# Optimization experiments

Measured on AMD Instinct MI355X. Metric: run time of the kernel, lower is better.

The kernel has to match this reference:

```python
"""One inference step of a hybrid autoregressive decoder trunk (DEPTH layers, here 1).

Each layer: adaLN modulation from a per-sequence conditioning vector c; sandwich RMSNorm around
the mixer and around the FFN. The mixer uses parallel head groups: one combined input projection
whose columns feed (a) sliding-window grouped-query attention (window 128, learned per-head sinks,
ALiBi distance penalty, banded 128-blocks) and (b) a Mamba-2 SSD mixer (depthwise causal conv on
x/B/C, SiLU, grouped B/C, chunked scan, gated RMSNorm). The two group outputs are concatenated and
passed through one output projection. Channel mixer: dense SwiGLU FFN.

Inputs: x_prompt (BATCH, SEQ, D_MODEL); x_sample (DEC_BATCH, DEC_SEQ, D_MODEL);
  cache_k, cache_v (DEPTH, DEC_BATCH, WBUF, N_KV_HEADS, HEAD_DIM), WBUF = min(WINDOW, PAST_LEN),
    rows for positions PAST_LEN-WBUF .. PAST_LEN-1;
  state_conv (DEPTH, DEC_BATCH, CONV_W-1, CONV_DIM) last pre-conv x/B/C rows;
  state_ssm (DEPTH, DEC_BATCH, N_SSM_HEADS, SSM_HEAD_DIM, D_STATE);
  c_prompt (BATCH, D_MODEL); c_sample (DEC_BATCH, D_MODEL); per-layer weights with leading DEPTH axis.
Returns (y_prompt, y_sample, k_prompt, v_prompt, conv_prompt, ssm_prompt,
         k_sample, v_sample, conv_sample, ssm_sample):
  y_prompt (BATCH, SEQ, D_MODEL); y_sample (DEC_BATCH, DEC_SEQ, D_MODEL);
  k_prompt, v_prompt (DEPTH, BATCH, WBUF, N_KV_HEADS, HEAD_DIM) last WBUF prompt rows;
  conv_prompt (DEPTH, BATCH, CONV_W-1, CONV_DIM); ssm_prompt (DEPTH, BATCH, N_SSM_HEADS, SSM_HEAD_DIM, D_STATE);
  k_sample, v_sample (DEPTH, DEC_BATCH, WBUF, N_KV_HEADS, HEAD_DIM) updated window buffers;
  conv_sample (DEPTH, DEC_BATCH, CONV_W-1, CONV_DIM); ssm_sample (DEPTH, DEC_BATCH, N_SSM_HEADS, SSM_HEAD_DIM, D_STATE).
"""
import math
import jax, jax.numpy as jnp
from jax import lax
import numpy as np

D_MODEL = 2048
BATCH = 1
SEQ = 16384
DEPTH = 1
DEC_BATCH = 128
DEC_SEQ = 1
PAST_LEN = 16384

D_MIX = D_MODEL
ATT_W = D_MIX // 2
HEAD_DIM = 64
N_HEADS = ATT_W // HEAD_DIM
N_KV_HEADS = 4
Q_PER_KV = N_HEADS // N_KV_HEADS
WINDOW = 128
ATT_BLOCK = WINDOW
SSM_W = D_MIX - ATT_W
SSM_HEAD_DIM = 64
N_SSM_HEADS = SSM_W // SSM_HEAD_DIM
N_SSM_GROUPS = 2
SSM_HEADS_PER_GROUP = N_SSM_HEADS // N_SSM_GROUPS
D_STATE = 128
CONV_W = 4
CONV_DIM = SSM_W + 2 * N_SSM_GROUPS * D_STATE
SSD_CHUNK = 128
D_FF = -(-8 * D_MODEL // (3 * 256)) * 256
IN_W = ATT_W + 2 * N_KV_HEADS * HEAD_DIM + SSM_W + CONV_DIM + N_SSM_HEADS
EPS = 1e-6


def _rmsnorm(x, g):
    xf = x.astype(jnp.float32)
    y = xf * lax.rsqrt(jnp.mean(xf * xf, axis=-1, keepdims=True) + EPS)
    return (y * g.astype(jnp.float32)).astype(x.dtype)


def _alibi_slopes():
    s = 2.0 ** (-8.0 * np.arange(1, N_HEADS + 1) / N_HEADS)
    return jnp.asarray(s.astype(np.float32)).reshape(N_KV_HEADS, Q_PER_KV)


def _sink_attend(q, k, v, dist, valid, sinks):
    f32 = jnp.float32
    s = jnp.einsum('...tkgd,...skd->...kgts', q.astype(f32), k.astype(f32)) * (HEAD_DIM ** -0.5)
    s = s - _alibi_slopes()[:, :, None, None] * dist[..., None, None, :, :].astype(f32)
    s = jnp.where(valid[..., None, None, :, :], s, -jnp.inf)
    sink = sinks.astype(f32)[:, :, None, None]
    m = jnp.maximum(jnp.max(s, axis=-1, keepdims=True), sink)
    p = jnp.exp(s - m)
    denom = jnp.sum(p, axis=-1, keepdims=True) + jnp.exp(sink - m)
    return jnp.einsum('...kgts,...skd->...tkgd', p / denom, v.astype(f32))


def _attn_prompt(q, k, v, sinks):
    b, L = q.shape[:2]
    nb = L // ATT_BLOCK
    qb = q.reshape(b, nb, ATT_BLOCK, N_KV_HEADS, Q_PER_KV, HEAD_DIM)

    def with_prev(z):
        z = z.reshape(b, nb, ATT_BLOCK, N_KV_HEADS, HEAD_DIM)
        prev = jnp.pad(z[:, :-1], ((0, 0), (1, 0), (0, 0), (0, 0), (0, 0)))
        return jnp.concatenate([prev, z], axis=2)

    a = jnp.arange(ATT_BLOCK)[:, None]
    j = jnp.arange(2 * ATT_BLOCK)[None, :]
    dist = a + ATT_BLOCK - j
    blk = jnp.arange(nb)[:, None, None]
    valid = (dist >= 0) & (dist < WINDOW) & ((blk > 0) | (j >= ATT_BLOCK))
    o = _sink_attend(qb, with_prev(k), with_prev(v), dist[None], valid, sinks)
    return o.reshape(b, L, ATT_W)


def _attn_sample(q, k, v, past_k, past_v, sinks):
    db, L = q.shape[:2]
    wb = past_k.shape[1]
    kk = jnp.concatenate([past_k.astype(k.dtype), k], axis=1)
    vv = jnp.concatenate([past_v.astype(v.dtype), v], axis=1)
    dist = jnp.arange(L)[:, None] + wb - jnp.arange(wb + L)[None, :]
    valid = (dist >= 0) & (dist < WINDOW)
    o = _sink_attend(q, kk, vv, dist, valid, sinks)
    return o.reshape(db, L, ATT_W), kk[:, L:], vv[:, L:]


def _causal_conv(xbc, prefix, w, b):
    L = xbc.shape[1]
    xp = jnp.concatenate([prefix.astype(xbc.dtype), xbc], axis=1)
    y = sum(xp[:, i:i + L] * w[i] for i in range(CONV_W)) + b
    return jax.nn.silu(y), xp[:, L:]


def _ssd(x, dt, a, bmat, cmat, h0):
    b, L = x.shape[:2]
    T = min(SSD_CHUNK, L)
    pad = -(-L // T) * T - L
    if pad:
        x = jnp.pad(x, ((0, 0), (0, pad), (0, 0), (0, 0)))
        dt = jnp.pad(dt, ((0, 0), (0, pad), (0, 0)))
        bmat = jnp.pad(bmat, ((0, 0), (0, pad), (0, 0), (0, 0)))
        cmat = jnp.pad(cmat, ((0, 0), (0, pad), (0, 0), (0, 0)))
    Lp = L + pad
    nc = Lp // T
    G, R, P, N = N_SSM_GROUPS, SSM_HEADS_PER_GROUP, SSM_HEAD_DIM, D_STATE
    X = (x * dt[..., None]).reshape(b, nc, T, G, R, P)
    acum = jnp.cumsum((dt * a).reshape(b, nc, T, G, R), axis=2)
    Bc = bmat.reshape(b, nc, T, G, N)
    Cc = cmat.reshape(b, nc, T, G, N)
    acum_t = jnp.moveaxis(acum, 2, -1)
    seg = acum_t[..., :, None] - acum_t[..., None, :]
    causal = jnp.tril(jnp.ones((T, T), dtype=bool))
    lmat = jnp.exp(jnp.where(causal, seg, -jnp.inf))
    cb = jnp.einsum('bclgn,bcsgn->bcgls', Cc, Bc)
    y_diag = jnp.einsum('bcgrls,bcsgrp->bclgrp', cb[:, :, :, None] * lmat, X)
    decay_end = jnp.exp(acum[:, :, -1:] - acum)
    chunk_states = jnp.einsum('bclgn,bclgrp->bcgrpn', Bc, X * decay_end[..., None])
    chunk_decay = jnp.exp(acum[:, :, -1])

    def step(h, inp):
        s_c, d_c = inp
        return h * d_c[..., None, None] + s_c, h

    h_final, h_prev = lax.scan(step, h0.reshape(b, G, R, P, N),
                               (jnp.moveaxis(chunk_states, 1, 0), jnp.moveaxis(chunk_decay, 1, 0)))
    h_prev = jnp.moveaxis(h_prev, 0, 1)
    y_off = jnp.einsum('bclgn,bcgrpn->bclgrp', Cc, h_prev) * jnp.exp(acum)[..., None]
    y = (y_diag + y_off).reshape(b, Lp, N_SSM_HEADS, P)[:, :L]
    return y, h_final.reshape(b, N_SSM_HEADS, P, N)


def _mixer(u, past_k, past_v, conv_prefix, h0, w_in, attn_sinks, g_attn_out, conv_w, conv_b,
           dt_bias, a_log, d_skip, g_ssm_out, w_out):
    f32 = jnp.float32
    b, L, _ = u.shape
    kv_w = N_KV_HEADS * HEAD_DIM
    cuts = [ATT_W, ATT_W + kv_w, ATT_W + 2 * kv_w, ATT_W + 2 * kv_w + SSM_W,
            ATT_W + 2 * kv_w + SSM_W + CONV_DIM]
    q, k, v, z, xbc, dt_raw = jnp.split(u @ w_in, cuts, axis=-1)
    q = q.reshape(b, L, N_KV_HEADS, Q_PER_KV, HEAD_DIM)
    k = k.reshape(b, L, N_KV_HEADS, HEAD_DIM)
    v = v.reshape(b, L, N_KV_HEADS, HEAD_DIM)
    sinks = attn_sinks.reshape(N_KV_HEADS, Q_PER_KV)
    if past_k is None:
        att = _attn_prompt(q, k, v, sinks)
        wbuf = min(WINDOW, L)
        new_k, new_v = k[:, L - wbuf:], v[:, L - wbuf:]
    else:
        att, new_k, new_v = _attn_sample(q, k, v, past_k, past_v, sinks)
    att = _rmsnorm(att.astype(u.dtype), g_attn_out)
    xbc, new_conv = _causal_conv(xbc, conv_prefix, conv_w, conv_b)
    gn = N_SSM_GROUPS * D_STATE
    xs, bm, cm = jnp.split(xbc, [SSM_W, SSM_W + gn], axis=-1)
    xs = xs.astype(f32).reshape(b, L, N_SSM_HEADS, SSM_HEAD_DIM)
    dt = jax.nn.softplus(dt_raw.astype(f32) + dt_bias.astype(f32))
    a = -jnp.exp(a_log.astype(f32))
    y, h_new = _ssd(xs, dt, a,
                    bm.astype(f32).reshape(b, L, N_SSM_GROUPS, D_STATE),
                    cm.astype(f32).reshape(b, L, N_SSM_GROUPS, D_STATE),
                    h0.astype(f32))
    y = y + d_skip.astype(f32)[:, None] * xs
    y = y.reshape(b, L, SSM_W) * jax.nn.silu(z.astype(f32))
    ssm = _rmsnorm(y, g_ssm_out).astype(u.dtype)
    out = jnp.concatenate([att, ssm], axis=-1) @ w_out
    return out, new_k, new_v, new_conv, h_new


def _layer(x, c, past_k, past_v, conv_prefix, h0, w_ada, b_ada, g_pre_mix, g_post_mix, w_in,
           attn_sinks, g_attn_out, conv_w, conv_b, dt_bias, a_log, d_skip, g_ssm_out, w_out,
           g_pre_ffn, g_post_ffn, w_gate, w_up, w_down):
    mod = (jax.nn.silu(c) @ w_ada + b_ada)[:, None, :]
    sh1, sc1, gt1, sh2, sc2, gt2 = jnp.split(mod, 6, axis=-1)
    u = _rmsnorm(x, g_pre_mix) * (1 + sc1) + sh1
    mix, nk, nv, nconv, nh = _mixer(u, past_k, past_v, conv_prefix, h0, w_in, attn_sinks,
                                    g_attn_out, conv_w, conv_b, dt_bias, a_log, d_skip,
                                    g_ssm_out, w_out)
    x = x + gt1 * _rmsnorm(mix, g_post_mix)
    u = _rmsnorm(x, g_pre_ffn) * (1 + sc2) + sh2
    f = (jax.nn.silu(u @ w_gate) * (u @ w_up)) @ w_down
    x = x + gt2 * _rmsnorm(f, g_post_ffn)
    return x, nk, nv, nconv, nh


def setup_inputs(seed: int = 0) -> dict:
    key = jax.random.key(seed)
    ks = iter(jax.random.split(key, 40))
    f32 = jnp.float32

    def nrm(shape, scale):
        return jax.random.normal(next(ks), shape, f32) * scale

    def gain(shape):
        return 1.0 + nrm(shape, 0.02)

    wbuf = min(WINDOW, PAST_LEN)
    dt0 = jnp.exp(jax.random.uniform(next(ks), (DEPTH, N_SSM_HEADS), f32,
                                     math.log(1e-3), math.log(1e-1)))
    return {
        'x_prompt': nrm((BATCH, SEQ, D_MODEL), 1.0),
        'x_sample': nrm((DEC_BATCH, DEC_SEQ, D_MODEL), 1.0),
        'cache_k': nrm((DEPTH, DEC_BATCH, wbuf, N_KV_HEADS, HEAD_DIM), 1.0),
        'cache_v': nrm((DEPTH, DEC_BATCH, wbuf, N_KV_HEADS, HEAD_DIM), 1.0),
        'state_conv': nrm((DEPTH, DEC_BATCH, CONV_W - 1, CONV_DIM), 1.0),
        'state_ssm': nrm((DEPTH, DEC_BATCH, N_SSM_HEADS, SSM_HEAD_DIM, D_STATE), 0.5),
        'c_prompt': nrm((BATCH, D_MODEL), 1.0),
        'c_sample': nrm((DEC_BATCH, D_MODEL), 1.0),
        'w_ada': nrm((DEPTH, D_MODEL, 6 * D_MODEL), 0.5 * D_MODEL ** -0.5),
        'b_ada': nrm((DEPTH, 6 * D_MODEL), 0.01),
        'g_pre_mix': gain((DEPTH, D_MODEL)),
        'g_post_mix': gain((DEPTH, D_MODEL)),
        'w_in': nrm((DEPTH, D_MODEL, IN_W), D_MODEL ** -0.5),
        'attn_sinks': nrm((DEPTH, N_HEADS), 1.0),
        'g_attn_out': gain((DEPTH, ATT_W)),
        'conv_w': nrm((DEPTH, CONV_W, CONV_DIM), CONV_W ** -0.5),
        'conv_b': nrm((DEPTH, CONV_DIM), 0.02),
        'dt_bias': dt0 + jnp.log(-jnp.expm1(-dt0)),
        'a_log': jnp.log(jax.random.uniform(next(ks), (DEPTH, N_SSM_HEADS), f32, 1.0, 16.0)),
        'd_skip': 1.0 + nrm((DEPTH, N_SSM_HEADS), 0.1),
        'g_ssm_out': gain((DEPTH, SSM_W)),
        'w_out': nrm((DEPTH, D_MIX, D_MODEL), D_MIX ** -0.5),
        'g_pre_ffn': gain((DEPTH, D_MODEL)),
        'g_post_ffn': gain((DEPTH, D_MODEL)),
        'w_gate': nrm((DEPTH, D_MODEL, D_FF), D_MODEL ** -0.5),
        'w_up': nrm((DEPTH, D_MODEL, D_FF), D_MODEL ** -0.5),
        'w_down': nrm((DEPTH, D_FF, D_MODEL), D_FF ** -0.5),
    }


def reference(x_prompt, x_sample, cache_k, cache_v, state_conv, state_ssm, c_prompt, c_sample,
              w_ada, b_ada, g_pre_mix, g_post_mix, w_in, attn_sinks, g_attn_out, conv_w, conv_b,
              dt_bias, a_log, d_skip, g_ssm_out, w_out, g_pre_ffn, g_post_ffn, w_gate, w_up, w_down):
    weights = (w_ada, b_ada, g_pre_mix, g_post_mix, w_in, attn_sinks, g_attn_out, conv_w, conv_b,
               dt_bias, a_log, d_skip, g_ssm_out, w_out, g_pre_ffn, g_post_ffn, w_gate, w_up, w_down)
    yp, ys = x_prompt, x_sample
    bp = x_prompt.shape[0]
    kp_l, vp_l, cp_l, hp_l, ks_l, vs_l, cs_l, hs_l = [], [], [], [], [], [], [], []
    for l in range(DEPTH):
        lw = [w[l] for w in weights]
        conv0 = jnp.zeros((bp, CONV_W - 1, CONV_DIM), yp.dtype)
        h0 = jnp.zeros((bp, N_SSM_HEADS, SSM_HEAD_DIM, D_STATE), jnp.float32)
        yp, kp, vp, cp, hp = _layer(yp, c_prompt, None, None, conv0, h0, *lw)
        ys, ksm, vsm, csm, hsm = _layer(ys, c_sample, cache_k[l], cache_v[l], state_conv[l],
                                        state_ssm[l], *lw)
        kp_l.append(kp); vp_l.append(vp); cp_l.append(cp); hp_l.append(hp)
        ks_l.append(ksm); vs_l.append(vsm); cs_l.append(csm); hs_l.append(hsm)
    k_prompt = jnp.stack(kp_l).astype(cache_k.dtype)
    v_prompt = jnp.stack(vp_l).astype(cache_v.dtype)
    conv_prompt = jnp.stack(cp_l).astype(state_conv.dtype)
    ssm_prompt = jnp.stack(hp_l).astype(state_ssm.dtype)
    k_sample = jnp.stack(ks_l).astype(cache_k.dtype)
    v_sample = jnp.stack(vs_l).astype(cache_v.dtype)
    conv_sample = jnp.stack(cs_l).astype(state_conv.dtype)
    ssm_sample = jnp.stack(hs_l).astype(state_ssm.dtype)
    return (yp, ys, k_prompt, v_prompt, conv_prompt, ssm_prompt,
            k_sample, v_sample, conv_sample, ssm_sample)
```

## Files before the change

### kernel.hip

```cpp
#include <hip/hip_runtime.h>
#include <cstdio>
#include <cstdint>

#ifndef MK_N_LAUNCHES
#define MK_N_LAUNCHES 1
#endif

#ifndef PROBE_MASK
#define PROBE_MASK 0u
#endif
#ifndef PROBE_SUB
#define PROBE_SUB 0u
#endif
#define LAS __attribute__((address_space(3)))
#define GAS __attribute__((address_space(1)))
typedef unsigned short bf16;
typedef short bf16x8 __attribute__((ext_vector_type(8)));
typedef float f32x2 __attribute__((ext_vector_type(2)));
typedef float f32x4 __attribute__((ext_vector_type(4)));
typedef float f32x16 __attribute__((ext_vector_type(16)));
typedef unsigned u32x2 __attribute__((ext_vector_type(2)));
typedef unsigned u32x4 __attribute__((ext_vector_type(4)));
typedef __bf16 bf16x2_t __attribute__((ext_vector_type(2)));
typedef int i32x4 __attribute__((ext_vector_type(4)));

constexpr int DM = 2048;
constexpr int LP = 16384;
constexpr int NB = 128;
constexpr int MT = LP + NB;
constexpr int MP = 16640;
constexpr int INW = 4112;
constexpr int NPROJ = 4096;
constexpr int DFF = 5632;
constexpr int CONVD = 1536;
constexpr float EPS = 1e-6f;
constexpr float LOG2E = 1.4426950408889634f;
constexpr int C_Q = 0, C_K = 1024, C_V = 1280, C_Z = 1536, C_X = 2560, C_B = 3584, C_C = 3840;
constexpr size_t PSLAB = (size_t)16384 * 64;
constexpr size_t PBC0 = (size_t)3584 * 16384;
__host__ __device__ __forceinline__ size_t proj_q(int head) { return (size_t)head * PSLAB; }
__host__ __device__ __forceinline__ size_t proj_k(int kvh) { return (size_t)(16 + kvh) * PSLAB; }
__host__ __device__ __forceinline__ size_t proj_v(int kvh) { return (size_t)(20 + kvh) * PSLAB; }
__host__ __device__ __forceinline__ size_t proj_z(int h) { return (size_t)(24 + h) * PSLAB; }
__host__ __device__ __forceinline__ size_t proj_x(int h) { return (size_t)(40 + h) * PSLAB; }
__host__ __device__ __forceinline__ size_t proj_b(int g) { return PBC0 + (size_t)g * 2 * PSLAB; }
__host__ __device__ __forceinline__ size_t proj_c(int g) { return PBC0 + (size_t)(2 + g) * 2 * PSLAB; }
constexpr size_t O_Y = 0, O_KP = 33816576, O_VP = 33849344, O_CP = 33882112, O_HP = 33886720, O_KS = 34017792, O_VS = 38212096, O_CS = 42406400, O_HS = 42996224;

constexpr size_t MiB = 1u << 20;
constexpr size_t WS_CTL = 0, CTL_ZERO_BYTES = 1 * MiB;
constexpr size_t WS_DT = 1 * MiB;
constexpr size_t WS_SSQA = WS_DT + (size_t)MT * 16 * 4;
constexpr size_t WS_SSQS = WS_SSQA + (size_t)MT * 16 * 4;
constexpr size_t WS_SSQ2 = WS_SSQS + (size_t)MT * 16 * 4;
constexpr size_t WS_SSQ2S = WS_SSQ2 + (size_t)LP * 32 * 4;
constexpr size_t WS_SSQ4 = WS_SSQ2S + 65536;
constexpr size_t WS_SSQ4S = WS_SSQ4 + (size_t)LP * 32 * 4;
constexpr size_t WS_DECAY = WS_SSQ4S + 65536;
constexpr size_t WS_WDT = WS_DECAY + 8192;
static_assert(WS_WDT + 131072 <= 8 * MiB + 524288, "small arrays");
constexpr size_t WS_MODF = 8 * MiB + 524288;
constexpr size_t WS_TAIL = 12 * MiB + 786432;
static_assert(WS_MODF + (size_t)129 * 8192 * 4 <= WS_TAIL && WS_TAIL + (size_t)256 * 4096 * 4 <= 17 * MiB, "ws head");
constexpr size_t WS_MODP = 17 * MiB;
constexpr size_t WS_WIN = 66 * MiB;
constexpr size_t WS_WOUT = 82 * MiB;
constexpr size_t WS_WGU = 90 * MiB;
constexpr size_t WS_WD = 134 * MiB;
constexpr size_t WS_U = 156 * MiB;
constexpr size_t WS_F = 333 * MiB;
constexpr size_t WS_U8 = 156 * MiB;
constexpr size_t WS_WGU8 = 189 * MiB;
constexpr size_t WS_ASC = 512 * 1024;
constexpr size_t WS_WSC = 640 * 1024;
constexpr size_t WS_ASC1 = 896 * 1024;
constexpr size_t WS_WSC1 = 976 * 1024;
constexpr size_t WS_U18 = 351 * MiB;
constexpr size_t WS_WIN8 = 416 * MiB;
constexpr size_t WS_HSC = 704 * 1024;
constexpr size_t WS_WSCD = 832 * 1024;
constexpr size_t WS_WD8 = 66 * MiB;
constexpr size_t WS_H8 = 90 * MiB;
static_assert(WS_H8 + (size_t)MT * DFF <= 189 * MiB && WS_WD8 + (size_t)DM * DFF <= 90 * MiB, "int8 overlays");
constexpr size_t WS_PROJ = 221 * MiB;
constexpr size_t WS_X1 = 221 * MiB;
constexpr size_t WS_MIXOUT = 286 * MiB;
constexpr size_t WS_H = 333 * MiB;
constexpr size_t WS_MIX = 351 * MiB;
constexpr size_t WS_STATES = 416 * MiB;
constexpr size_t WS_HPREV = 480 * MiB;
constexpr size_t WS_END = 512 * MiB;
static_assert(WS_H + (size_t)MT * DFF * 2 <= WS_END && WS_MIXOUT + (size_t)MT * DM * 2 <= WS_MIX && WS_X1 + (size_t)MT * DM * 2 <= WS_MIXOUT && WS_PROJ + (size_t)MT * NPROJ * 2 <= WS_MIX && WS_MODP + (size_t)8 * 129 * 12288 * 4 <= WS_WIN, "ws map");
constexpr int CW_BAR = 4096;

constexpr int RING_BYTES = 131072;
constexpr int TBL_OFF = RING_BYTES;
constexpr int P1PRM_OFF = RING_BYTES;
constexpr int LDSCTL_OFF = RING_BYTES + 16384, MISC_OFF = LDSCTL_OFF + 320;
constexpr int LDS_BYTES = 147456 + 512;

#define LDS_WAIT() asm volatile("s_waitcnt lgkmcnt(0)" ::: "memory")
#define VM_WAIT() asm volatile("s_waitcnt vmcnt(0)" ::: "memory")
__device__ __forceinline__ unsigned cvtpk(float lo, float hi) { f32x2 v = {lo, hi}; bf16x2_t b = __builtin_convertvector(v, bf16x2_t); return __builtin_bit_cast(unsigned, b); }
__device__ __forceinline__ unsigned pack_i8(float a, float b, float c, float d) {
    const int ia = (int)__builtin_rintf(fminf(fmaxf(a, -127.f), 127.f)), ib = (int)__builtin_rintf(fminf(fmaxf(b, -127.f), 127.f));
    const int ic = (int)__builtin_rintf(fminf(fmaxf(c, -127.f), 127.f)), id = (int)__builtin_rintf(fminf(fmaxf(d, -127.f), 127.f));
    return (unsigned)(ia & 255) | ((unsigned)(ib & 255) << 8) | ((unsigned)(ic & 255) << 16) | ((unsigned)(id & 255) << 24);
}
__device__ __forceinline__ float bflo(unsigned u) { return __uint_as_float(u << 16); }
__device__ __forceinline__ float bfhi(unsigned u) { return __uint_as_float(u & 0xffff0000u); }
__device__ __forceinline__ float silu_f(float x) { return x * __builtin_amdgcn_rcpf(1.f + __expf(-x)); }
__device__ __forceinline__ float wave_sum(float v) {
#pragma unroll
    for (int o = 1; o < 64; o <<= 1) v += __shfl_xor(v, o);
    return v;
}
__device__ __forceinline__ float wave_max(float v) {
#pragma unroll
    for (int o = 1; o < 64; o <<= 1) v = fmaxf(v, __shfl_xor(v, o));
    return v;
}

namespace pg8 {
typedef unsigned short bf16_t;
constexpr int BM = 256, BK = 64, HALF = 128, HTB = HALF * BK * 2, STAGE_BYTES = 8 * HTB, NXCD = 8, WGM = 8;
__host__ __device__ __forceinline__ int lds_byte(int r, int c) { const int st = (r >> 4) * 2 + (c >> 5), rr = r & 15, cc = c & 31, ob = rr * 64 + cc * 2; return st * 1024 + (ob ^ (((ob >> 9) & 1) << 5)); }
__host__ __device__ __forceinline__ void stage_rc(int b, int& R, int& C) { const int st = b / 1024, sb = b % 1024, swz = sb ^ (((sb >> 9) & 1) << 5); R = (st >> 1) * 16 + swz / 64; C = (st & 1) * 32 + (swz % 64) / 2; }
__host__ __device__ __forceinline__ int perm32(int rho) { const int n = rho >> 4, i = rho & 15; return 8 * (i >> 2) + 4 * n + (i & 3); }
struct Unit { int pm, pn; };
struct Gemm { const bf16_t* A; const bf16_t* Bt; int M, N, K; unsigned long long nmap; };
struct StaticOrder {
    int nM, nN, nwg, G, c, wgm;
    __host__ __device__ void init(int M, int N, int G_, int c_, int wgm_ = WGM) { nM = M / BM; nN = N / BM; nwg = nM * nN; G = G_; c = c_; wgm = wgm_; }
    __host__ __device__ bool next(int i, Unit& u) const {
        const long L = (long)i * G + c; if (L >= nwg) return false;
        int wgid = (int)L; { const int q = nwg / NXCD, r = nwg % NXCD, xcd = wgid % NXCD, off = wgid / NXCD; wgid = (xcd < r ? xcd * (q + 1) : r * (q + 1) + (xcd - r) * q) + off; }
        const int nig = wgm * nN, gid = wgid / nig, fm = gid * wgm, gsz = (nM - fm) < wgm ? (nM - fm) : wgm;
        u.pm = fm + ((wgid % nig) % gsz); u.pn = (wgid % nig) / gsz; return true;
    }
};


template <bool I8_>
struct EpiProj {
    static constexpr bool MID = false;
    bf16_t* O; int ldc; float* tail; const float* asc; const float* wsc;
    __device__ __forceinline__ void begin(const Unit&, int, LAS unsigned char*) const {}
    __device__ __forceinline__ void mid(f32x4 (&)[2][2][4][2], int, int, int, LAS unsigned char*) const {}
    __device__ __forceinline__ void operator()(const f32x4 (&acc)[2][2][4][2], const Unit& u, int, int wr, int wc, int fr, int fq, LAS unsigned char*) const {
        const int row0 = u.pm * BM + wr * 64 + fr, col0 = u.pn * BM + wc * 32 + 8 * fq;
#pragma unroll
        for (int ai = 0; ai < 2; ++ai)
#pragma unroll
            for (int m = 0; m < 4; ++m) {
                const int row = row0 + ai * HALF + m * 16;
#pragma unroll
                for (int bj = 0; bj < 2; ++bj) {
                    const int col = col0 + bj * HALF;
                    f32x4 v0, v1;
                    if (I8_) { const float sa = asc[row]; const f32x4 w0 = *(const f32x4*)(wsc + col), w1 = *(const f32x4*)(wsc + col + 4);
                      const i32x4 i0 = __builtin_bit_cast(i32x4, acc[ai][bj][m][0]), i1 = __builtin_bit_cast(i32x4, acc[ai][bj][m][1]);
#pragma unroll
                      for (int j = 0; j < 4; ++j) { v0[j] = (float)i0[j] * (sa * w0[j]); v1[j] = (float)i1[j] * (sa * w1[j]); } }
                    else { v0 = acc[ai][bj][m][0]; v1 = acc[ai][bj][m][1]; }
                    u32x4 w; w.x = cvtpk(v0[0], v0[1]); w.y = cvtpk(v0[2], v0[3]); w.z = cvtpk(v1[0], v1[1]); w.w = cvtpk(v1[2], v1[3]);
                    bf16_t* dst = (col < 3584) ? O + (size_t)(col >> 6) * PSLAB + (size_t)row * 64 + (col & 63)
                                               : O + PBC0 + (size_t)((col - 3584) >> 7) * 2 * PSLAB + (size_t)row * 128 + (col & 127);
                    *(u32x4*)dst = w;
                    if (u.pm == 63 && ai == 1) { float* tp = tail + (size_t)(row - (LP - 128)) * NPROJ + col0 + bj * HALF; *(f32x4*)tp = v0; *(f32x4*)(tp + 4) = v1; }
                }
            }
    }
};
struct EpiSwiGLU {
    static constexpr bool MID = false;
    bf16_t* O; int ldc; const float* asc; const float* wsc;
    __device__ __forceinline__ void begin(const Unit&, int, LAS unsigned char*) const {}
    __device__ __forceinline__ void mid(f32x4 (&)[2][2][4][2], int, int, int, LAS unsigned char*) const {}
    __device__ __forceinline__ void operator()(const f32x4 (&acc)[2][2][4][2], const Unit& u, int, int wr, int wc, int fr, int fq, LAS unsigned char*) const {
        const int row0 = u.pm * BM + wr * 64 + fr, col0 = u.pn * HALF + wc * 32 + 8 * fq;
#pragma unroll
        for (int ai = 0; ai < 2; ++ai)
#pragma unroll
            for (int m = 0; m < 4; ++m) {
                bf16_t* rowp = O + (size_t)(row0 + ai * HALF + m * 16) * ldc + col0;
                const float sa = asc[row0 + ai * HALF + m * 16];
                float h[8];
#pragma unroll
                for (int n = 0; n < 2; ++n) {
                    const int wr0 = u.pn * BM + wc * 32 + 8 * fq + 4 * n;
                    const f32x4 sg = *(const f32x4*)(wsc + wr0), su = *(const f32x4*)(wsc + wr0 + HALF);
                    const i32x4 gi = __builtin_bit_cast(i32x4, acc[ai][0][m][n]), ui = __builtin_bit_cast(i32x4, acc[ai][1][m][n]);
#pragma unroll
                    for (int j = 0; j < 4; ++j) { const float g = (float)gi[j] * (sa * sg[j]), up = (float)ui[j] * (sa * su[j]); h[n * 4 + j] = silu_f(g) * up; }
                }
                u32x4 w; w.x = cvtpk(h[0], h[1]); w.y = cvtpk(h[2], h[3]); w.z = cvtpk(h[4], h[5]); w.w = cvtpk(h[6], h[7]);
                *(u32x4*)rowp = w;
            }
    }
};
template <bool MID_, bool I8_ = false>
struct EpiRowSsq {
    static constexpr bool MID = MID_;
    bf16_t* O; int ldc; float* ssq; const float* ssqa; const float* ssqs; const float* asc; const float* wsc;
    __device__ __forceinline__ void begin(const Unit& u, int ui, LAS unsigned char* lds) const {
        if (MID_) {
            const int tid = threadIdx.x;
            if (tid < 256) {
                const int row = u.pm * BM + tid;
                const f32x4* pa = (const f32x4*)(ssqa + (size_t)row * 16); const f32x4* ps = (const f32x4*)(ssqs + (size_t)row * 16);
                float sa = 0.f, ss = 0.f;
#pragma unroll
                for (int i = 0; i < 4; ++i) { const f32x4 a = pa[i], s = ps[i]; sa += (a[0] + a[1]) + (a[2] + a[3]); ss += (s[0] + s[1]) + (s[2] + s[3]); }
                const float ra = 1.0f / sqrtf(sa * (1.0f / 1024.0f) + EPS), rs = 1.0f / sqrtf(ss * (1.0f / 1024.0f) + EPS);
                LAS f32x2* T = (LAS f32x2*)(lds + TBL_OFF) + (ui & 1) * 256;
                T[tid] = (f32x2){ra / rs, rs};
            }
        }
    }
    __device__ __forceinline__ void mid(f32x4 (&acc)[2][2][4][2], int ui, int wr, int fr, LAS unsigned char* lds) const {
        if (MID_) {
            const LAS f32x2* T = (const LAS f32x2*)(lds + TBL_OFF) + (ui & 1) * 256;
#pragma unroll
            for (int ai = 0; ai < 2; ++ai)
#pragma unroll
                for (int m = 0; m < 4; ++m) { const float r = T[ai * HALF + wr * 64 + m * 16 + fr].x;
#pragma unroll
                    for (int bj = 0; bj < 2; ++bj)
#pragma unroll
                        for (int n = 0; n < 2; ++n) acc[ai][bj][m][n] = acc[ai][bj][m][n] * r; }
        }
    }
    __device__ __forceinline__ void operator()(const f32x4 (&acc)[2][2][4][2], const Unit& u, int ui, int wr, int wc, int fr, int fq, LAS unsigned char* lds) const {
        const LAS f32x2* T = (const LAS f32x2*)(lds + TBL_OFF) + (ui & 1) * 256;
        const int col0 = u.pn * BM + wc * 32 + 8 * fq;
#pragma unroll
        for (int ai = 0; ai < 2; ++ai)
#pragma unroll
            for (int m = 0; m < 4; ++m) {
                const int rt = ai * HALF + wr * 64 + m * 16 + fr, row = u.pm * BM + rt;
                float sc = 1.f; if (MID_) sc = T[rt].y;
                bf16_t* rowp = O + (size_t)row * ldc + col0; float q = 0.f;
#pragma unroll
                for (int bj = 0; bj < 2; ++bj) {
                    f32x4 v0, v1;
                    if (I8_) { const float sa = asc[row]; const f32x4 w0 = *(const f32x4*)(wsc + col0 + bj * HALF), w1 = *(const f32x4*)(wsc + col0 + bj * HALF + 4);
                        const i32x4 i0 = __builtin_bit_cast(i32x4, acc[ai][bj][m][0]), i1 = __builtin_bit_cast(i32x4, acc[ai][bj][m][1]);
#pragma unroll
                        for (int j = 0; j < 4; ++j) { v0[j] = (float)i0[j] * (sa * w0[j]); v1[j] = (float)i1[j] * (sa * w1[j]); } }
                    else { v0 = acc[ai][bj][m][0] * sc; v1 = acc[ai][bj][m][1] * sc; }
                    q += (v0[0] * v0[0] + v0[1] * v0[1]) + (v0[2] * v0[2] + v0[3] * v0[3]) + (v1[0] * v1[0] + v1[1] * v1[1]) + (v1[2] * v1[2] + v1[3] * v1[3]);
                    u32x4 w; w.x = cvtpk(v0[0], v0[1]); w.y = cvtpk(v0[2], v0[3]); w.z = cvtpk(v1[0], v1[1]); w.w = cvtpk(v1[2], v1[3]);
                    *(u32x4*)(rowp + bj * HALF) = w;
                }
                q += __shfl_xor(q, 16); q += __shfl_xor(q, 32);
                if (fq == 0) ssq[(size_t)row * 32 + u.pn * 4 + wc] = q;
            }
    }
};

template <class Epi, bool ALIGN_EPI = true, bool I8 = false>
__device__ __forceinline__ void gemm_phase(LAS unsigned char* lds, const Gemm g, const StaticOrder& S, const Epi& E) {
    const int tid = threadIdx.x, wid = __builtin_amdgcn_readfirstlane(tid >> 6), lane = tid & 63, wr = wid >> 2, wc = wid & 3, fr = lane & 15, fq = lane >> 4;
    const int K = g.K, nt = K / BK;
    unsigned voffA[2], voffB[2];
#pragma unroll
    for (int i = 0; i < 2; ++i) { int R, C; stage_rc(tid * 16 + i * 8192, R, C); const int Rb = (R & ~31) + perm32(R & 31);
        voffA[i] = (unsigned)(R * K + C) * 2u; voffB[i] = (unsigned)(Rb * K + C) * 2u; }
    const size_t kstep = (size_t)(BK * 2);
    const size_t hstep = (size_t)HALF * K * 2;
    const size_t tstep = 2 * hstep;
    const unsigned ldsw = (unsigned)wid * 1024u;
    const int aoff = lds_byte(wr * 64 + fr, fq * 8), boff = lds_byte(wc * 32 + fr, fq * 8);
#define PG8_SA(b, h) (((b) * 2 + (h)) * HTB)
#define PG8_SB(b, h) ((4 + (b) * 2 + (h)) * HTB)
#define PG8_STAGE(bufoff, gbase, voff) do { _Pragma("unroll") for (int _i = 0; _i < 2; ++_i) \
        __builtin_amdgcn_global_load_lds((const unsigned*)((const char*)(gbase) + (voff)[_i]), (LAS unsigned*)(lds + (bufoff) + ldsw + _i * 8192), 16, 0, 0); } while (0)
#define PG8_LDA(dst, b, h) do { _Pragma("unroll") for (int m = 0; m < 4; ++m) _Pragma("unroll") for (int k = 0; k < 2; ++k) dst[m][k] = *(const LAS bf16x8*)(lds + PG8_SA(b, h) + aoff + m * 2048 + k * 1024); } while (0)
#define PG8_LDB(dst, b, h) do { _Pragma("unroll") for (int n = 0; n < 2; ++n) _Pragma("unroll") for (int k = 0; k < 2; ++k) dst[n][k] = *(const LAS bf16x8*)(lds + PG8_SB(b, h) + boff + n * 2048 + k * 1024); } while (0)
#define PG8_MMA(ai, bj, At, Bt) do { __builtin_amdgcn_s_setprio(1); _Pragma("unroll") for (int m = 0; m < 4; ++m) _Pragma("unroll") for (int n = 0; n < 2; ++n) _Pragma("unroll") for (int k = 0; k < 2; ++k) \
        { if constexpr (I8) acc[ai][bj][m][n] = __builtin_bit_cast(f32x4, __builtin_amdgcn_mfma_i32_16x16x64_i8(__builtin_bit_cast(i32x4, Bt[n][k]), __builtin_bit_cast(i32x4, At[m][k]), __builtin_bit_cast(i32x4, acc[ai][bj][m][n]), 0, 0, 0)); \
          else acc[ai][bj][m][n] = __builtin_amdgcn_mfma_f32_16x16x32_bf16(Bt[n][k], At[m][k], acc[ai][bj][m][n], 0, 0, 0); } __builtin_amdgcn_s_setprio(0); } while (0)
#define PG8_WAIT_V(n) asm volatile("s_waitcnt vmcnt(" #n ")" ::: "memory")
#define PG8_WAIT_L(n) asm volatile("s_waitcnt lgkmcnt(" #n ")" ::: "memory")
#define PG8_BAR __builtin_amdgcn_s_barrier()
#define PG8_SCHED __builtin_amdgcn_sched_barrier(0)
    Unit cur, nxt; int ui = 0;
    if (!S.next(0, cur)) return;
    f32x4 acc[2][2][4][2];
#pragma unroll
    for (int a = 0; a < 2; ++a)
#pragma unroll
        for (int b = 0; b < 2; ++b)
#pragma unroll
            for (int m = 0; m < 4; ++m)
#pragma unroll
                for (int n = 0; n < 2; ++n) acc[a][b][m][n] = (f32x4){0.f, 0.f, 0.f, 0.f};
    bf16x8 At[4][2], B0[2][2], B1[2][2];
    const unsigned long long nmap = g.nmap;
#define PG8_PN(u_) (nmap ? (int)((nmap >> (4 * (u_).pn)) & 15ull) : (u_).pn)
    cur.pn = PG8_PN(cur);
    const char* cA = (const char*)g.A + (size_t)cur.pm * tstep; const char* cB = (const char*)g.Bt + (size_t)cur.pn * tstep;
    E.begin(cur, 0, lds);
    PG8_STAGE(PG8_SB(0, 0), cB, voffB); PG8_STAGE(PG8_SB(0, 1), cB + hstep, voffB); PG8_STAGE(PG8_SA(0, 0), cA, voffA); PG8_STAGE(PG8_SA(0, 1), cA + hstep, voffA);
    if (wr == 1) PG8_BAR;
    PG8_WAIT_V(2); PG8_BAR;
    PG8_STAGE(PG8_SB(1, 0), cB + kstep, voffB); PG8_STAGE(PG8_SA(1, 0), cA + kstep, voffA); PG8_STAGE(PG8_SB(1, 1), cB + hstep + kstep, voffB);
    PG8_WAIT_V(6); PG8_BAR;
    for (;;) {
        const bool has_next = S.next(ui + 1, nxt); if (has_next) nxt.pn = PG8_PN(nxt);
        const char* nA = has_next ? (const char*)g.A + (size_t)nxt.pm * tstep : cA; const char* nB = has_next ? (const char*)g.Bt + (size_t)nxt.pn * tstep : cB;
        for (int t = 0; t < nt; t += 2) {
            const bool last = (t == nt - 2);
            const char* a1 = cA + (size_t)(t + 1) * kstep;
            const char* a2 = last ? nA : cA + (size_t)(t + 2) * kstep; const char* b2 = last ? nB : cB + (size_t)(t + 2) * kstep;
            const char* a3 = a2 + kstep; const char* b3 = b2 + kstep;
            if constexpr (Epi::MID) { if (t == (nt >> 1)) E.mid(acc, ui, wr, fr, lds); }
            PG8_LDB(B0, 0, 0); PG8_LDB(B1, 0, 1); PG8_SCHED; PG8_LDA(At, 0, 0); PG8_STAGE(PG8_SA(1, 1), a1 + hstep, voffA);
            PG8_WAIT_V(8); PG8_WAIT_L(0); PG8_BAR; PG8_MMA(0, 0, At, B0); PG8_MMA(0, 1, At, B1); PG8_BAR; PG8_SCHED;
            PG8_LDA(At, 0, 1); PG8_STAGE(PG8_SB(0, 0), b2, voffB); PG8_STAGE(PG8_SB(0, 1), b2 + hstep, voffB); PG8_STAGE(PG8_SA(0, 0), a2, voffA);
            PG8_WAIT_V(8); PG8_WAIT_L(0); PG8_BAR; PG8_MMA(1, 0, At, B0); PG8_MMA(1, 1, At, B1); PG8_BAR; PG8_SCHED;
            PG8_LDB(B0, 1, 0); PG8_LDB(B1, 1, 1); PG8_SCHED; PG8_LDA(At, 1, 0); PG8_STAGE(PG8_SA(0, 1), a2 + hstep, voffA);
            PG8_WAIT_V(8); PG8_WAIT_L(0); PG8_BAR; PG8_MMA(0, 0, At, B0); PG8_MMA(0, 1, At, B1); PG8_BAR; PG8_SCHED;
            PG8_LDA(At, 1, 1); PG8_STAGE(PG8_SB(1, 0), b3, voffB); PG8_STAGE(PG8_SB(1, 1), b3 + hstep, voffB); PG8_STAGE(PG8_SA(1, 0), a3, voffA);
            PG8_WAIT_V(8); PG8_WAIT_L(0); PG8_BAR; PG8_MMA(1, 0, At, B0); PG8_MMA(1, 1, At, B1); PG8_BAR; PG8_SCHED;
        }
        if constexpr (ALIGN_EPI) { if (wr == 0) PG8_BAR; }
        E(acc, cur, ui, wr, wc, fr, fq, lds);
        if (!has_next) break;
#pragma unroll
        for (int a = 0; a < 2; ++a)
#pragma unroll
            for (int b = 0; b < 2; ++b)
#pragma unroll
                for (int m = 0; m < 4; ++m)
#pragma unroll
                    for (int n = 0; n < 2; ++n) acc[a][b][m][n] = (f32x4){0.f, 0.f, 0.f, 0.f};
        cur = nxt; cA = nA; cB = nB; ++ui;
        E.begin(cur, ui, lds);
        if constexpr (ALIGN_EPI) { if (wr == 1) PG8_BAR; }
    }
    PG8_WAIT_V(0);
    if constexpr (!ALIGN_EPI) { if (wr == 0) PG8_BAR; }
    PG8_BAR;
#undef PG8_PN
#undef PG8_SA
#undef PG8_SB
#undef PG8_STAGE
#undef PG8_LDA
#undef PG8_LDB
#undef PG8_MMA
#undef PG8_WAIT_V
#undef PG8_WAIT_L
#undef PG8_BAR
#undef PG8_SCHED
}
}

#define RLX_AGENT __ATOMIC_RELAXED, __HIP_MEMORY_SCOPE_AGENT
#define XB_TMO      128
#define XB_XCNT(j)  (256  + 64 * (j))
#define XB_XSUB(j)  (1280 + 64 * (j))
#define XB_XGEN(j)  (2304 + 64 * (j))
#define XB_TOP      3328
#define XB_TOPGEN   3392
#define XCD_BAR_WORDS 3456
#define XB_SPIN_CAP (1u << 22)
__device__ __forceinline__ unsigned xb_ld(unsigned* p)              { return __hip_atomic_load(p, __ATOMIC_RELAXED, __HIP_MEMORY_SCOPE_AGENT); }
__device__ __forceinline__ unsigned xb_add(unsigned* p, unsigned v) { return __hip_atomic_fetch_add(p, v, __ATOMIC_RELAXED, __HIP_MEMORY_SCOPE_AGENT); }
__device__ __forceinline__ unsigned xb_xcc_id() { return (unsigned)__builtin_amdgcn_s_getreg((3 << 11) | 20) & 0xFu; }
#define XB_SPIN(cond, bar) do { unsigned _sp = 0; while (cond) { __builtin_amdgcn_s_sleep(1); \
    if ((++_sp & 255u) == 0u) { if (xb_ld(&(bar)[XB_TMO])) break; if (_sp > XB_SPIN_CAP) { atomicAdd(&(bar)[XB_TMO], 1u); break; } } } } while (0)
struct XcdBarrier { unsigned* bar; unsigned x; volatile LAS unsigned* st; };
__device__ __forceinline__ XcdBarrier xcd_barrier_post(unsigned* bar, volatile LAS unsigned* st) {
    XcdBarrier b; b.bar = bar; b.x = xb_xcc_id(); b.st = st;
    if (threadIdx.x == 0) (void)xb_add(&bar[XB_XCNT(b.x)], 1u);
    return b;
}
__device__ __forceinline__ void xcd_barrier_complete(unsigned* bar, unsigned x, unsigned& nloc, unsigned& nx) {
    const unsigned G = gridDim.x * gridDim.y * gridDim.z;
    unsigned sum, cnt, mine, sp = 0u;
    for (;;) {
        sum = 0u; cnt = 0u; mine = 0u;
#pragma unroll
        for (unsigned j = 0; j < 16; ++j) { const unsigned c = xb_ld(&bar[XB_XCNT(j)]); sum += c; cnt += (c > 0u) ? 1u : 0u; mine = (j == x) ? c : mine; }
        if (sum == G) break;
        __builtin_amdgcn_s_sleep(1);
        if ((++sp & 255u) == 0u) { if (xb_ld(&bar[XB_TMO])) break; if (sp > XB_SPIN_CAP) { atomicAdd(&bar[XB_TMO], 1u); break; } }
    }
    nloc = mine > 0u ? mine : 1u; nx = cnt > 0u ? cnt : 1u;
}
__device__ __forceinline__ void xcd_barrier(const XcdBarrier& b) {
    asm volatile("s_waitcnt vmcnt(0)" ::: "memory");
    __syncthreads();
    if (threadIdx.x == 0) {
        unsigned* bar = b.bar;
        __builtin_amdgcn_s_waitcnt(0);
        unsigned nloc = b.st[0], nx = b.st[1];
        if (nloc == 0u) { xcd_barrier_complete(bar, b.x, nloc, nx); b.st[0] = nloc; b.st[1] = nx; }
        const unsigned old = xb_add(&bar[XB_XSUB(b.x)], 1u);
        const unsigned gen = old / nloc;
        if (old + 1u == (gen + 1u) * nloc) {
            __builtin_amdgcn_fence(__ATOMIC_RELEASE, "agent");
            asm volatile("s_waitcnt vmcnt(0)" ::: "memory");
            const unsigned og = xb_add(&bar[XB_TOP], 1u);
            const unsigned tg = og / nx;
            if (og + 1u == (tg + 1u) * nx) xb_add(&bar[XB_TOPGEN], 1u);
            else XB_SPIN(xb_ld(&bar[XB_TOPGEN]) == tg, bar);
            __builtin_amdgcn_fence(__ATOMIC_ACQUIRE, "agent");
            xb_add(&bar[XB_XGEN(b.x)], 1u);
            asm volatile("s_waitcnt vmcnt(0)" ::: "memory");
        } else {
            XB_SPIN(xb_ld(&bar[XB_XGEN(b.x)]) == gen, bar);
            __builtin_amdgcn_fence(__ATOMIC_ACQUIRE, "agent");
            asm volatile("s_waitcnt vmcnt(0)" ::: "memory");
        }
    }
    __syncthreads();
}

struct Frame {
    LAS unsigned char* lds;
    int tid, lane, wave, G, bid;
    const float *xp, *xs, *cache_k, *cache_v, *state_conv, *state_ssm, *c_prompt, *c_sample, *w_ada, *b_ada, *g_pre_mix, *g_post_mix, *w_in, *sinks, *g_att,
        *conv_w, *conv_b, *dt_bias, *a_log, *d_skip, *g_ssm, *w_out, *g_pre_ffn, *g_post_ffn, *w_gate, *w_up, *w_down;
    float* out;
    signed char *U8, *Wgu8, *H8, *Wd8, *Win8, *U18; float *ASC, *WSC, *HSC, *WSCD, *ASC1, *WSC1;
    bf16 *X1, *WinT, *WoutT, *WguT, *WdT, *U, *PROJ, *MIX, *MIXOUT, *HB, *FB, *HPREV;
    float *MODP, *MODF, *DT, *SSQA, *SSQS, *SSQ2, *SSQ4, *SSQ2S, *SSQ4S, *TAIL, *DECAY, *WDT; bf16* STATES;
};

struct TrItem { const float* src; bf16* dst; int ldw, ldt; };
constexpr int TI_IN = 4096, TI_OUT = 2048, TI_G = 5632, TI_U = 5632, TI_D = 5632;
__device__ __forceinline__ TrItem tr_decode(const Frame& F, int it) {
    TrItem t;
    if (it < TI_IN) { const int kb = it >> 7, nb = it & 127; t.src = F.w_in + (size_t)(64 * kb) * INW + 32 * nb; t.ldw = INW; t.dst = F.WinT + (size_t)(32 * nb) * DM + 64 * kb; t.ldt = DM; return t; } it -= TI_IN;
    if (it < TI_OUT) { const int kb = it >> 6, nb = it & 63; t.src = F.w_out + (size_t)(64 * kb) * DM + 32 * nb; t.ldw = DM; t.dst = F.WoutT + (size_t)(32 * nb) * DM + 64 * kb; t.ldt = DM; return t; } it -= TI_OUT;
    if (it < TI_G) { const int kb = it / 176, nb = it % 176, n0 = 32 * nb; t.src = F.w_gate + (size_t)(64 * kb) * DFF + n0; t.ldw = DFF; t.dst = F.WguT + (size_t)((n0 >> 7) * 256 + (n0 & 127)) * DM + 64 * kb; t.ldt = DM; return t; } it -= TI_G;
    if (it < TI_U) { const int kb = it / 176, nb = it % 176, n0 = 32 * nb; t.src = F.w_up + (size_t)(64 * kb) * DFF + n0; t.ldw = DFF; t.dst = F.WguT + (size_t)((n0 >> 7) * 256 + 128 + (n0 & 127)) * DM + 64 * kb; t.ldt = DM; return t; } it -= TI_U;
    { const int kb = it >> 6, nb = it & 63; t.src = F.w_down + (size_t)(64 * kb) * DM + 32 * nb; t.ldw = DM; t.dst = F.WdT + (size_t)(32 * nb) * DFF + 64 * kb; t.ldt = DFF; return t; }
}
__device__ __forceinline__ void tr_load(const TrItem& t, int lane, float (&tv)[32]) {
    const float* p = t.src + (size_t)(lane >> 5) * t.ldw + (lane & 31);
#pragma unroll
    for (int i = 0; i < 32; ++i) tv[i] = __builtin_nontemporal_load(p + (size_t)(2 * i) * t.ldw);
}
__device__ __forceinline__ void tr_store(const TrItem& t, int lane, const float (&tv)[32], LAS float* scr) {
#pragma unroll
    for (int i = 0; i < 32; ++i) { const int kk = 2 * i + (lane >> 5); scr[kk * 33 + (lane & 31)] = tv[i]; }
    LDS_WAIT(); asm volatile("" ::: "memory");
    const int c = lane & 7;
#pragma unroll
    for (int j = 0; j < 4; ++j) { const int n = (lane >> 3) + 8 * j; const LAS float* s = scr + (8 * c) * 33 + n;
        u32x4 o; o.x = cvtpk(s[0 * 33], s[1 * 33]); o.y = cvtpk(s[2 * 33], s[3 * 33]); o.z = cvtpk(s[4 * 33], s[5 * 33]); o.w = cvtpk(s[6 * 33], s[7 * 33]);
        *(u32x4*)(t.dst + (size_t)n * t.ldt + 8 * c) = o; }
    LDS_WAIT(); asm volatile("" ::: "memory");
}
__device__ __forceinline__ void transpose_range(Frame& F, int base, int first, int end, int step, LAS float* scr) {
    int it = first; if (it >= end) return;
    float ta[32], tb[32];
    TrItem ia = tr_decode(F, base + it), ib = ia;
    tr_load(ia, F.lane, ta);
#pragma unroll 1
    for (; it < end; it += 2 * step) {
        const int i1 = it + step, i2 = i1 + step;
        if (i1 < end) { ib = tr_decode(F, base + i1); tr_load(ib, F.lane, tb); }
        tr_store(ia, F.lane, ta, scr);
        if (i2 < end) { ia = tr_decode(F, base + i2); tr_load(ia, F.lane, ta); }
        if (i1 < end) tr_store(ib, F.lane, tb, scr);
    }
}
__device__ __forceinline__ void mod_kslab(Frame& F, int vb, int cs0, int ncs) {
    LAS unsigned char* lds = F.lds;
    const int tid = F.tid, lane = F.lane, w = F.wave, fr = lane & 15, fq = lane >> 4, nf = w & 3, kh = w >> 2;
    const int kslab = vb & 7, cgroup = vb >> 3, k0 = kslab * 256;
#pragma unroll 3
    for (int i = 0; i < 9; ++i) {
        const int id = tid + 512 * i, row = id >> 5, ch = id & 31;
        f32x4 a = (f32x4){0.f, 0.f, 0.f, 0.f}, b = a;
        if (row <= 128) { const float* src = (row < 128 ? F.c_sample + (size_t)row * DM : F.c_prompt) + k0 + 8 * ch; a = *(const f32x4*)src; b = *(const f32x4*)(src + 4); }
        u32x4 o; o.x = cvtpk(a[0] / (1.f + __expf(-a[0])), a[1] / (1.f + __expf(-a[1]))); o.y = cvtpk(a[2] / (1.f + __expf(-a[2])), a[3] / (1.f + __expf(-a[3])));
        o.z = cvtpk(b[0] / (1.f + __expf(-b[0])), b[1] / (1.f + __expf(-b[1]))); o.w = cvtpk(b[2] / (1.f + __expf(-b[2])), b[3] / (1.f + __expf(-b[3])));
        *(LAS u32x4*)(lds + row * 512 + ((ch ^ (row & 15)) * 16)) = o;
    }
    __syncthreads();
    LAS unsigned char* tile = lds + 73728 + w * 2048;
    LAS f32x4* red = (LAS f32x4*)(lds + 90112);
    float* outp = F.MODP + (size_t)kslab * 129 * 12288;
    const float* wbase = F.w_ada + (size_t)(k0 + kh * 128 + (lane >> 2)) * 12288 + (lane & 3) * 4 + 16 * nf;
    f32x4 wv[4][2], wn[4][2];
    const int csb = cs0 + cgroup * ncs;
    { const float* wp = wbase + csb * 64;
#pragma unroll
      for (int sx = 0; sx < 4; ++sx) { wn[sx][0] = __builtin_nontemporal_load((const f32x4*)(wp + (size_t)(32 * sx) * 12288)); wn[sx][1] = __builtin_nontemporal_load((const f32x4*)(wp + (size_t)(32 * sx + 16) * 12288)); } }
#pragma unroll 1
    for (int u = 0; u < ncs; ++u) {
        const int n0 = (csb + u) * 64 + 16 * nf;
#pragma unroll
        for (int sx = 0; sx < 4; ++sx) { wv[sx][0] = wn[sx][0]; wv[sx][1] = wn[sx][1]; }
        if (u + 1 < ncs) { const float* wp = wbase + (csb + u + 1) * 64;
#pragma unroll
            for (int sx = 0; sx < 4; ++sx) { wn[sx][0] = __builtin_nontemporal_load((const f32x4*)(wp + (size_t)(32 * sx) * 12288)); wn[sx][1] = __builtin_nontemporal_load((const f32x4*)(wp + (size_t)(32 * sx + 16) * 12288)); } }
        f32x4 acc[9];
#pragma unroll
        for (int i = 0; i < 9; ++i) acc[i] = (f32x4){0.f, 0.f, 0.f, 0.f};
#pragma unroll
        for (int sp = 0; sp < 2; ++sp) {
#pragma unroll
            for (int t = 0; t < 2; ++t) { const int sx = 2 * sp + t; LAS unsigned char* tb = tile + t * 1024;
                *(LAS u32x2*)(tb + (lane >> 2) * 32 + (lane & 3) * 8) = (u32x2){cvtpk(wv[sx][0][0], wv[sx][0][1]), cvtpk(wv[sx][0][2], wv[sx][0][3])};
                *(LAS u32x2*)(tb + (16 + (lane >> 2)) * 32 + (lane & 3) * 8) = (u32x2){cvtpk(wv[sx][1][0], wv[sx][1][1]), cvtpk(wv[sx][1][2], wv[sx][1][3])}; }
            LDS_WAIT();
#pragma unroll
            for (int t = 0; t < 2; ++t) { const int sx = 2 * sp + t; const LAS unsigned char* tb = tile + t * 1024;
                unsigned e[8];
#pragma unroll
                for (int j = 0; j < 8; ++j) e[j] = *(const LAS unsigned short*)(tb + (8 * fq + j) * 32 + fr * 2);
                const u32x4 bw = (u32x4){e[0] | (e[1] << 16), e[2] | (e[3] << 16), e[4] | (e[5] << 16), e[6] | (e[7] << 16)};
                const bf16x8 bfrag = __builtin_bit_cast(bf16x8, bw);
                const int chunk = kh * 16 + 4 * sx + fq;
#pragma unroll
                for (int mf = 0; mf < 9; ++mf) { const bf16x8 af = *(const LAS bf16x8*)(lds + (16 * mf + fr) * 512 + ((chunk ^ fr) * 16));
                    acc[mf] = __builtin_amdgcn_mfma_f32_16x16x32_bf16(bfrag, af, acc[mf], 0, 0, 0); } }
            LDS_WAIT();
        }
        if (kh == 1) {
#pragma unroll
            for (int mf = 0; mf < 9; ++mf) red[(nf * 9 + mf) * 64 + lane] = acc[mf];
        }
        __syncthreads();
        if (kh == 0) {
#pragma unroll
            for (int mf = 0; mf < 9; ++mf) { const int m = 16 * mf + fr; const f32x4 o = acc[mf] + red[(nf * 9 + mf) * 64 + lane];
                if (m < 129) *(f32x4*)(outp + (size_t)m * 12288 + n0 + 4 * fq) = o; }
        }
        __syncthreads();
    }
}
__device__ __forceinline__ f32x4 mod4(const Frame& F, int mrow, int idx4) {
    f32x4 s = ((const f32x4*)F.b_ada)[idx4];
    const f32x4* p = (const f32x4*)F.MODP + (size_t)mrow * 3072 + idx4;
#pragma unroll
    for (int k = 0; k < 8; ++k) s += __builtin_nontemporal_load(p + (size_t)k * 129 * 3072);
    return s;
}
__device__ __forceinline__ void ph0(Frame& F) {
    const int gt = F.bid * 512 + F.tid, NT = F.G * 512;
    for (int i = gt; i < 16 * DM; i += NT) { const int h = i & 15, k = i >> 4; F.WDT[h * DM + k] = F.w_in[(size_t)k * INW + NPROJ + h]; }
    for (int vb = F.bid; vb < 256; vb += F.G) mod_kslab(F, vb, 0, 2);
    LAS float* scr = (LAS float*)(F.lds + F.wave * 16384);
    transpose_range(F, 0, F.bid * 8 + F.wave, TI_IN + TI_OUT, F.G * 8, scr);
}
__device__ __forceinline__ void prep_late(Frame& F) {
    for (int vb = F.bid; vb < 256; vb += F.G) mod_kslab(F, vb, 64, 4);
    LAS float* scr = (LAS float*)(F.lds + F.wave * 16384);
    transpose_range(F, TI_IN + TI_OUT, F.bid * 8 + F.wave, TI_G + TI_U + TI_D, F.G * 8, scr);
    __syncthreads();
}

template <int NCH>
__device__ __forceinline__ void quant_row(const bf16* src, signed char* dst, float* scale_out, int lane) {
    const u32x4* s4 = (const u32x4*)src; u32x4 v[NCH]; float amax = 0.f;
#pragma unroll
    for (int j = 0; j < NCH; ++j) { v[j] = __builtin_nontemporal_load(s4 + lane + 64 * j);
#pragma unroll
        for (int e = 0; e < 4; ++e) amax = fmaxf(amax, fmaxf(fabsf(bflo(v[j][e])), fabsf(bfhi(v[j][e])))); }
    amax = fmaxf(wave_max(amax), 1e-30f);
    const float qs = 127.0f / amax;
    if (lane == 0) *scale_out = amax * (1.0f / 127.0f);
    u32x2* d = (u32x2*)dst;
#pragma unroll
    for (int j = 0; j < NCH; ++j) d[lane + 64 * j] = (u32x2){pack_i8(bflo(v[j].x) * qs, bfhi(v[j].x) * qs, bflo(v[j].y) * qs, bfhi(v[j].y) * qs), pack_i8(bflo(v[j].z) * qs, bfhi(v[j].z) * qs, bflo(v[j].w) * qs, bfhi(v[j].w) * qs)};
}
__device__ __forceinline__ void row_load8(const float* p, int lane, f32x4 (&x)[8]) {
    const f32x4* xr = (const f32x4*)p;
#pragma unroll
    for (int j = 0; j < 8; ++j) x[j] = __builtin_nontemporal_load(xr + lane + 64 * j);
}
__device__ __forceinline__ void dt_from_row(const Frame& F, int r, const f32x4 (&v)[8], const LAS f32x4* W4) {
    const int lane = F.lane;
    float p[16];
#pragma unroll
    for (int h = 0; h < 16; ++h) p[h] = 0.f;
#pragma unroll
    for (int j = 0; j < 8; ++j) {
#pragma unroll
        for (int hg = 0; hg < 2; ++hg) {
            f32x4 w[8];
#pragma unroll
            for (int i = 0; i < 8; ++i) w[i] = W4[(hg * 8 + i) * 512 + lane + 64 * j];
#pragma unroll
            for (int i = 0; i < 8; ++i) p[hg * 8 + i] += (v[j][0] * w[i][0] + v[j][1] * w[i][1]) + (v[j][2] * w[i][2] + v[j][3] * w[i][3]);
            __builtin_amdgcn_sched_barrier(0);
        }
    }
    float q8[8], q4[4], q2[2], q1;
    { const bool up = (lane & 32) != 0;
#pragma unroll
      for (int i = 0; i < 8; ++i) { const float send = up ? p[i] : p[i + 8], keep = up ? p[i + 8] : p[i]; q8[i] = keep + __shfl_xor(send, 32); } }
    { const bool up = (lane & 16) != 0;
#pragma unroll
      for (int i = 0; i < 4; ++i) { const float send = up ? q8[i] : q8[i + 4], keep = up ? q8[i + 4] : q8[i]; q4[i] = keep + __shfl_xor(send, 16); } }
    { const bool up = (lane & 8) != 0;
#pragma unroll
      for (int i = 0; i < 2; ++i) { const float send = up ? q4[i] : q4[i + 2], keep = up ? q4[i + 2] : q4[i]; q2[i] = keep + __shfl_xor(send, 8); } }
    { const bool up = (lane & 4) != 0; const float send = up ? q2[0] : q2[1], keep = up ? q2[1] : q2[0]; q1 = keep + __shfl_xor(send, 4); }
    q1 += __shfl_xor(q1, 2); q1 += __shfl_xor(q1, 1);
    if ((lane & 3) == 0) { const int h = ((lane >> 5) & 1) * 8 + ((lane >> 4) & 1) * 4 + ((lane >> 3) & 1) * 2 + ((lane >> 2) & 1);
        const float x = q1 + F.dt_bias[h]; F.DT[(size_t)r * 16 + h] = x > 20.f ? x : log1pf(expf(x)); }
}
template <bool LDSP>
__device__ __forceinline__ void ph1_proc(const Frame& F, int r, f32x4 (&v)[8], int mrow, const LAS f32x4* W4, const LAS f32x4* PT) {
    const int lane = F.lane; float ss = 0.f;
#pragma unroll
    for (int j = 0; j < 8; ++j) ss += (v[j][0] * v[j][0] + v[j][1] * v[j][1]) + (v[j][2] * v[j][2] + v[j][3] * v[j][3]);
    ss = wave_sum(ss);
    const float rs = 1.0f / sqrtf(ss * (1.0f / DM) + EPS);
    u32x2* orow = (u32x2*)(F.U + (size_t)r * DM);
#pragma unroll
    for (int j = 0; j < 8; ++j) {
        f32x4 pa, pb;
        if (LDSP) { pa = PT[lane + 64 * j]; pb = PT[512 + lane + 64 * j]; }
        else { pa = ((const f32x4*)F.g_pre_mix)[lane + 64 * j] * (mod4(F, mrow, 512 + lane + 64 * j) + 1.0f); pb = mod4(F, mrow, lane + 64 * j); }
        v[j] = (v[j] * rs) * pa + pb; orow[lane + 64 * j] = (u32x2){cvtpk(v[j][0], v[j][1]), cvtpk(v[j][2], v[j][3])};
        if (!LDSP && (j & 1)) asm volatile("" ::: "memory"); }
    if (LDSP) {
        float amax = 0.f;
#pragma unroll
        for (int j = 0; j < 8; ++j) amax = fmaxf(amax, fmaxf(fmaxf(fabsf(v[j][0]), fabsf(v[j][1])), fmaxf(fabsf(v[j][2]), fabsf(v[j][3]))));
        amax = fmaxf(wave_max(amax), 1e-20f);
        const float qs = 127.0f / amax;
        if (lane == 0) F.ASC1[r] = amax * (1.0f / 127.0f);
        unsigned* o8 = (unsigned*)(F.U18 + (size_t)r * DM);
#pragma unroll
        for (int j = 0; j < 8; ++j) o8[lane + 64 * j] = pack_i8(v[j][0] * qs, v[j][1] * qs, v[j][2] * qs, v[j][3] * qs);
    }
    dt_from_row(F, r, v, W4);
}
__device__ __forceinline__ void ph1(Frame& F) {
    LAS f32x4* W4 = (LAS f32x4*)F.lds;
    LAS f32x4* PT = (LAS f32x4*)(F.lds + P1PRM_OFF);
    for (int i = F.tid; i < 16 * 512; i += 512) W4[i] = ((const f32x4*)F.WDT)[i];
    { const int i = F.tid; PT[i] = ((const f32x4*)F.g_pre_mix)[i] * (mod4(F, 128, 512 + i) + 1.0f); PT[512 + i] = mod4(F, 128, i); }
    __syncthreads();
    const int gw = F.bid * 8 + F.wave, NGW = F.G * 8, lane = F.lane;
    {
        f32x4 xa[8], xb[8];
        int r = gw;
        if (r < LP) row_load8(F.xp + (size_t)r * DM, lane, xa);
#pragma unroll 1
        for (; r < LP; r += 2 * NGW) {
            const int r1 = r + NGW, r2 = r1 + NGW;
            if (r1 < LP) row_load8(F.xp + (size_t)r1 * DM, lane, xb);
            ph1_proc<true>(F, r, xa, 128, W4, PT);
            if (r2 < LP) row_load8(F.xp + (size_t)r2 * DM, lane, xa);
            if (r1 < LP) ph1_proc<true>(F, r1, xb, 128, W4, PT);
        }
    }
    for (int n = gw; n < NPROJ; n += NGW) quant_row<4>(F.WinT + (size_t)n * DM, F.Win8 + (size_t)n * DM, F.WSC1 + n, lane);
    for (int r = LP + gw; r < MT; r += NGW) {
        f32x4 v[8];
        row_load8(F.xs + (size_t)(r - LP) * DM, lane, v);
        ph1_proc<false>(F, r, v, r - LP, W4, PT);
    }
}

template <int NCH>
__device__ __forceinline__ void conv_block(const bf16* base, int pitch, bool halo_valid, const float* cw, const float* cb, float (&out)[8][NCH]) {
    float w[4][NCH], b[NCH];
#pragma unroll
    for (int e = 0; e < NCH; e += 4) {
        const f32x4 bb = *(const f32x4*)(cb + e);
#pragma unroll
        for (int q = 0; q < 4; ++q) b[e + q] = bb[q];
#pragma unroll
        for (int i = 0; i < 4; ++i) { const f32x4 ww = *(const f32x4*)(cw + i * CONVD + e);
#pragma unroll
            for (int q = 0; q < 4; ++q) w[i][e + q] = ww[q]; }
    }
#pragma unroll
    for (int tt = 0; tt < 8; ++tt)
#pragma unroll
        for (int e = 0; e < NCH; ++e) out[tt][e] = b[e];
#pragma unroll
    for (int i = 0; i < 11; ++i) {
        float r[NCH];
        if (i < 3 && !halo_valid) {
#pragma unroll
            for (int e = 0; e < NCH; ++e) r[e] = 0.f;
        } else {
            if constexpr (NCH == 8) { const u32x4 q = __builtin_nontemporal_load((const u32x4*)(base + (long)i * pitch));
                r[0] = bflo(q.x); r[1] = bfhi(q.x); r[2] = bflo(q.y); r[3] = bfhi(q.y); r[4] = bflo(q.z); r[5] = bfhi(q.z); r[6] = bflo(q.w); r[7] = bfhi(q.w); }
            else { const u32x2 q = *(const u32x2*)(base + (long)i * pitch); r[0] = bflo(q.x); r[1] = bfhi(q.x); r[2] = bflo(q.y); r[3] = bfhi(q.y); }
        }
#pragma unroll
        for (int tt = 0; tt < 8; ++tt) { const int j = i - tt; if (j >= 0 && j <= 3) {
#pragma unroll
            for (int e = 0; e < NCH; ++e) out[tt][e] += w[j][e] * r[e]; } }
    }
#pragma unroll
    for (int tt = 0; tt < 8; ++tt)
#pragma unroll
        for (int e = 0; e < NCH; ++e) out[tt][e] = silu_f(out[tt][e]);
}
__device__ __forceinline__ void conv8_load(const bf16* base, int pitch, bool halo_valid, u32x4 (&raw)[11]) {
#pragma unroll
    for (int i = 0; i < 11; ++i) { raw[i] = (u32x4){0u, 0u, 0u, 0u}; if (i >= 3 || halo_valid) raw[i] = *(const u32x4*)(base + (long)i * pitch); }
}
__device__ __forceinline__ void conv8_apply(const u32x4 (&raw)[11], const float* cw, const float* cb, float (&out)[8][8]) {
    float w[4][8], b[8];
#pragma unroll
    for (int e = 0; e < 8; e += 4) { const f32x4 bb = *(const f32x4*)(cb + e);
#pragma unroll
        for (int q = 0; q < 4; ++q) b[e + q] = bb[q];
#pragma unroll
        for (int i = 0; i < 4; ++i) { const f32x4 ww = *(const f32x4*)(cw + i * CONVD + e);
#pragma unroll
            for (int q = 0; q < 4; ++q) w[i][e + q] = ww[q]; } }
#pragma unroll
    for (int tt = 0; tt < 8; ++tt)
#pragma unroll
        for (int e = 0; e < 8; ++e) out[tt][e] = b[e];
#pragma unroll
    for (int i = 0; i < 11; ++i) {
        const float r[8] = {bflo(raw[i].x), bfhi(raw[i].x), bflo(raw[i].y), bfhi(raw[i].y), bflo(raw[i].z), bfhi(raw[i].z), bflo(raw[i].w), bfhi(raw[i].w)};
#pragma unroll
        for (int tt = 0; tt < 8; ++tt) { const int j = i - tt; if (j >= 0 && j <= 3) {
#pragma unroll
            for (int e = 0; e < 8; ++e) out[tt][e] += w[j][e] * r[e]; } }
    }
#pragma unroll
    for (int tt = 0; tt < 8; ++tt)
#pragma unroll
        for (int e = 0; e < 8; ++e) out[tt][e] = silu_f(out[tt][e]);
}
__device__ __forceinline__ void conv4_load(const bf16* base, int pitch, bool halo_valid, u32x2 (&raw)[11]) {
#pragma unroll
    for (int i = 0; i < 11; ++i) { raw[i] = (u32x2){0u, 0u}; if (i >= 3 || halo_valid) raw[i] = __builtin_nontemporal_load((const u32x2*)(base + (long)i * pitch)); }
}
__device__ __forceinline__ void conv4_apply(const u32x2 (&raw)[11], const float* cw, const float* cb, float (&out)[8][4]) {
    float w[4][4], b[4];
    { const f32x4 bb = *(const f32x4*)cb;
#pragma unroll
      for (int q = 0; q < 4; ++q) b[q] = bb[q];
#pragma unroll
      for (int i = 0; i < 4; ++i) { const f32x4 ww = *(const f32x4*)(cw + i * CONVD);
#pragma unroll
          for (int q = 0; q < 4; ++q) w[i][q] = ww[q]; } }
#pragma unroll
    for (int tt = 0; tt < 8; ++tt)
#pragma unroll
        for (int e = 0; e < 4; ++e) out[tt][e] = b[e];
#pragma unroll
    for (int i = 0; i < 11; ++i) {
        const float r[4] = {bflo(raw[i].x), bfhi(raw[i].x), bflo(raw[i].y), bfhi(raw[i].y)};
#pragma unroll
        for (int tt = 0; tt < 8; ++tt) { const int j = i - tt; if (j >= 0 && j <= 3) {
#pragma unroll
            for (int e = 0; e < 4; ++e) out[tt][e] += w[j][e] * r[e]; } }
    }
#pragma unroll
    for (int tt = 0; tt < 8; ++tt)
#pragma unroll
        for (int e = 0; e < 4; ++e) out[tt][e] = silu_f(out[tt][e]);
}
__device__ __forceinline__ float chunk_acum(const Frame& F, int c, int h, float& d0, float& d1, float& ac0, float& ac1) {
    const float a = -expf(F.a_log[h]);
    const int t = c * 128 + 2 * F.lane;
    d0 = F.DT[(size_t)t * 16 + h]; d1 = F.DT[(size_t)(t + 1) * 16 + h];
    float v = (d0 + d1) * a;
#pragma unroll
    for (int o = 1; o < 64; o <<= 1) { const float n = __shfl_up(v, o); if (F.lane >= o) v += n; }
    ac1 = v; ac0 = v - d1 * a;
    return __shfl(v, 63);
}

__device__ __forceinline__ void ssd_a_item(Frame& F, int c, int g) {
    LAS unsigned char* lds = F.lds;
    const int lane = F.lane, hh = F.wave, h = g * 8 + hh, t0 = c * 128;
    LAS float* coef = (LAS float*)(lds + 98304) + hh * 128;
    u32x4 rawB[11], rawX[11];
    const int bco = F.tid & 15, bto = (F.tid >> 4) & 15, xco = lane & 3, xto = lane >> 2;
    if (F.tid < 256) conv8_load(F.PROJ + proj_b(g) + (long)(t0 + 8 * bto - 3) * 128 + 8 * bco, 128, (c > 0) || (bto > 0), rawB);
    conv8_load(F.PROJ + proj_x(h) + (long)(t0 + 8 * xto - 3) * 64 + 8 * xco, 64, (c > 0) || (xto > 0), rawX);
    {
        float d0, d1, ac0, ac1; const float tot = chunk_acum(F, c, h, d0, d1, ac0, ac1);
        coef[2 * lane] = d0 * __expf(tot - ac0); coef[2 * lane + 1] = d1 * __expf(tot - ac1);
        if (lane == 0) F.DECAY[c * 16 + h] = __expf(tot);
    }
    if (F.tid < 256) {
        const int co = bco, to = bto; float o[8][8];
        const int ch = 1024 + g * 128 + 8 * co;
        conv8_apply(rawB, F.conv_w + ch, F.conv_b + ch, o);
#pragma unroll
        for (int e = 0; e < 8; ++e) { const int n = 8 * co + e;
            u32x4 w; w.x = cvtpk(o[0][e], o[1][e]); w.y = cvtpk(o[2][e], o[3][e]); w.z = cvtpk(o[4][e], o[5][e]); w.w = cvtpk(o[6][e], o[7][e]);
            *(LAS u32x4*)(lds + n * 256 + ((to ^ (n & 15)) * 16)) = w; }
    }
    __syncthreads();
    LAS unsigned char* xt = lds + 32768 + hh * 8192;
    const int fr = lane & 15, fq = lane >> 4;
#pragma unroll 1
    for (int ph = 0; ph < 2; ++ph) {
        {
            const int co = xco, to = xto; float o[8][8];
            const int ch = h * 64 + 32 * ph + 8 * co;
            conv8_apply(rawX, F.conv_w + ch, F.conv_b + ch, o);
            if (ph == 0) conv8_load(F.PROJ + proj_x(h) + (long)(t0 + 8 * xto - 3) * 64 + 32 + 8 * xco, 64, (c > 0) || (xto > 0), rawX);
            float cf[8];
#pragma unroll
            for (int tt = 0; tt < 8; ++tt) cf[tt] = coef[8 * to + tt];
#pragma unroll
            for (int e = 0; e < 8; ++e) { const int pl = 8 * co + e;
                u32x4 w; w.x = cvtpk(o[0][e] * cf[0], o[1][e] * cf[1]); w.y = cvtpk(o[2][e] * cf[2], o[3][e] * cf[3]); w.z = cvtpk(o[4][e] * cf[4], o[5][e] * cf[5]); w.w = cvtpk(o[6][e] * cf[6], o[7][e] * cf[7]);
                *(LAS u32x4*)(xt + pl * 256 + ((to ^ (pl & 15)) * 16)) = w; }
        }
        LDS_WAIT();
        f32x4 acc[8][2];
#pragma unroll
        for (int nf = 0; nf < 8; ++nf) { acc[nf][0] = (f32x4){0.f, 0.f, 0.f, 0.f}; acc[nf][1] = (f32x4){0.f, 0.f, 0.f, 0.f}; }
#pragma unroll
        for (int ks = 0; ks < 4; ++ks) {
            bf16x8 xb[2];
#pragma unroll
            for (int pf = 0; pf < 2; ++pf) { const int p = 16 * pf + fr; xb[pf] = *(const LAS bf16x8*)(xt + p * 256 + (((4 * ks + fq) ^ (p & 15)) * 16)); }
#pragma unroll
            for (int nf = 0; nf < 8; ++nf) { const int n = 16 * nf + fr; const bf16x8 ba = *(const LAS bf16x8*)(lds + n * 256 + (((4 * ks + fq) ^ (n & 15)) * 16));
                acc[nf][0] = __builtin_amdgcn_mfma_f32_16x16x32_bf16(ba, xb[0], acc[nf][0], 0, 0, 0);
                acc[nf][1] = __builtin_amdgcn_mfma_f32_16x16x32_bf16(ba, xb[1], acc[nf][1], 0, 0, 0); }
        }
        bf16* sb = F.STATES + ((size_t)(c * 16 + h) * 64 + 32 * ph) * 128;
#pragma unroll
        for (int nf = 0; nf < 8; ++nf)
#pragma unroll
            for (int pf = 0; pf < 2; ++pf) *(u32x2*)(sb + (size_t)(16 * pf + fr) * 128 + 16 * nf + 4 * fq) = (u32x2){cvtpk(acc[nf][pf][0], acc[nf][pf][1]), cvtpk(acc[nf][pf][2], acc[nf][pf][3])};
        LDS_WAIT();
    }
    __syncthreads();
}

__device__ __forceinline__ void attn_stage(Frame& F, int qb, int kvh, LAS unsigned char* lds) {
    const int tid = F.tid;
    if (tid >= 256) {
        const int t2 = tid - 256;
#pragma unroll
        for (int i = 0; i < 8; ++i) { const int idx = t2 + 256 * i, key = idx >> 3, ch = idx & 7; const int row = qb * 128 - 128 + key;
            u32x4 v = (u32x4){0u, 0u, 0u, 0u};
            if (row >= 0) v = *(const u32x4*)(F.PROJ + proj_k(kvh) + (size_t)row * 64 + ch * 8);
            *(LAS u32x4*)(lds + key * 128 + ((ch ^ ((key >> 1) & 7)) * 16)) = v; }
    } else {
        const int ko = tid >> 3, dq = tid & 7; u32x4 v[8];
#pragma unroll
        for (int i = 0; i < 8; ++i) { const int row = qb * 128 - 128 + 8 * ko + i; v[i] = (u32x4){0u, 0u, 0u, 0u};
            if (row >= 0) v[i] = *(const u32x4*)(F.PROJ + proj_v(kvh) + (size_t)row * 64 + dq * 8); }
#pragma unroll
        for (int e = 0; e < 8; ++e) { const int d = 8 * dq + e; u32x4 w;
            const int sh = (e & 1) * 16;
#define VSEL(i) ((e < 2 ? v[i].x : e < 4 ? v[i].y : e < 6 ? v[i].z : v[i].w) >> sh & 0xffffu)
            w.x = VSEL(0) | (VSEL(1) << 16); w.y = VSEL(2) | (VSEL(3) << 16); w.z = VSEL(4) | (VSEL(5) << 16); w.w = VSEL(6) | (VSEL(7) << 16);
#undef VSEL
            *(LAS u32x4*)(lds + 32768 + d * 512 + ((ko ^ (d & 31)) * 16)) = w; }
    }
}
__device__ __forceinline__ void attn_compute(Frame& F, int qb, int kvh, LAS unsigned char* lds) {
    const int lane = F.lane;
    const int g = F.wave >> 1, head = kvh * 4 + g, qhalf = F.wave & 1, ql = lane & 31, hi = lane >> 5;
    const float slope2 = LOG2E * exp2f(-0.5f * (float)(head + 1)), sink2 = F.sinks[head] * LOG2E;
    const f32x4* ga4 = (const f32x4*)(F.g_att + head * 64);
#pragma unroll 1
    for (int pass = 0; pass < 2; ++pass) {
        const int a0 = qhalf * 64 + pass * 32, a = a0 + ql; const size_t qrow = (size_t)qb * 128 + a;
        bf16x8 qf[4];
#pragma unroll
        for (int ks = 0; ks < 4; ++ks) qf[ks] = *(const bf16x8*)(F.PROJ + proj_q(head) + qrow * 64 + 16 * ks + 8 * hi);
        f32x16 st[5];
#pragma unroll
        for (int kt = 0; kt < 5; ++kt) {
            f32x16 s = {};
            const int key = a0 + 32 * kt + ql;
#pragma unroll
            for (int ks = 0; ks < 4; ++ks) { const bf16x8 kf = *(const LAS bf16x8*)(lds + key * 128 + (((2 * ks + hi) ^ ((key >> 1) & 7)) * 16));
                s = __builtin_amdgcn_mfma_f32_32x32x16_bf16(kf, qf[ks], s, 0, 0, 0); }
            st[kt] = s;
        }
        float m = sink2;
#pragma unroll
        for (int kt = 0; kt < 5; ++kt)
#pragma unroll
            for (int r = 0; r < 16; ++r) { const int j = a0 + 32 * kt + (r & 3) + 8 * (r >> 2) + 4 * hi; const int dist = a + 128 - j;
                const bool valid = (dist >= 0) && (dist < 128) && (qb > 0 || j >= 128);
                const float s2 = valid ? st[kt][r] * (0.125f * LOG2E) - slope2 * (float)dist : -INFINITY;
                st[kt][r] = s2; m = fmaxf(m, s2); }
        m = fmaxf(m, __shfl_xor(m, 32));
        float l = 0.f;
#pragma unroll
        for (int kt = 0; kt < 5; ++kt)
#pragma unroll
            for (int r = 0; r < 16; ++r) { const float p = __builtin_amdgcn_exp2f(st[kt][r] - m); st[kt][r] = p; l += p; }
        l += __shfl_xor(l, 32);
        l += __builtin_amdgcn_exp2f(sink2 - m);
        f32x16 o0 = {}, o1 = {};
#pragma unroll
        for (int kt = 0; kt < 5; ++kt)
#pragma unroll
            for (int s = 0; s < 2; ++s) {
                u32x4 pw; pw.x = cvtpk(st[kt][8 * s + 0], st[kt][8 * s + 1]); pw.y = cvtpk(st[kt][8 * s + 2], st[kt][8 * s + 3]); pw.z = cvtpk(st[kt][8 * s + 4], st[kt][8 * s + 5]); pw.w = cvtpk(st[kt][8 * s + 6], st[kt][8 * s + 7]);
                const bf16x8 pf = __builtin_bit_cast(bf16x8, pw);
                const int kc = ((a0 + 32 * kt) >> 3) + 2 * s;
#pragma unroll
                for (int db = 0; db < 2; ++db) { const int d = 32 * db + ql;
                    const u32x2 lo = *(const LAS u32x2*)(lds + 32768 + d * 512 + ((kc ^ (d & 31)) * 16) + 8 * hi);
                    const u32x2 hi2 = *(const LAS u32x2*)(lds + 32768 + d * 512 + (((kc + 1) ^ (d & 31)) * 16) + 8 * hi);
                    const u32x4 vw = (u32x4){lo.x, lo.y, hi2.x, hi2.y};
                    const bf16x8 vf = __builtin_bit_cast(bf16x8, vw);
                    if (db == 0) o0 = __builtin_amdgcn_mfma_f32_32x32x16_bf16(vf, pf, o0, 0, 0, 0); else o1 = __builtin_amdgcn_mfma_f32_32x32x16_bf16(vf, pf, o1, 0, 0, 0); }
            }
        const float inv = 1.0f / l; float ssq = 0.f;
#pragma unroll
        for (int r = 0; r < 16; ++r) { o0[r] *= inv; o1[r] *= inv; ssq += o0[r] * o0[r] + o1[r] * o1[r]; }
        ssq += __shfl_xor(ssq, 32);
        if (hi == 0) F.SSQA[qrow * 16 + head] = ssq;
        bf16* orow = F.MIX + qrow * DM + head * 64;
#pragma unroll
        for (int rq = 0; rq < 4; ++rq) {
            const int d0 = 8 * rq + 4 * hi;
            { const f32x4 gg = ga4[d0 >> 2]; *(u32x2*)(orow + d0) = (u32x2){cvtpk(o0[4 * rq] * gg[0], o0[4 * rq + 1] * gg[1]), cvtpk(o0[4 * rq + 2] * gg[2], o0[4 * rq + 3] * gg[3])}; }
            { const f32x4 gg = ga4[(32 + d0) >> 2]; *(u32x2*)(orow + 32 + d0) = (u32x2){cvtpk(o1[4 * rq] * gg[0], o1[4 * rq + 1] * gg[1]), cvtpk(o1[4 * rq + 2] * gg[2], o1[4 * rq + 3] * gg[3])}; }
        }
    }
}

__device__ __forceinline__ void sample_attn_pair(Frame& F, int item0) {
    const int lane = F.lane, w = F.wave, it = item0 + (w >> 2), kq = w & 3, b = it >> 2, kvh = it & 3;
    LAS float* pl = (LAS float*)(F.lds + w * 512);
    LAS float* part = (LAS float*)(F.lds + 4096 + w * 1088);
    const float* trow = F.TAIL + (size_t)(128 + b) * NPROJ;
    const float* q = trow + C_Q + kvh * 256;
    const float* Kc = F.cache_k + ((size_t)b * 128 * 4 + kvh) * 64; const float* Vc = F.cache_v + ((size_t)b * 128 * 4 + kvh) * 64;
    float* Ko = F.out + O_KS + ((size_t)b * 128 * 4 + kvh) * 64; float* Vo = F.out + O_VS + ((size_t)b * 128 * 4 + kvh) * 64;
    const int key = 32 * kq + (lane & 31), dh = lane >> 5;
    f32x4 kv[8];
#pragma unroll
    for (int i = 0; i < 8; ++i) kv[i] = __builtin_nontemporal_load((const f32x4*)(Kc + (size_t)key * 256 + 32 * dh + 4 * i));
    float vv[32];
#pragma unroll
    for (int j = 0; j < 32; ++j) vv[j] = __builtin_nontemporal_load(Vc + (size_t)(32 * kq + j) * 256 + lane);
    float s[4] = {0.f, 0.f, 0.f, 0.f};
#pragma unroll
    for (int i = 0; i < 8; ++i) {
        if (key >= 1) *(f32x4*)(Ko + (size_t)(key - 1) * 256 + 32 * dh + 4 * i) = kv[i];
#pragma unroll
        for (int g = 0; g < 4; ++g) { const f32x4 qv = *(const f32x4*)(q + g * 64 + 32 * dh + 4 * i);
            s[g] += (kv[i][0] * qv[0] + kv[i][1] * qv[1]) + (kv[i][2] * qv[2] + kv[i][3] * qv[3]); }
    }
    float mloc[4], lloc[4];
#pragma unroll
    for (int g = 0; g < 4; ++g) {
        const int head = kvh * 4 + g; const float slope2 = LOG2E * exp2f(-0.5f * (float)(head + 1));
        float sc = s[g] + __shfl_xor(s[g], 32);
        sc = (key >= 1) ? sc * (0.125f * LOG2E) - slope2 * (float)(128 - key) : -INFINITY;
        float m = sc;
#pragma unroll
        for (int o = 1; o < 32; o <<= 1) m = fmaxf(m, __shfl_xor(m, o));
        m = fmaxf(m, -1e30f);
        const float p = __builtin_amdgcn_exp2f(sc - m);
        float l = p;
#pragma unroll
        for (int o = 1; o < 32; o <<= 1) l += __shfl_xor(l, o);
        if (dh == 0) pl[(lane & 31) * 4 + g] = p;
        mloc[g] = m; lloc[g] = l;
    }
    LDS_WAIT();
    float o[4] = {0.f, 0.f, 0.f, 0.f};
#pragma unroll
    for (int j = 0; j < 32; ++j) {
        const int kj = 32 * kq + j;
        if (kj >= 1) Vo[(size_t)(kj - 1) * 256 + lane] = vv[j];
        const f32x4 pj = *(const LAS f32x4*)(pl + j * 4);
        o[0] += pj[0] * vv[j]; o[1] += pj[1] * vv[j]; o[2] += pj[2] * vv[j]; o[3] += pj[3] * vv[j];
    }
    if (lane < 4) { part[lane] = (lane == 0) ? mloc[0] : (lane == 1) ? mloc[1] : (lane == 2) ? mloc[2] : mloc[3];
                    part[4 + lane] = (lane == 0) ? lloc[0] : (lane == 1) ? lloc[1] : (lane == 2) ? lloc[2] : lloc[3]; }
#pragma unroll
    for (int g = 0; g < 4; ++g) part[16 + g * 64 + lane] = o[g];
    __syncthreads();
    if (kq == 0) {
        const float kn = trow[C_K + kvh * 64 + lane], vn = trow[C_V + kvh * 64 + lane];
        Ko[127 * 256 + lane] = kn; Vo[127 * 256 + lane] = vn;
        const size_t row = (size_t)LP + b;
#pragma unroll
        for (int g = 0; g < 4; ++g) {
            const int head = kvh * 4 + g; const float sink2 = F.sinks[head] * LOG2E;
            const float sn = wave_sum(kn * q[g * 64 + lane]) * (0.125f * LOG2E);
            float m = fmaxf(sn, sink2);
#pragma unroll
            for (int qq = 0; qq < 4; ++qq) m = fmaxf(m, part[qq * 272 + g]);
            float l = __builtin_amdgcn_exp2f(sn - m) + __builtin_amdgcn_exp2f(sink2 - m), ov = __builtin_amdgcn_exp2f(sn - m) * vn;
#pragma unroll
            for (int qq = 0; qq < 4; ++qq) { const float f = __builtin_amdgcn_exp2f(part[qq * 272 + g] - m); l += f * part[qq * 272 + 4 + g]; ov += f * part[qq * 272 + 16 + g * 64 + lane]; }
            ov = ov / l;
            const float ssq = wave_sum(ov * ov);
            if (lane == 0) F.SSQA[row * 16 + head] = ssq;
            F.MIX[row * DM + head * 64 + lane] = (bf16)(cvtpk(ov * F.g_att[head * 64 + lane], 0.f) & 0xffffu);
        }
    }
    __syncthreads();
}
__device__ __forceinline__ void sample_ssd_item(Frame& F, int b, int h) {
    const int lane = F.lane, g = h >> 3, nq = lane & 15, prow = lane >> 4;
    const float* trow = F.TAIL + (size_t)(128 + b) * NPROJ;
    const float* sc = F.state_conv + (size_t)b * 3 * CONVD;
    float xs_l;
    { const int ch = h * 64 + lane;
      float y = F.conv_b[ch] + sc[ch] * F.conv_w[ch] + sc[CONVD + ch] * F.conv_w[CONVD + ch] + sc[2 * CONVD + ch] * F.conv_w[2 * CONVD + ch] + trow[C_X + ch] * F.conv_w[3 * CONVD + ch];
      xs_l = silu_f(y); }
    float Bv[8], Cv[8];
#pragma unroll
    for (int e = 0; e < 8; ++e) {
        { const int ch = 1024 + g * 128 + 8 * nq + e;
          float y = F.conv_b[ch] + sc[ch] * F.conv_w[ch] + sc[CONVD + ch] * F.conv_w[CONVD + ch] + sc[2 * CONVD + ch] * F.conv_w[2 * CONVD + ch] + trow[C_X + ch] * F.conv_w[3 * CONVD + ch];
          Bv[e] = silu_f(y); }
        { const int ch = 1280 + g * 128 + 8 * nq + e;
          float y = F.conv_b[ch] + sc[ch] * F.conv_w[ch] + sc[CONVD + ch] * F.conv_w[CONVD + ch] + sc[2 * CONVD + ch] * F.conv_w[2 * CONVD + ch] + trow[C_X + ch] * F.conv_w[3 * CONVD + ch];
          Cv[e] = silu_f(y); }
    }
    const size_t row = (size_t)LP + b;
    const float dt = F.DT[row * 16 + h], a = -expf(F.a_log[h]), dec = expf(dt * a), dsk = F.d_skip[h];
    const float* h0 = F.state_ssm + ((size_t)(b * 16 + h) * 64) * 128; float* ho = F.out + O_HS + ((size_t)(b * 16 + h) * 64) * 128;
    float ykeep = 0.f;
#pragma unroll 4
    for (int st = 0; st < 16; ++st) {
        const int p = 4 * st + prow; const float xp = __shfl(xs_l, p) * dt;
        const f32x4 a0 = __builtin_nontemporal_load((const f32x4*)(h0 + (size_t)p * 128 + 8 * nq)), a1 = __builtin_nontemporal_load((const f32x4*)(h0 + (size_t)p * 128 + 8 * nq + 4));
        f32x4 n0, n1; float part = 0.f;
#pragma unroll
        for (int e = 0; e < 4; ++e) { n0[e] = a0[e] * dec + xp * Bv[e]; n1[e] = a1[e] * dec + xp * Bv[4 + e]; part += n0[e] * Cv[e] + n1[e] * Cv[4 + e]; }
        *(f32x4*)(ho + (size_t)p * 128 + 8 * nq) = n0; *(f32x4*)(ho + (size_t)p * 128 + 8 * nq + 4) = n1;
        part += __shfl_xor(part, 1); part += __shfl_xor(part, 2); part += __shfl_xor(part, 4); part += __shfl_xor(part, 8);
        if (nq == st) ykeep = part;
    }
    const int pm = 4 * nq + prow;
    const float xm = __shfl(xs_l, pm), z = trow[C_Z + h * 64 + pm];
    const float y = (ykeep + dsk * xm) * silu_f(z);
    const float ssq = wave_sum(y * y);
    if (lane == 0) F.SSQS[row * 16 + h] = ssq;
    F.MIX[row * DM + 1024 + h * 64 + pm] = (bf16)(cvtpk(y * F.g_ssm[h * 64 + pm], 0.f) & 0xffffu);
}

__device__ __forceinline__ void ph3(Frame& F) {
    for (int rep = 0; rep < 1 + ((PROBE_SUB >> 0) & 1); ++rep)
    for (int it = F.bid; it < 256; it += F.G) ssd_a_item(F, it >> 1, it & 1);
    for (int rep = 0; rep < 1 + ((PROBE_SUB >> 1) & 1); ++rep)
    for (int it = F.bid; it < 512; it += 2 * F.G) {
        const int it2 = it + F.G;
        attn_stage(F, it >> 2, it & 3, F.lds);
        if (it2 < 512) attn_stage(F, it2 >> 2, it2 & 3, F.lds + 65536);
        __syncthreads();
        attn_compute(F, it >> 2, it & 3, F.lds);
        if (it2 < 512) attn_compute(F, it2 >> 2, it2 & 3, F.lds + 65536);
        __syncthreads();
    }
    for (int rep = 0; rep < 1 + ((PROBE_SUB >> 2) & 1); ++rep)
    for (int wi = F.bid * 8 + F.wave; wi < NB * 16; wi += F.G * 8) sample_ssd_item(F, wi >> 4, wi & 15);
    for (int rep = 0; rep < 1 + ((PROBE_SUB >> 3) & 1); ++rep)
    for (int it = F.bid; it < NB * 2; it += F.G) sample_attn_pair(F, 2 * it);
    for (int i = F.bid * 512 + F.tid; i < 129 * 2048; i += F.G * 512) { const int m = i >> 11, c = i & 2047; ((f32x4*)F.MODF)[i] = mod4(F, m, 1024 + c); }
    const int gt = F.bid * 512 + F.tid, NT = F.G * 512;
    for (int i = gt; i < 32768; i += NT) { const int j = i >> 8, cc = i & 255; F.out[O_KP + i] = F.TAIL[(size_t)j * NPROJ + C_K + cc]; F.out[O_VP + i] = F.TAIL[(size_t)j * NPROJ + C_V + cc]; }
    for (int i = gt; i < 3 * CONVD; i += NT) { const int r = i / CONVD, ch = i % CONVD; F.out[O_CP + i] = F.TAIL[(size_t)(125 + r) * NPROJ + C_X + ch]; }
    for (int i = gt; i < NB * 3 * CONVD; i += NT) { const int b = i / (3 * CONVD), r = (i / CONVD) % 3, ch = i % CONVD;
        F.out[O_CS + i] = (r < 2) ? F.state_conv[(size_t)(b * 3 + r + 1) * CONVD + ch] : F.TAIL[(size_t)(128 + b) * NPROJ + C_X + ch]; }
}

__device__ __forceinline__ void ph4(Frame& F) {
    for (int e = F.bid * 512 + F.tid; e < 131072; e += F.G * 512) {
        const int h = e >> 13; float hv = 0.f;
#pragma unroll 1
        for (int c0 = 0; c0 < 128; c0 += 32) {
            float s[32], d[32];
#pragma unroll
            for (int i = 0; i < 32; ++i) { s[i] = __uint_as_float((unsigned)__builtin_nontemporal_load(F.STATES + (size_t)(c0 + i) * 131072 + e) << 16); d[i] = F.DECAY[(c0 + i) * 16 + h]; }
#pragma unroll
            for (int i = 0; i < 32; ++i) { F.HPREV[(size_t)(c0 + i) * 131072 + e] = (bf16)(cvtpk(hv, 0.f) & 0xffffu); hv = hv * d[i] + s[i]; }
        }
        F.out[O_HP + e] = hv;
    }
}

__device__ __forceinline__ void ssd_c_item(Frame& F, int c, int g) {
    LAS unsigned char* lds = F.lds;
    const int lane = F.lane, w = F.wave, tid = F.tid, t0 = c * 128, fr = lane & 15, fq = lane >> 4;
    LAS float* acl = (LAS float*)(lds + 98304); LAS float* dtl = (LAS float*)(lds + 102400);
    {
        float d0, d1, ac0, ac1; (void)chunk_acum(F, c, g * 8 + w, d0, d1, ac0, ac1);
        acl[w * 128 + 2 * lane] = ac0; acl[w * 128 + 2 * lane + 1] = ac1; dtl[w * 128 + 2 * lane] = d0; dtl[w * 128 + 2 * lane + 1] = d1;
    }
    {
        const int isC = tid >> 8, t2 = tid & 255, co = t2 & 15, to = t2 >> 4; float o[8][8];
        const int ch = (isC ? 1280 : 1024) + g * 128 + 8 * co;
        conv_block<8>(F.PROJ + (isC ? proj_c(g) : proj_b(g)) + (long)(t0 + 8 * to - 3) * 128 + 8 * co, 128, (c > 0) || (to > 0), F.conv_w + ch, F.conv_b + ch, o);
        LAS unsigned char* img = lds + (isC ? 0 : 32768);
#pragma unroll
        for (int tt = 0; tt < 8; ++tt) { const int t = 8 * to + tt;
            u32x4 wv; wv.x = cvtpk(o[tt][0], o[tt][1]); wv.y = cvtpk(o[tt][2], o[tt][3]); wv.z = cvtpk(o[tt][4], o[tt][5]); wv.w = cvtpk(o[tt][6], o[tt][7]);
            *(LAS u32x4*)(img + t * 256 + ((co ^ (t & 15)) * 16)) = wv; }
    }
    __syncthreads();
    f32x4 cb[8];
#pragma unroll
    for (int sf = 0; sf < 8; ++sf) cb[sf] = (f32x4){0.f, 0.f, 0.f, 0.f};
    {
        const int l = 16 * w + fr;
#pragma unroll
        for (int ks = 0; ks < 4; ++ks) {
            const bf16x8 cf = *(const LAS bf16x8*)(lds + l * 256 + (((4 * ks + fq) ^ (l & 15)) * 16));
#pragma unroll
            for (int sf = 0; sf < 8; ++sf) if (sf <= w) { const int s = 16 * sf + fr;
                const bf16x8 bfr = *(const LAS bf16x8*)(lds + 32768 + s * 256 + (((4 * ks + fq) ^ (s & 15)) * 16));
                cb[sf] = __builtin_amdgcn_mfma_f32_16x16x32_bf16(bfr, cf, cb[sf], 0, 0, 0); }
        }
    }
    __syncthreads();
    const int l = 16 * w + fr; const size_t trow = (size_t)t0 + l;
    const int co4 = tid & 15, cto = (tid >> 4) & 15;
    u32x2 rawc[11], rawn[11];
    if (tid < 256) conv4_load(F.PROJ + proj_x(g * 8) + (long)(t0 + 8 * cto - 3) * 64 + 4 * co4, 64, (c > 0) || (cto > 0), rawc);
    const int hp_p = tid >> 3, hp_c = (tid & 7) * 2;
    u32x4 hq0, hq1; u32x2 zw[4], zn[4];
    { const bf16* hp = F.HPREV + ((size_t)(c * 16 + g * 8) * 64) * 128 + (size_t)hp_p * 128 + hp_c * 8;
      hq0 = *(const u32x4*)hp; hq1 = *(const u32x4*)(hp + 8);
      const bf16* zp = F.PROJ + proj_z(g * 8) + trow * 64;
#pragma unroll
      for (int pf = 0; pf < 4; ++pf) zn[pf] = __builtin_nontemporal_load((const u32x2*)(zp + 16 * pf + 4 * fq));
      *(LAS u32x4*)(lds + 106496 + hp_p * 256 + ((hp_c ^ (hp_p & 15)) * 16)) = hq0; *(LAS u32x4*)(lds + 106496 + hp_p * 256 + (((hp_c + 1) ^ (hp_p & 15)) * 16)) = hq1; }
    __syncthreads();
#pragma unroll 1
    for (int hh = 0; hh < 8; ++hh) {
        const int h = g * 8 + hh;
        if (hh < 7) {
            const bf16* hp = F.HPREV + ((size_t)(c * 16 + h + 1) * 64) * 128 + (size_t)hp_p * 128 + hp_c * 8;
            hq0 = *(const u32x4*)hp; hq1 = *(const u32x4*)(hp + 8);
        }
#pragma unroll
        for (int pf = 0; pf < 4; ++pf) zw[pf] = zn[pf];
        if (hh < 7) { const bf16* zp = F.PROJ + proj_z(h + 1) + trow * 64;
#pragma unroll
            for (int pf = 0; pf < 4; ++pf) zn[pf] = __builtin_nontemporal_load((const u32x2*)(zp + 16 * pf + 4 * fq)); }
        if (tid < 256 && hh < 7) conv4_load(F.PROJ + proj_x(h + 1) + (long)(t0 + 8 * cto - 3) * 64 + 4 * co4, 64, (c > 0) || (cto > 0), rawn);
        {
            const float al = acl[hh * 128 + l];
#pragma unroll
            for (int sf = 0; sf < 8; ++sf) if (sf <= (w | 1)) {
                const int s0 = 16 * sf + 4 * fq; float mv[4];
#pragma unroll
                for (int r = 0; r < 4; ++r) { const int sx = s0 + r; mv[r] = (sf <= w && sx <= l) ? cb[sf][r] * __expf(al - acl[hh * 128 + sx]) : 0.f; }
                *(LAS u32x2*)(lds + 32768 + l * 256 + (((s0 >> 3) ^ (l & 15)) * 16) + (s0 & 7) * 2) = (u32x2){cvtpk(mv[0], mv[1]), cvtpk(mv[2], mv[3])};
            }
        }
        f32x4 y1[4], y2[4];
#pragma unroll
        for (int pf = 0; pf < 4; ++pf) { y1[pf] = (f32x4){0.f, 0.f, 0.f, 0.f}; y2[pf] = (f32x4){0.f, 0.f, 0.f, 0.f}; }
#pragma unroll
        for (int ks = 0; ks < 4; ++ks) {
            const bf16x8 cf = *(const LAS bf16x8*)(lds + l * 256 + (((4 * ks + fq) ^ (l & 15)) * 16));
#pragma unroll
            for (int pf = 0; pf < 4; ++pf) { const int p = 16 * pf + fr; const bf16x8 hfr = *(const LAS bf16x8*)(lds + 106496 + p * 256 + (((4 * ks + fq) ^ (p & 15)) * 16));
                y2[pf] = __builtin_amdgcn_mfma_f32_16x16x32_bf16(hfr, cf, y2[pf], 0, 0, 0); }
        }
        if (tid < 256) {
            float o[8][4];
            const int ch = h * 64 + 4 * co4;
            conv4_apply(rawc, F.conv_w + ch, F.conv_b + ch, o);
#pragma unroll
            for (int tt = 0; tt < 8; ++tt) { const int t = 8 * cto + tt;
                *(LAS u32x2*)(lds + 81920 + t * 128 + co4 * 8) = (u32x2){cvtpk(o[tt][0], o[tt][1]), cvtpk(o[tt][2], o[tt][3])}; }
            float dv[8];
#pragma unroll
            for (int tt = 0; tt < 8; ++tt) dv[tt] = dtl[hh * 128 + 8 * cto + tt];
#pragma unroll
            for (int e = 0; e < 4; ++e) { const int p = 4 * co4 + e;
                u32x4 wv; wv.x = cvtpk(o[0][e] * dv[0], o[1][e] * dv[1]); wv.y = cvtpk(o[2][e] * dv[2], o[3][e] * dv[3]); wv.z = cvtpk(o[4][e] * dv[4], o[5][e] * dv[5]); wv.w = cvtpk(o[6][e] * dv[6], o[7][e] * dv[7]);
                *(LAS u32x4*)(lds + 65536 + p * 256 + ((cto ^ (p & 15)) * 16)) = wv; }
#pragma unroll
            for (int i = 0; i < 11; ++i) rawc[i] = rawn[i];
        }
        __syncthreads();
#pragma unroll
        for (int ks = 0; ks < 4; ++ks) {
            if (32 * ks <= 16 * w + 15) {
                const bf16x8 mf = *(const LAS bf16x8*)(lds + 32768 + l * 256 + (((4 * ks + fq) ^ (l & 15)) * 16));
#pragma unroll
                for (int pf = 0; pf < 4; ++pf) { const int p = 16 * pf + fr; const bf16x8 xf = *(const LAS bf16x8*)(lds + 65536 + p * 256 + (((4 * ks + fq) ^ (p & 15)) * 16));
                    y1[pf] = __builtin_amdgcn_mfma_f32_16x16x32_bf16(xf, mf, y1[pf], 0, 0, 0); }
            }
        }
        {
            const float ea = __expf(acl[hh * 128 + l]), dsk = F.d_skip[h]; float ssq = 0.f;
            bf16* op = F.MIX + trow * DM + 1024 + h * 64;
#pragma unroll
            for (int pf = 0; pf < 4; ++pf) { const int p0 = 16 * pf + 4 * fq;
                const u32x2 xw = *(const LAS u32x2*)(lds + 81920 + l * 128 + p0 * 2); const f32x4 gs = *(const f32x4*)(F.g_ssm + h * 64 + p0);
                const float xv[4] = {bflo(xw.x), bfhi(xw.x), bflo(xw.y), bfhi(xw.y)}, zv[4] = {bflo(zw[pf].x), bfhi(zw[pf].x), bflo(zw[pf].y), bfhi(zw[pf].y)};
                float yo[4];
#pragma unroll
                for (int r = 0; r < 4; ++r) { const float y = (y1[pf][r] + ea * y2[pf][r] + dsk * xv[r]) * silu_f(zv[r]); ssq += y * y; yo[r] = y * gs[r]; }
                *(u32x2*)(op + p0) = (u32x2){cvtpk(yo[0], yo[1]), cvtpk(yo[2], yo[3])}; }
            ssq += __shfl_xor(ssq, 16); ssq += __shfl_xor(ssq, 32);
            if (fq == 0) F.SSQS[trow * 16 + h] = ssq;
        }
        if (hh < 7) { *(LAS u32x4*)(lds + 106496 + hp_p * 256 + ((hp_c ^ (hp_p & 15)) * 16)) = hq0; *(LAS u32x4*)(lds + 106496 + hp_p * 256 + (((hp_c + 1) ^ (hp_p & 15)) * 16)) = hq1; }
        __syncthreads();
    }
}
__device__ __forceinline__ void ph5(Frame& F) {
    for (int it = F.bid; it < 256; it += F.G) ssd_c_item(F, it >> 1, it & 1);
}

template <int NF, int N, bool I8>
__device__ __forceinline__ void skinny_group(f32x4 (&acc)[NF][2], const bf16* const (&bp)[NF], const bf16* ap, int K) {
    bf16x8 bfr[N][NF], af[N][2];
#pragma unroll
    for (int i = 0; i < N; ++i) {
#pragma unroll
        for (int b = 0; b < NF; ++b) bfr[i][b] = *(const bf16x8*)(bp[b] + i * 32);
#pragma unroll
        for (int mf = 0; mf < 2; ++mf) af[i][mf] = *(const bf16x8*)(ap + (size_t)mf * 16 * K + i * 32);
    }
    __builtin_amdgcn_sched_barrier(0);
#pragma unroll
    for (int i = 0; i < N; ++i)
#pragma unroll
        for (int mf = 0; mf < 2; ++mf)
#pragma unroll
            for (int b = 0; b < NF; ++b) {
                if constexpr (I8) acc[b][mf] = __builtin_bit_cast(f32x4, __builtin_amdgcn_mfma_i32_16x16x64_i8(__builtin_bit_cast(i32x4, bfr[i][b]), __builtin_bit_cast(i32x4, af[i][mf]), __builtin_bit_cast(i32x4, acc[b][mf]), 0, 0, 0));
                else acc[b][mf] = __builtin_amdgcn_mfma_f32_16x16x32_bf16(bfr[i][b], af[i][mf], acc[b][mf], 0, 0, 0);
            }
    __builtin_amdgcn_sched_barrier(0);
}
template <int MODE, bool I8 = false>
__device__ __forceinline__ void skinny_units(Frame& F, const bf16* A, const bf16* Bt, int K, int ngroups) {
    constexpr int NF = (MODE == 1 || MODE == 3) ? 4 : 2;
    const int lane = F.lane, w = F.wave, fr = lane & 15, fq = lane >> 4, kw = K >> 3, nks = kw >> 5;
    LAS f32x4* red = (LAS f32x4*)F.lds;
    for (int unit = F.bid; unit < 4 * ngroups; unit += F.G) {
        const int mg = unit & 3, ng = unit >> 2;
        f32x4 acc[NF][2];
#pragma unroll
        for (int b = 0; b < NF; ++b) { acc[b][0] = (f32x4){0.f, 0.f, 0.f, 0.f}; acc[b][1] = (f32x4){0.f, 0.f, 0.f, 0.f}; }
        const bf16* bp[NF];
#pragma unroll
        for (int b = 0; b < NF; ++b) {
            int brow;
            if (MODE == 3) brow = (ng >> 2) * 256 + (ng & 3) * 32 + (b >> 1) * 128 + (b & 1) * 16;
            else brow = ng * (NF * 16) + b * 16;
            bp[b] = Bt + (size_t)(brow + fr) * K + w * kw + 8 * fq;
        }
        const bf16* ap = A + (size_t)(mg * 32 + fr) * K + w * kw + 8 * fq;
        int ks = 0;
        if (NF == 2) {
#pragma unroll 1
            for (; ks + 8 <= nks; ks += 8) { const bf16* bq[NF];
#pragma unroll
                for (int b = 0; b < NF; ++b) bq[b] = bp[b] + ks * 32;
                skinny_group<NF, (NF == 2 ? 8 : 1), I8>(acc, bq, ap + ks * 32, K); }
        }
#pragma unroll 1
        for (; ks + 4 <= nks; ks += 4) { const bf16* bq[NF];
#pragma unroll
            for (int b = 0; b < NF; ++b) bq[b] = bp[b] + ks * 32;
            skinny_group<NF, 4, I8>(acc, bq, ap + ks * 32, K); }
#pragma unroll 1
        for (; ks < nks; ++ks) { const bf16* bq[NF];
#pragma unroll
            for (int b = 0; b < NF; ++b) bq[b] = bp[b] + ks * 32;
            skinny_group<NF, 1, I8>(acc, bq, ap + ks * 32, K); }
#pragma unroll
        for (int b = 0; b < NF; ++b)
#pragma unroll
            for (int mf = 0; mf < 2; ++mf) red[((w * NF + b) * 2 + mf) * 64 + lane] = acc[b][mf];
        __syncthreads();
        {
            const int b = w >> 1, mf = w & 1, m = mg * 32 + mf * 16 + fr; const size_t row = (size_t)LP + m;
            const bool active = (MODE == 3) ? (w < 4) : (w < 2 * NF);
            if (active) {
                f32x4 s0 = (f32x4){0.f, 0.f, 0.f, 0.f}, s1 = (f32x4){0.f, 0.f, 0.f, 0.f};
#pragma unroll
                for (int ww = 0; ww < 8; ++ww) {
                    if (MODE == 3) { s0 += red[((ww * NF + b) * 2 + mf) * 64 + lane]; s1 += red[((ww * NF + b + 2) * 2 + mf) * 64 + lane]; }
                    else if (MODE == 2) { if (ww < 4) s0 += red[((ww * NF + b) * 2 + mf) * 64 + lane]; else s1 += red[((ww * NF + b) * 2 + mf) * 64 + lane]; }
                    else s0 += red[((ww * NF + b) * 2 + mf) * 64 + lane];
                }
                if (MODE == 1) {
                    const int col = ng * 64 + b * 16 + 4 * fq;
                    *(f32x4*)(F.TAIL + (size_t)(128 + m) * NPROJ + col) = s0;
                } else if (MODE == 3) {
                    const int col = ng * 32 + b * 16 + 4 * fq;
                    float h[4];
                    if (I8) {
                        i32x4 g0 = (i32x4){0, 0, 0, 0}, u0 = (i32x4){0, 0, 0, 0};
#pragma unroll
                        for (int ww = 0; ww < 8; ++ww) { g0 += __builtin_bit_cast(i32x4, red[((ww * NF + b) * 2 + mf) * 64 + lane]); u0 += __builtin_bit_cast(i32x4, red[((ww * NF + b + 2) * 2 + mf) * 64 + lane]); }
                        const int wrow = (ng >> 2) * 256 + (ng & 3) * 32 + b * 16 + 4 * fq; const float sa = F.ASC[row];
                        const f32x4 sg = *(const f32x4*)(F.WSC + wrow), su = *(const f32x4*)(F.WSC + wrow + 128);
#pragma unroll
                        for (int r = 0; r < 4; ++r) { s0[r] = (float)g0[r] * (sa * sg[r]); s1[r] = (float)u0[r] * (sa * su[r]); }
                    }
#pragma unroll
                    for (int r = 0; r < 4; ++r) h[r] = silu_f(s0[r]) * s1[r];
                    *(u32x2*)(F.HB + row * DFF + col) = (u32x2){cvtpk(h[0], h[1]), cvtpk(h[2], h[3])};
                } else {
                    f32x4 v = s0;
                    if (MODE == 4 && I8) {
                        i32x4 t0 = (i32x4){0, 0, 0, 0};
#pragma unroll
                        for (int ww = 0; ww < 8; ++ww) t0 += __builtin_bit_cast(i32x4, red[((ww * NF + b) * 2 + mf) * 64 + lane]);
                        const float sa = F.HSC[row]; const f32x4 wsd = *(const f32x4*)(F.WSCD + ng * 32 + b * 16 + 4 * fq);
#pragma unroll
                        for (int r = 0; r < 4; ++r) v[r] = (float)t0[r] * (sa * wsd[r]);
                    }
                    if (MODE == 2) {
                        const f32x4* pa = (const f32x4*)(F.SSQA + row * 16); const f32x4* ps = (const f32x4*)(F.SSQS + row * 16);
                        float sa = 0.f, ss = 0.f;
#pragma unroll
                        for (int i = 0; i < 4; ++i) { const f32x4 a = pa[i], c = ps[i]; sa += (a[0] + a[1]) + (a[2] + a[3]); ss += (c[0] + c[1]) + (c[2] + c[3]); }
                        const float ra = 1.0f / sqrtf(sa * (1.0f / 1024.0f) + EPS), rs = 1.0f / sqrtf(ss * (1.0f / 1024.0f) + EPS);
                        v = s0 * ra + s1 * rs;
                    }
                    const int col = ng * 32 + b * 16 + 4 * fq;
                    bf16* O = (MODE == 2) ? F.MIXOUT : F.FB; float* SQ = (MODE == 2) ? F.SSQ2S : F.SSQ4S;
                    *(u32x2*)(O + row * DM + col) = (u32x2){cvtpk(v[0], v[1]), cvtpk(v[2], v[3])};
                    float q = (v[0] * v[0] + v[1] * v[1]) + (v[2] * v[2] + v[3] * v[3]);
                    q += __shfl_xor(q, 16); q += __shfl_xor(q, 32);
                    if (fq == 0) SQ[m * 128 + ng * 2 + b] = q;
                }
            }
        }
        __syncthreads();
    }
}

struct P7In { f32x4 x[8]; u32x2 m[8]; float sq; };
__device__ __forceinline__ void p7_load(const Frame& F, int r, const float* xrow, P7In& in) {
    row_load8(xrow, F.lane, in.x);
    const u32x2* mo = (const u32x2*)(F.MIXOUT + (size_t)r * DM);
#pragma unroll
    for (int j = 0; j < 8; ++j) in.m[j] = __builtin_nontemporal_load(mo + F.lane + 64 * j);
    in.sq = (F.lane < 32) ? F.SSQ2[(size_t)r * 32 + F.lane] : 0.f;
}
template <bool LDSP>
__device__ __forceinline__ void p7_proc(const Frame& F, int r, P7In& in, const LAS f32x4* T, const f32x4* mod) {
    const int lane = F.lane;
    const float r1 = 1.0f / sqrtf(wave_sum(in.sq) * (1.0f / DM) + EPS);
    float ss = 0.f; u32x2* o1 = (u32x2*)(F.X1 + (size_t)r * DM);
#pragma unroll
    for (int j = 0; j < 8; ++j) {
        f32x4 cA; if (LDSP) cA = T[lane + 64 * j]; else cA = mod[lane + 64 * j] * ((const f32x4*)F.g_post_mix)[lane + 64 * j];
        const f32x4 mv = (f32x4){bflo(in.m[j].x), bfhi(in.m[j].x), bflo(in.m[j].y), bfhi(in.m[j].y)};
        const f32x4 v = in.x[j] + cA * (mv * r1); in.x[j] = v;
        ss += (v[0] * v[0] + v[1] * v[1]) + (v[2] * v[2] + v[3] * v[3]);
        o1[lane + 64 * j] = (u32x2){cvtpk(v[0], v[1]), cvtpk(v[2], v[3])};
    }
    const float r2 = 1.0f / sqrtf(wave_sum(ss) * (1.0f / DM) + EPS);
    float amax = 0.f;
#pragma unroll
    for (int j = 0; j < 8; ++j) {
        f32x4 cB, cC; if (LDSP) { cB = T[512 + lane + 64 * j]; cC = T[1024 + lane + 64 * j]; }
        else { cB = ((const f32x4*)F.g_pre_ffn)[lane + 64 * j] * (mod[2 * 512 + lane + 64 * j] + 1.0f); cC = mod[512 + lane + 64 * j]; }
        const f32x4 u = (in.x[j] * r2) * cB + cC; in.x[j] = u;
        amax = fmaxf(amax, fmaxf(fmaxf(fabsf(u[0]), fabsf(u[1])), fmaxf(fabsf(u[2]), fabsf(u[3]))));
    }
    amax = fmaxf(wave_max(amax), 1e-20f);
    const float qs = 127.0f / amax;
    if (lane == 0) F.ASC[r] = amax * (1.0f / 127.0f);
    unsigned* orow = (unsigned*)(F.U8 + (size_t)r * DM);
#pragma unroll
    for (int j = 0; j < 8; ++j) orow[lane + 64 * j] = pack_i8(in.x[j][0] * qs, in.x[j][1] * qs, in.x[j][2] * qs, in.x[j][3] * qs);
}
__device__ __forceinline__ void ph7(Frame& F) {
    LAS f32x4* T = (LAS f32x4*)F.lds;
    { const int i = F.tid; const f32x4* mod = (const f32x4*)(F.MODF + (size_t)128 * 8192);
      T[i] = mod[i] * ((const f32x4*)F.g_post_mix)[i]; T[512 + i] = ((const f32x4*)F.g_pre_ffn)[i] * (mod[2 * 512 + i] + 1.0f); T[1024 + i] = mod[512 + i]; }
    __syncthreads();
    const int gw = F.bid * 8 + F.wave, NGW = F.G * 8, lane = F.lane;
    for (int n = gw; n < 2 * DFF; n += NGW) quant_row<4>(F.WguT + (size_t)n * DM, F.Wgu8 + (size_t)n * DM, F.WSC + n, lane);
    for (int n = gw; n < DM; n += NGW) quant_row<11>(F.WdT + (size_t)n * DFF, F.Wd8 + (size_t)n * DFF, F.WSCD + n, lane);
    {
        P7In a, b; int r = gw;
        if (r < LP) p7_load(F, r, F.xp + (size_t)r * DM, a);
#pragma unroll 1
        for (; r < LP; r += 2 * NGW) {
            const int r1 = r + NGW, r2 = r1 + NGW;
            if (r1 < LP) p7_load(F, r1, F.xp + (size_t)r1 * DM, b);
            p7_proc<true>(F, r, a, T, nullptr);
            if (r2 < LP) p7_load(F, r2, F.xp + (size_t)r2 * DM, a);
            if (r1 < LP) p7_proc<true>(F, r1, b, T, nullptr);
        }
    }
    for (int r = LP + gw; r < MT; r += NGW) {
        P7In a; p7_load(F, r, F.xs + (size_t)(r - LP) * DM, a);
        a.sq = F.SSQ2S[(r - LP) * 128 + lane] + F.SSQ2S[(r - LP) * 128 + 64 + lane];
        p7_proc<false>(F, r, a, T, (const f32x4*)(F.MODF + (size_t)(r - LP) * 8192));
    }
}
__device__ __forceinline__ void ph_hq(Frame& F) {
    const int gw = F.bid * 8 + F.wave, NGW = F.G * 8;
#pragma unroll 1
    for (int r = gw; r < MT; r += NGW) quant_row<11>(F.HB + (size_t)r * DFF, F.H8 + (size_t)r * DFF, F.HSC + r, F.lane);
}
struct P10In { u32x2 x[8]; u32x2 f[8]; float sq; };
__device__ __forceinline__ void p10_load(const Frame& F, int r, P10In& in) {
    const u32x2* xo = (const u32x2*)(F.X1 + (size_t)r * DM); const u32x2* fo = (const u32x2*)(F.FB + (size_t)r * DM);
#pragma unroll
    for (int j = 0; j < 8; ++j) { in.x[j] = __builtin_nontemporal_load(xo + F.lane + 64 * j); in.f[j] = __builtin_nontemporal_load(fo + F.lane + 64 * j); }
    in.sq = (F.lane < 32) ? F.SSQ4[(size_t)r * 32 + F.lane] : 0.f;
}
template <bool SAMPLE>
__device__ __forceinline__ void p10_proc(const Frame& F, int r, P10In& in, const f32x4 (&cA)[8]) {
    const float r4 = 1.0f / sqrtf(wave_sum(in.sq) * (1.0f / DM) + EPS);
    f32x4* yr = (f32x4*)(F.out + O_Y + (size_t)r * DM);
#pragma unroll
    for (int j = 0; j < 8; ++j) {
        const f32x4 fv = (f32x4){bflo(in.f[j].x), bfhi(in.f[j].x), bflo(in.f[j].y), bfhi(in.f[j].y)};
        const f32x4 xv = (f32x4){bflo(in.x[j].x), bfhi(in.x[j].x), bflo(in.x[j].y), bfhi(in.x[j].y)};
        f32x4 c; if (SAMPLE) c = ((const f32x4*)(F.MODF + (size_t)(r - LP) * 8192))[3 * 512 + F.lane + 64 * j] * ((const f32x4*)F.g_post_ffn)[F.lane + 64 * j]; else c = cA[j];
        __builtin_nontemporal_store(xv + c * (fv * r4), yr + F.lane + 64 * j);
    }
}
__device__ __forceinline__ void ph10(Frame& F) {
    const int gw = F.bid * 8 + F.wave, NGW = F.G * 8, lane = F.lane;
    f32x4 cA[8];
#pragma unroll
    for (int j = 0; j < 8; ++j) cA[j] = ((const f32x4*)(F.MODF + (size_t)128 * 8192))[3 * 512 + lane + 64 * j] * ((const f32x4*)F.g_post_ffn)[lane + 64 * j];
    {
        P10In a, b; int r = gw;
        if (r < LP) p10_load(F, r, a);
#pragma unroll 1
        for (; r < LP; r += 2 * NGW) {
            const int r1 = r + NGW, r2 = r1 + NGW;
            if (r1 < LP) p10_load(F, r1, b);
            p10_proc<false>(F, r, a, cA);
            if (r2 < LP) p10_load(F, r2, a);
            if (r1 < LP) p10_proc<false>(F, r1, b, cA);
        }
    }
    for (int r = LP + gw; r < MT; r += NGW) {
        P10In a; p10_load(F, r, a); a.sq = F.SSQ4S[(r - LP) * 128 + lane] + F.SSQ4S[(r - LP) * 128 + 64 + lane]; p10_proc<true>(F, r, a, cA);
    }
}

constexpr int N_PHASES = 12;
struct Args { const float* in[27]; float* out; unsigned char* ws; int ph_lo, ph_hi; };
__global__ void __launch_bounds__(512, 2) mk_fwd(Args args) {
    extern __shared__ __attribute__((aligned(16))) unsigned char lds_raw[];
    Frame F;
    F.lds = (LAS unsigned char*)lds_raw;
    F.tid = threadIdx.x; F.lane = F.tid & 63; F.wave = __builtin_amdgcn_readfirstlane(F.tid >> 6);
    F.G = gridDim.x; F.bid = blockIdx.x;
    unsigned char* ws = args.ws;
    F.xp = args.in[0]; F.xs = args.in[1]; F.cache_k = args.in[2]; F.cache_v = args.in[3]; F.state_conv = args.in[4]; F.state_ssm = args.in[5]; F.c_prompt = args.in[6]; F.c_sample = args.in[7];
    F.w_ada = args.in[8]; F.b_ada = args.in[9]; F.g_pre_mix = args.in[10]; F.g_post_mix = args.in[11]; F.w_in = args.in[12]; F.sinks = args.in[13]; F.g_att = args.in[14];
    F.conv_w = args.in[15]; F.conv_b = args.in[16]; F.dt_bias = args.in[17]; F.a_log = args.in[18]; F.d_skip = args.in[19]; F.g_ssm = args.in[20]; F.w_out = args.in[21];
    F.g_pre_ffn = args.in[22]; F.g_post_ffn = args.in[23]; F.w_gate = args.in[24]; F.w_up = args.in[25]; F.w_down = args.in[26];
    F.out = args.out;
    F.X1 = (bf16*)(ws + WS_X1); F.U8 = (signed char*)(ws + WS_U8); F.Wgu8 = (signed char*)(ws + WS_WGU8); F.ASC = (float*)(ws + WS_ASC); F.WSC = (float*)(ws + WS_WSC); F.H8 = (signed char*)(ws + WS_H8); F.Wd8 = (signed char*)(ws + WS_WD8); F.HSC = (float*)(ws + WS_HSC); F.WSCD = (float*)(ws + WS_WSCD); F.Win8 = (signed char*)(ws + WS_WIN8); F.U18 = (signed char*)(ws + WS_U18); F.ASC1 = (float*)(ws + WS_ASC1); F.WSC1 = (float*)(ws + WS_WSC1); F.WinT = (bf16*)(ws + WS_WIN); F.WoutT = (bf16*)(ws + WS_WOUT); F.WguT = (bf16*)(ws + WS_WGU); F.WdT = (bf16*)(ws + WS_WD);
    F.U = (bf16*)(ws + WS_U); F.PROJ = (bf16*)(ws + WS_PROJ); F.MIX = (bf16*)(ws + WS_MIX); F.MIXOUT = (bf16*)(ws + WS_MIXOUT); F.HB = (bf16*)(ws + WS_H); F.FB = (bf16*)(ws + WS_F);
    F.HPREV = (bf16*)(ws + WS_HPREV);
    F.MODP = (float*)(ws + WS_MODP); F.MODF = (float*)(ws + WS_MODF); F.DT = (float*)(ws + WS_DT); F.SSQA = (float*)(ws + WS_SSQA); F.SSQS = (float*)(ws + WS_SSQS); F.SSQ2 = (float*)(ws + WS_SSQ2); F.SSQ4 = (float*)(ws + WS_SSQ4); F.SSQ2S = (float*)(ws + WS_SSQ2S); F.SSQ4S = (float*)(ws + WS_SSQ4S);
    F.TAIL = (float*)(ws + WS_TAIL); F.STATES = (bf16*)(ws + WS_STATES); F.DECAY = (float*)(ws + WS_DECAY); F.WDT = (float*)(ws + WS_WDT);

    for (int u = F.tid; u < (LDS_BYTES - LDSCTL_OFF) / 4; u += 512) ((LAS unsigned*)(F.lds + LDSCTL_OFF))[u] = 0u;
    __syncthreads();
    XcdBarrier bar; bar.bar = (unsigned*)(ws + WS_CTL) + CW_BAR; bar.x = 0; bar.st = nullptr;
    if (MK_N_LAUNCHES == 1) bar = xcd_barrier_post((unsigned*)(ws + WS_CTL) + CW_BAR, (volatile LAS unsigned*)(F.lds + MISC_OFF) + 8);
    const int lo = args.ph_lo, hi = args.ph_hi;
#define IN(k) (lo <= (k) && (k) < hi)
#define SEAM(k) do { if (IN(k) && IN((k) + 1)) xcd_barrier(bar); } while (0)

#define RUN_G1() do { if (F.bid & 1) prep_late(F); { pg8::Gemm g{(const bf16*)F.U18, (const bf16*)F.Win8, LP, 2048, DM / 2, 0x98763210ull}; pg8::StaticOrder S; S.init(LP, 2048, F.G, F.bid); pg8::EpiProj<true> E{F.PROJ, NPROJ, F.TAIL, F.ASC1, F.WSC1}; pg8::gemm_phase<pg8::EpiProj<true>, true, true>(F.lds, g, S, E); }   \
        { pg8::Gemm g{F.U, F.WinT, LP, 2048, DM, 0xFEDCBA54ull}; pg8::StaticOrder S; S.init(LP, 2048, F.G, F.bid); pg8::EpiProj<false> E{F.PROJ, NPROJ, F.TAIL, nullptr, nullptr}; pg8::gemm_phase<pg8::EpiProj<false>>(F.lds, g, S, E); }   \
        for (int rep_ = 0; rep_ < 1 + ((PROBE_SUB >> (7 + 1)) & 1); ++rep_) skinny_units<1>(F, F.U + (size_t)LP * DM, F.WinT, DM, NPROJ / 64); if (!(F.bid & 1)) prep_late(F); } while (0)
#define RUN_G2() do { if (F.bid & 1) { for (int rep_ = 0; rep_ < 1 + ((PROBE_SUB >> (7 + 2)) & 1); ++rep_) skinny_units<2>(F, F.MIX + (size_t)LP * DM, F.WoutT, DM, DM / 32); } { pg8::Gemm g{F.MIX, F.WoutT, LP, DM, DM, 0ull}; pg8::StaticOrder S; S.init(LP, DM, F.G, F.bid, 4); pg8::EpiRowSsq<true> E{F.MIXOUT, DM, F.SSQ2, F.SSQA, F.SSQS, nullptr, nullptr}; pg8::gemm_phase<pg8::EpiRowSsq<true>>(F.lds, g, S, E); } \
        if (!(F.bid & 1)) { for (int rep_ = 0; rep_ < 1 + ((PROBE_SUB >> (7 + 2)) & 1); ++rep_) skinny_units<2>(F, F.MIX + (size_t)LP * DM, F.WoutT, DM, DM / 32); } } while (0)
#define RUN_G3() do { if (F.bid & 1) { for (int rep_ = 0; rep_ < 1 + ((PROBE_SUB >> (7 + 3)) & 1); ++rep_) skinny_units<3, true>(F, (const bf16*)(F.U8 + (size_t)LP * DM), (const bf16*)F.Wgu8, DM / 2, DFF / 32); } { pg8::Gemm g{(const bf16*)F.U8, (const bf16*)F.Wgu8, LP, 2 * DFF, DM / 2, 0ull}; pg8::StaticOrder S; S.init(LP, 2 * DFF, F.G, F.bid); pg8::EpiSwiGLU E{F.HB, DFF, F.ASC, F.WSC}; pg8::gemm_phase<pg8::EpiSwiGLU, true, true>(F.lds, g, S, E); } \
        if (!(F.bid & 1)) { for (int rep_ = 0; rep_ < 1 + ((PROBE_SUB >> (7 + 3)) & 1); ++rep_) skinny_units<3, true>(F, (const bf16*)(F.U8 + (size_t)LP * DM), (const bf16*)F.Wgu8, DM / 2, DFF / 32); } } while (0)
#define RUN_G4() do { if (F.bid & 1) { for (int rep_ = 0; rep_ < 1 + ((PROBE_SUB >> (7 + 4)) & 1); ++rep_) skinny_units<4, true>(F, (const bf16*)(F.H8 + (size_t)LP * DFF), (const bf16*)F.Wd8, DFF / 2, DM / 32); } { pg8::Gemm g{(const bf16*)F.H8, (const bf16*)F.Wd8, LP, DM, DFF / 2, 0ull}; pg8::StaticOrder S; S.init(LP, DM, F.G, F.bid, 4); pg8::EpiRowSsq<false, true> E{F.FB, DM, F.SSQ4, nullptr, nullptr, F.HSC, F.WSCD}; pg8::gemm_phase<pg8::EpiRowSsq<false, true>, true, true>(F.lds, g, S, E); } \
        if (!(F.bid & 1)) { for (int rep_ = 0; rep_ < 1 + ((PROBE_SUB >> (7 + 4)) & 1); ++rep_) skinny_units<4, true>(F, (const bf16*)(F.H8 + (size_t)LP * DFF), (const bf16*)F.Wd8, DFF / 2, DM / 32); } } while (0)
#define PHASE(k, BODY) do { if (IN(k)) { BODY; if (PROBE_MASK & (1u << (k))) { xcd_barrier(bar); BODY; } } SEAM(k); if ((PROBE_SUB >> 7) & 1) SEAM(k); } while (0)
    PHASE(0, ph0(F));
    PHASE(1, ph1(F));
    PHASE(2, RUN_G1());
    PHASE(3, ph3(F));
    PHASE(4, ph4(F));
    PHASE(5, ph5(F));
    PHASE(6, RUN_G2());
    PHASE(7, ph7(F));
    PHASE(8, RUN_G3());
    PHASE(9, ph_hq(F));
    PHASE(10, RUN_G4());
    PHASE(11, ph10(F));
#undef IN
#undef SEAM
}

extern "C" void kernel_launch(void* const* d_in, const int* in_sizes, int n_in, void* d_out, int out_size, void* d_ws, size_t ws_size, hipStream_t stream) {
    static int grid = 0;
    if (grid == 0) {
        if (n_in != 27 || ws_size < WS_END) { fprintf(stderr, "kernel_launch: unexpected n_in %d / ws %zu\n", n_in, ws_size); grid = -1; return; }
        int dev = 0, cus = 0;
        if (hipGetDevice(&dev) != hipSuccess || hipDeviceGetAttribute(&cus, hipDeviceAttributeMultiprocessorCount, dev) != hipSuccess) { grid = -1; return; }
        if (hipFuncSetAttribute((const void*)mk_fwd, hipFuncAttributeMaxDynamicSharedMemorySize, LDS_BYTES) != hipSuccess) { fprintf(stderr, "kernel_launch: hipFuncSetAttribute failed\n"); grid = -1; return; }
        int per_cu = 0;
        (void)hipOccupancyMaxActiveBlocksPerMultiprocessor(&per_cu, (const void*)mk_fwd, 512, LDS_BYTES);
        (void)hipGetLastError();
        if (per_cu < 1) fprintf(stderr, "kernel_launch: occupancy query reports %d blocks per CU\n", per_cu);
        grid = cus;
    }
    if (grid < 0) return;
    (void)hipMemsetAsync((char*)d_ws + WS_CTL, 0, CTL_ZERO_BYTES, stream);
    Args a{};
    for (int i = 0; i < 27; ++i) a.in[i] = (const float*)d_in[i];
    a.out = (float*)d_out; a.ws = (unsigned char*)d_ws;
    if (MK_N_LAUNCHES == 1) {
        a.ph_lo = 0; a.ph_hi = N_PHASES;
        hipLaunchKernelGGL(mk_fwd, dim3(grid), dim3(512), LDS_BYTES, stream, a);
    } else {
        for (int p = 0; p < N_PHASES; ++p) { a.ph_lo = p; a.ph_hi = p + 1; hipLaunchKernelGGL(mk_fwd, dim3(grid), dim3(512), LDS_BYTES, stream, a); }
    }
}
```

Baseline: 1.389 ms.

## Quantize output projection to int8 and stage epilogue scales in LDS

Adds a new phase that quantizes the mixer output to int8 and switches the output-projection GEMM (prompt and decode paths) to the int8 path, with fused weight quantization strips for gate/up and out weights in the late prep. Epilogues now stage per-row and per-column scales in LDS instead of reading them from global memory. Also included: a retiled input-projection GEMM, restructured modulation LDS loads, a reordered tail-row loop in the final phase, and a smaller control memset. These aim to cut bf16 GEMM time and global-memory traffic, at the cost of more quantization error and an extra phase barrier.

After: 1.208 ms. 13.0% less time.

```diff
diff --git a/kernel.hip b/kernel.hip
--- a/kernel.hip
+++ b/kernel.hip
@@ -70,18 +70,22 @@
 constexpr size_t WS_U = 156 * MiB;
 constexpr size_t WS_F = 333 * MiB;
 constexpr size_t WS_U8 = 156 * MiB;
-constexpr size_t WS_WGU8 = 189 * MiB;
+constexpr size_t WS_WGU8 = 90 * MiB;
 constexpr size_t WS_ASC = 512 * 1024;
 constexpr size_t WS_WSC = 640 * 1024;
 constexpr size_t WS_ASC1 = 896 * 1024;
 constexpr size_t WS_WSC1 = 976 * 1024;
 constexpr size_t WS_U18 = 351 * MiB;
 constexpr size_t WS_WIN8 = 416 * MiB;
+constexpr size_t WS_MIX8 = 156 * MiB;
+constexpr size_t WS_WOUT8 = 448 * MiB;
+constexpr size_t WS_MSC = 896 * 1024;
+constexpr size_t WS_WSC2 = 992 * 1024;
 constexpr size_t WS_HSC = 704 * 1024;
 constexpr size_t WS_WSCD = 832 * 1024;
 constexpr size_t WS_WD8 = 66 * MiB;
 constexpr size_t WS_H8 = 90 * MiB;
-static_assert(WS_H8 + (size_t)MT * DFF <= 189 * MiB && WS_WD8 + (size_t)DM * DFF <= 90 * MiB, "int8 overlays");
+static_assert(WS_H8 + (size_t)MT * DFF <= 189 * MiB && WS_WD8 + (size_t)DM * DFF <= 90 * MiB && WS_WGU8 + (size_t)2 * DFF * DM <= 134 * MiB, "int8 overlays");
 constexpr size_t WS_PROJ = 221 * MiB;
 constexpr size_t WS_X1 = 221 * MiB;
 constexpr size_t WS_MIXOUT = 286 * MiB;
@@ -143,12 +147,15 @@
 
 template <bool I8_>
 struct EpiProj {
-    static constexpr bool MID = false;
+    static constexpr bool MID = false; static constexpr int PBIT = I8_ ? 19 : 20;
     bf16_t* O; int ldc; float* tail; const float* asc; const float* wsc;
-    __device__ __forceinline__ void begin(const Unit&, int, LAS unsigned char*) const {}
+    __device__ __forceinline__ void begin(const Unit& u, int ui, LAS unsigned char* lds) const {
+        if (I8_) { const int tid = threadIdx.x; ((LAS float*)(lds + TBL_OFF))[(ui & 1) * 512 + tid] = (tid < 256) ? asc[u.pm * BM + tid] : wsc[u.pn * BM + (tid - 256)]; }
+    }
     __device__ __forceinline__ void mid(f32x4 (&)[2][2][4][2], int, int, int, LAS unsigned char*) const {}
-    __device__ __forceinline__ void operator()(const f32x4 (&acc)[2][2][4][2], const Unit& u, int, int wr, int wc, int fr, int fq, LAS unsigned char*) const {
+    __device__ __forceinline__ void operator()(const f32x4 (&acc)[2][2][4][2], const Unit& u, int ui, int wr, int wc, int fr, int fq, LAS unsigned char* lds) const {
         const int row0 = u.pm * BM + wr * 64 + fr, col0 = u.pn * BM + wc * 32 + 8 * fq;
+        const LAS float* T = (const LAS float*)(lds + TBL_OFF) + (ui & 1) * 512;
 #pragma unroll
         for (int ai = 0; ai < 2; ++ai)
 #pragma unroll
@@ -158,7 +165,7 @@
                 for (int bj = 0; bj < 2; ++bj) {
                     const int col = col0 + bj * HALF;
                     f32x4 v0, v1;
-                    if (I8_) { const float sa = asc[row]; const f32x4 w0 = *(const f32x4*)(wsc + col), w1 = *(const f32x4*)(wsc + col + 4);
+                    if (I8_) { const float sa = T[wr * 64 + fr + ai * HALF + m * 16]; const LAS f32x4* wt = (const LAS f32x4*)(T + 256 + wc * 32 + 8 * fq + bj * HALF); const f32x4 w0 = wt[0], w1 = wt[1];
                       const i32x4 i0 = __builtin_bit_cast(i32x4, acc[ai][bj][m][0]), i1 = __builtin_bit_cast(i32x4, acc[ai][bj][m][1]);
 #pragma unroll
                       for (int j = 0; j < 4; ++j) { v0[j] = (float)i0[j] * (sa * w0[j]); v1[j] = (float)i1[j] * (sa * w1[j]); } }
@@ -173,23 +180,26 @@
     }
 };
 struct EpiSwiGLU {
-    static constexpr bool MID = false;
+    static constexpr bool MID = false; static constexpr int PBIT = 16;
     bf16_t* O; int ldc; const float* asc; const float* wsc;
-    __device__ __forceinline__ void begin(const Unit&, int, LAS unsigned char*) const {}
+    __device__ __forceinline__ void begin(const Unit& u, int ui, LAS unsigned char* lds) const {
+        const int tid = threadIdx.x; ((LAS float*)(lds + TBL_OFF))[(ui & 1) * 512 + tid] = (tid < 256) ? asc[u.pm * BM + tid] : wsc[u.pn * BM + (tid - 256)];
+    }
     __device__ __forceinline__ void mid(f32x4 (&)[2][2][4][2], int, int, int, LAS unsigned char*) const {}
-    __device__ __forceinline__ void operator()(const f32x4 (&acc)[2][2][4][2], const Unit& u, int, int wr, int wc, int fr, int fq, LAS unsigned char*) const {
+    __device__ __forceinline__ void operator()(const f32x4 (&acc)[2][2][4][2], const Unit& u, int ui, int wr, int wc, int fr, int fq, LAS unsigned char* lds) const {
         const int row0 = u.pm * BM + wr * 64 + fr, col0 = u.pn * HALF + wc * 32 + 8 * fq;
+        const LAS float* T = (const LAS float*)(lds + TBL_OFF) + (ui & 1) * 512;
 #pragma unroll
         for (int ai = 0; ai < 2; ++ai)
 #pragma unroll
             for (int m = 0; m < 4; ++m) {
                 bf16_t* rowp = O + (size_t)(row0 + ai * HALF + m * 16) * ldc + col0;
-                const float sa = asc[row0 + ai * HALF + m * 16];
+                const float sa = T[wr * 64 + fr + ai * HALF + m * 16];
                 float h[8];
 #pragma unroll
                 for (int n = 0; n < 2; ++n) {
-                    const int wr0 = u.pn * BM + wc * 32 + 8 * fq + 4 * n;
-                    const f32x4 sg = *(const f32x4*)(wsc + wr0), su = *(const f32x4*)(wsc + wr0 + HALF);
+                    const int wt0 = 256 + wc * 32 + 8 * fq + 4 * n;
+                    const f32x4 sg = *(const LAS f32x4*)(T + wt0), su = *(const LAS f32x4*)(T + wt0 + HALF);
                     const i32x4 gi = __builtin_bit_cast(i32x4, acc[ai][0][m][n]), ui = __builtin_bit_cast(i32x4, acc[ai][1][m][n]);
 #pragma unroll
                     for (int j = 0; j < 4; ++j) { const float g = (float)gi[j] * (sa * sg[j]), up = (float)ui[j] * (sa * su[j]); h[n * 4 + j] = silu_f(g) * up; }
@@ -201,9 +211,10 @@
 };
 template <bool MID_, bool I8_ = false>
 struct EpiRowSsq {
-    static constexpr bool MID = MID_;
+    static constexpr bool MID = MID_; static constexpr int PBIT = I8_ ? 17 : 18;
     bf16_t* O; int ldc; float* ssq; const float* ssqa; const float* ssqs; const float* asc; const float* wsc;
     __device__ __forceinline__ void begin(const Unit& u, int ui, LAS unsigned char* lds) const {
+        if (I8_) { const int tid = threadIdx.x; ((LAS float*)(lds + TBL_OFF))[(ui & 1) * 512 + tid] = (tid < 256) ? asc[u.pm * BM + tid] : wsc[u.pn * BM + (tid - 256)]; }
         if (MID_) {
             const int tid = threadIdx.x;
             if (tid < 256) {
@@ -244,7 +255,7 @@
 #pragma unroll
                 for (int bj = 0; bj < 2; ++bj) {
                     f32x4 v0, v1;
-                    if (I8_) { const float sa = asc[row]; const f32x4 w0 = *(const f32x4*)(wsc + col0 + bj * HALF), w1 = *(const f32x4*)(wsc + col0 + bj * HALF + 4);
+                    if (I8_) { const LAS float* TI = (const LAS float*)(lds + TBL_OFF) + (ui & 1) * 512; const float sa = TI[rt]; const LAS f32x4* wt = (const LAS f32x4*)(TI + 256 + wc * 32 + 8 * fq + bj * HALF); const f32x4 w0 = wt[0], w1 = wt[1];
                         const i32x4 i0 = __builtin_bit_cast(i32x4, acc[ai][bj][m][0]), i1 = __builtin_bit_cast(i32x4, acc[ai][bj][m][1]);
 #pragma unroll
                         for (int j = 0; j < 4; ++j) { v0[j] = (float)i0[j] * (sa * w0[j]); v1[j] = (float)i1[j] * (sa * w1[j]); } }
@@ -327,6 +338,7 @@
         }
         if constexpr (ALIGN_EPI) { if (wr == 0) PG8_BAR; }
         E(acc, cur, ui, wr, wc, fr, fq, lds);
+        if constexpr ((PROBE_SUB >> Epi::PBIT) & 1u) { PG8_SCHED; E(acc, cur, ui, wr, wc, fr, fq, lds); }
         if (!has_next) break;
 #pragma unroll
         for (int a = 0; a < 2; ++a)
@@ -425,7 +437,7 @@
     const float *xp, *xs, *cache_k, *cache_v, *state_conv, *state_ssm, *c_prompt, *c_sample, *w_ada, *b_ada, *g_pre_mix, *g_post_mix, *w_in, *sinks, *g_att,
         *conv_w, *conv_b, *dt_bias, *a_log, *d_skip, *g_ssm, *w_out, *g_pre_ffn, *g_post_ffn, *w_gate, *w_up, *w_down;
     float* out;
-    signed char *U8, *Wgu8, *H8, *Wd8, *Win8, *U18; float *ASC, *WSC, *HSC, *WSCD, *ASC1, *WSC1;
+    signed char *U8, *Wgu8, *H8, *Wd8, *Win8, *U18, *MIX8, *Wout8; float *ASC, *WSC, *HSC, *WSCD, *ASC1, *WSC1, *MSC, *WSC2;
     bf16 *X1, *WinT, *WoutT, *WguT, *WdT, *U, *PROJ, *MIX, *MIXOUT, *HB, *FB, *HPREV;
     float *MODP, *MODF, *DT, *SSQA, *SSQS, *SSQ2, *SSQ4, *SSQ2S, *SSQ4S, *TAIL, *DECAY, *WDT; bf16* STATES;
 };
@@ -479,8 +491,8 @@
         const int id = tid + 512 * i, row = id >> 5, ch = id & 31;
         f32x4 a = (f32x4){0.f, 0.f, 0.f, 0.f}, b = a;
         if (row <= 128) { const float* src = (row < 128 ? F.c_sample + (size_t)row * DM : F.c_prompt) + k0 + 8 * ch; a = *(const f32x4*)src; b = *(const f32x4*)(src + 4); }
-        u32x4 o; o.x = cvtpk(a[0] / (1.f + __expf(-a[0])), a[1] / (1.f + __expf(-a[1]))); o.y = cvtpk(a[2] / (1.f + __expf(-a[2])), a[3] / (1.f + __expf(-a[3])));
-        o.z = cvtpk(b[0] / (1.f + __expf(-b[0])), b[1] / (1.f + __expf(-b[1]))); o.w = cvtpk(b[2] / (1.f + __expf(-b[2])), b[3] / (1.f + __expf(-b[3])));
+        u32x4 o; o.x = cvtpk(silu_f(a[0]), silu_f(a[1])); o.y = cvtpk(silu_f(a[2]), silu_f(a[3]));
+        o.z = cvtpk(silu_f(b[0]), silu_f(b[1])); o.w = cvtpk(silu_f(b[2]), silu_f(b[3]));
         *(LAS u32x4*)(lds + row * 512 + ((ch ^ (row & 15)) * 16)) = o;
     }
     __syncthreads();
@@ -510,19 +522,28 @@
             for (int t = 0; t < 2; ++t) { const int sx = 2 * sp + t; LAS unsigned char* tb = tile + t * 1024;
                 *(LAS u32x2*)(tb + (lane >> 2) * 32 + (lane & 3) * 8) = (u32x2){cvtpk(wv[sx][0][0], wv[sx][0][1]), cvtpk(wv[sx][0][2], wv[sx][0][3])};
                 *(LAS u32x2*)(tb + (16 + (lane >> 2)) * 32 + (lane & 3) * 8) = (u32x2){cvtpk(wv[sx][1][0], wv[sx][1][1]), cvtpk(wv[sx][1][2], wv[sx][1][3])}; }
+            bf16x8 af[2][9];
+#pragma unroll
+            for (int t = 0; t < 2; ++t) { const int chunk = kh * 16 + 4 * (2 * sp + t) + fq;
+#pragma unroll
+                for (int mf = 0; mf < 9; ++mf) af[t][mf] = *(const LAS bf16x8*)(lds + (16 * mf + fr) * 512 + ((chunk ^ fr) * 16)); }
+            __builtin_amdgcn_sched_barrier(0);
             LDS_WAIT();
-#pragma unroll
-            for (int t = 0; t < 2; ++t) { const int sx = 2 * sp + t; const LAS unsigned char* tb = tile + t * 1024;
-                unsigned e[8];
-#pragma unroll
-                for (int j = 0; j < 8; ++j) e[j] = *(const LAS unsigned short*)(tb + (8 * fq + j) * 32 + fr * 2);
-                const u32x4 bw = (u32x4){e[0] | (e[1] << 16), e[2] | (e[3] << 16), e[4] | (e[5] << 16), e[6] | (e[7] << 16)};
+            unsigned e[2][8];
+#pragma unroll
+            for (int t = 0; t < 2; ++t)
+#pragma unroll
+                for (int j = 0; j < 8; ++j) e[t][j] = *(const LAS unsigned short*)(tile + t * 1024 + (8 * fq + j) * 32 + fr * 2);
+            __builtin_amdgcn_sched_barrier(0);
+            LDS_WAIT();
+#pragma unroll
+            for (int t = 0; t < 2; ++t) {
+                const u32x4 bw = (u32x4){e[t][0] | (e[t][1] << 16), e[t][2] | (e[t][3] << 16), e[t][4] | (e[t][5] << 16), e[t][6] | (e[t][7] << 16)};
                 const bf16x8 bfrag = __builtin_bit_cast(bf16x8, bw);
-                const int chunk = kh * 16 + 4 * sx + fq;
-#pragma unroll
-                for (int mf = 0; mf < 9; ++mf) { const bf16x8 af = *(const LAS bf16x8*)(lds + (16 * mf + fr) * 512 + ((chunk ^ fr) * 16));
-                    acc[mf] = __builtin_amdgcn_mfma_f32_16x16x32_bf16(bfrag, af, acc[mf], 0, 0, 0); } }
-            LDS_WAIT();
+#pragma unroll
+                for (int mf = 0; mf < 9; ++mf) acc[mf] = __builtin_amdgcn_mfma_f32_16x16x32_bf16(bfrag, af[t][mf], acc[mf], 0, 0, 0);
+            }
+            __builtin_amdgcn_sched_barrier(0);
         }
         if (kh == 1) {
 #pragma unroll
@@ -541,20 +562,75 @@
     f32x4 s = ((const f32x4*)F.b_ada)[idx4];
     const f32x4* p = (const f32x4*)F.MODP + (size_t)mrow * 3072 + idx4;
 #pragma unroll
-    for (int k = 0; k < 8; ++k) s += __builtin_nontemporal_load(p + (size_t)k * 129 * 3072);
+    for (int k = 0; k < 8; ++k) s += p[(size_t)k * 129 * 3072];
     return s;
 }
 __device__ __forceinline__ void ph0(Frame& F) {
     const int gt = F.bid * 512 + F.tid, NT = F.G * 512;
     for (int i = gt; i < 16 * DM; i += NT) { const int h = i & 15, k = i >> 4; F.WDT[h * DM + k] = F.w_in[(size_t)k * INW + NPROJ + h]; }
-    for (int vb = F.bid; vb < 256; vb += F.G) mod_kslab(F, vb, 0, 2);
+    for (int vb = F.bid; vb < 256; vb += F.G) mod_kslab(F, vb, 0, 6);
     LAS float* scr = (LAS float*)(F.lds + F.wave * 16384);
-    transpose_range(F, 0, F.bid * 8 + F.wave, TI_IN + TI_OUT, F.G * 8, scr);
+    transpose_range(F, 0, F.bid * 8 + F.wave, TI_IN, F.G * 8, scr);
+}
+template <bool isout>
+__device__ __forceinline__ void wgu_strip(Frame& F, int sid) {
+    LAS unsigned char* lds = F.lds;
+    const int tid = F.tid, lane = F.lane, w = F.wave;
+    const int mtx = isout ? 0 : sid / 176, nb = isout ? sid : sid - mtx * 176, n0 = 32 * nb;
+    constexpr int ldw = isout ? DM : DFF;
+    const float* src = (isout ? F.w_out : (mtx ? F.w_up : F.w_gate)) + n0;
+    const int r0 = isout ? n0 : (n0 >> 7) * 256 + mtx * 128 + (n0 & 127);
+    signed char* dst8 = isout ? F.Wout8 : F.Wgu8; float* dsc = isout ? F.WSC2 : F.WSC;
+    constexpr int S = 4104;
+    const int c = tid & 7, kp = tid >> 3;
+    float am[4] = {0.f, 0.f, 0.f, 0.f};
+#pragma unroll 1
+    for (int pass = 0; pass < 16; pass += 8) {
+        f32x4 a[8][2];
+#pragma unroll
+        for (int q = 0; q < 8; ++q) { const float* p = src + (size_t)((pass + q) * 128 + 2 * kp) * ldw + 4 * c;
+            a[q][0] = __builtin_nontemporal_load((const f32x4*)p); a[q][1] = __builtin_nontemporal_load((const f32x4*)(p + ldw)); }
+#pragma unroll
+        for (int q = 0; q < 8; ++q)
+#pragma unroll
+            for (int j = 0; j < 4; ++j) { const unsigned pk = cvtpk(a[q][0][j], a[q][1][j]);
+                am[j] = fmaxf(am[j], fmaxf(fabsf(bflo(pk)), fabsf(bfhi(pk))));
+                *(LAS unsigned*)(lds + (4 * c + j) * S + ((pass + q) * 64 + kp) * 4) = pk; }
+    }
+    LAS float* red = (LAS float*)(lds + 131584);
+#pragma unroll
+    for (int j = 0; j < 4; ++j) { am[j] = fmaxf(am[j], __shfl_xor(am[j], 8)); am[j] = fmaxf(am[j], __shfl_xor(am[j], 16)); am[j] = fmaxf(am[j], __shfl_xor(am[j], 32)); }
+    if (lane < 8) {
+#pragma unroll
+        for (int j = 0; j < 4; ++j) red[w * 32 + 4 * lane + j] = am[j];
+    }
+    __syncthreads();
+#pragma unroll 1
+    for (int q = 0; q < 4; ++q) {
+        const int n = 4 * w + q;
+        float mx = red[n];
+#pragma unroll
+        for (int ww = 1; ww < 8; ++ww) mx = fmaxf(mx, red[ww * 32 + n]);
+        mx = fmaxf(mx, 1e-30f);
+        const float qs = 127.0f / mx;
+        if (lane == 0) dsc[r0 + n] = mx * (1.0f / 127.0f);
+        unsigned* dst = (unsigned*)(dst8 + (size_t)(r0 + n) * DM);
+        u32x2 v[8];
+#pragma unroll
+        for (int i = 0; i < 8; ++i) v[i] = *(const LAS u32x2*)(lds + n * S + (i * 256 + lane * 4) * 2);
+#pragma unroll
+        for (int i = 0; i < 8; ++i) dst[i * 64 + lane] = pack_i8(bflo(v[i].x) * qs, bfhi(v[i].x) * qs, bflo(v[i].y) * qs, bfhi(v[i].y) * qs);
+    }
+    __syncthreads();
 }
 __device__ __forceinline__ void prep_late(Frame& F) {
-    for (int vb = F.bid; vb < 256; vb += F.G) mod_kslab(F, vb, 64, 4);
+    for (int sid = F.bid; sid < 416; sid += F.G) { if (sid < 352) wgu_strip<false>(F, sid); else wgu_strip<true>(F, sid - 352); }
     LAS float* scr = (LAS float*)(F.lds + F.wave * 16384);
-    transpose_range(F, TI_IN + TI_OUT, F.bid * 8 + F.wave, TI_G + TI_U + TI_D, F.G * 8, scr);
+    constexpr int TB = TI_IN + TI_OUT + TI_G + TI_U;
+    if (F.G == 256) {
+        if (F.bid < 160) transpose_range(F, TB, 10 * F.bid + F.wave, 10 * F.bid + 10, 8, scr);
+        else transpose_range(F, TB, 1600 + (F.bid - 160) * 8 + F.wave, TI_D, 96 * 8, scr);
+    } else transpose_range(F, TB, F.bid * 8 + F.wave, TI_D, F.G * 8, scr);
     __syncthreads();
 }
 
@@ -572,25 +648,52 @@
 #pragma unroll
     for (int j = 0; j < NCH; ++j) d[lane + 64 * j] = (u32x2){pack_i8(bflo(v[j].x) * qs, bfhi(v[j].x) * qs, bflo(v[j].y) * qs, bfhi(v[j].y) * qs), pack_i8(bflo(v[j].z) * qs, bfhi(v[j].z) * qs, bflo(v[j].w) * qs, bfhi(v[j].w) * qs)};
 }
+template <int NCH>
+__device__ __forceinline__ void quant_load(const bf16* src, int lane, u32x4 (&v)[NCH]) {
+    const u32x4* s4 = (const u32x4*)src;
+#pragma unroll
+    for (int j = 0; j < NCH; ++j) v[j] = __builtin_nontemporal_load(s4 + lane + 64 * j);
+}
+template <int NCH>
+__device__ __forceinline__ void quant_proc(const u32x4 (&v)[NCH], signed char* dst, float* scale_out, int lane) {
+    float amax = 0.f;
+#pragma unroll
+    for (int j = 0; j < NCH; ++j)
+#pragma unroll
+        for (int e = 0; e < 4; ++e) amax = fmaxf(amax, fmaxf(fabsf(bflo(v[j][e])), fabsf(bfhi(v[j][e]))));
+    amax = fmaxf(wave_max(amax), 1e-30f);
+    const float qs = 127.0f / amax;
+    if (lane == 0) *scale_out = amax * (1.0f / 127.0f);
+    u32x2* d = (u32x2*)dst;
+#pragma unroll
+    for (int j = 0; j < NCH; ++j) d[lane + 64 * j] = (u32x2){pack_i8(bflo(v[j].x) * qs, bfhi(v[j].x) * qs, bflo(v[j].y) * qs, bfhi(v[j].y) * qs), pack_i8(bflo(v[j].z) * qs, bfhi(v[j].z) * qs, bflo(v[j].w) * qs, bfhi(v[j].w) * qs)};
+}
 __device__ __forceinline__ void row_load8(const float* p, int lane, f32x4 (&x)[8]) {
     const f32x4* xr = (const f32x4*)p;
 #pragma unroll
     for (int j = 0; j < 8; ++j) x[j] = __builtin_nontemporal_load(xr + lane + 64 * j);
 }
-__device__ __forceinline__ void dt_from_row(const Frame& F, int r, const f32x4 (&v)[8], const LAS f32x4* W4) {
+__device__ __forceinline__ float dot2bf(unsigned a, unsigned b, float c) { return __builtin_amdgcn_fdot2_f32_bf16(__builtin_bit_cast(bf16x2_t, a), __builtin_bit_cast(bf16x2_t, b), c, false); }
+__device__ __forceinline__ void dt_from_row(const Frame& F, int r, const u32x2 (&pk)[8], const LAS u32x4* W2) {
     const int lane = F.lane;
     float p[16];
 #pragma unroll
     for (int h = 0; h < 16; ++h) p[h] = 0.f;
 #pragma unroll
-    for (int j = 0; j < 8; ++j) {
+    for (int jj = 0; jj < 4; ++jj) {
 #pragma unroll
         for (int hg = 0; hg < 2; ++hg) {
-            f32x4 w[8];
-#pragma unroll
-            for (int i = 0; i < 8; ++i) w[i] = W4[(hg * 8 + i) * 512 + lane + 64 * j];
-#pragma unroll
-            for (int i = 0; i < 8; ++i) p[hg * 8 + i] += (v[j][0] * w[i][0] + v[j][1] * w[i][1]) + (v[j][2] * w[i][2] + v[j][3] * w[i][3]);
+            u32x4 w[8];
+#pragma unroll
+            for (int i = 0; i < 8; ++i) w[i] = W2[(hg * 8 + i) * 256 + lane + 64 * jj];
+#pragma unroll
+            for (int i = 0; i < 8; ++i) p[hg * 8 + i] = dot2bf(pk[2 * jj].x, w[i].x, p[hg * 8 + i]);
+#pragma unroll
+            for (int i = 0; i < 8; ++i) p[hg * 8 + i] = dot2bf(pk[2 * jj].y, w[i].y, p[hg * 8 + i]);
+#pragma unroll
+            for (int i = 0; i < 8; ++i) p[hg * 8 + i] = dot2bf(pk[2 * jj + 1].x, w[i].z, p[hg * 8 + i]);
+#pragma unroll
+            for (int i = 0; i < 8; ++i) p[hg * 8 + i] = dot2bf(pk[2 * jj + 1].y, w[i].w, p[hg * 8 + i]);
             __builtin_amdgcn_sched_barrier(0);
         }
     }
@@ -610,19 +713,19 @@
         const float x = q1 + F.dt_bias[h]; F.DT[(size_t)r * 16 + h] = x > 20.f ? x : log1pf(expf(x)); }
 }
 template <bool LDSP>
-__device__ __forceinline__ void ph1_proc(const Frame& F, int r, f32x4 (&v)[8], int mrow, const LAS f32x4* W4, const LAS f32x4* PT) {
+__device__ __forceinline__ void ph1_proc(const Frame& F, int r, f32x4 (&v)[8], int mrow, const LAS u32x4* W2, const LAS f32x4* PT) {
     const int lane = F.lane; float ss = 0.f;
 #pragma unroll
     for (int j = 0; j < 8; ++j) ss += (v[j][0] * v[j][0] + v[j][1] * v[j][1]) + (v[j][2] * v[j][2] + v[j][3] * v[j][3]);
     ss = wave_sum(ss);
     const float rs = 1.0f / sqrtf(ss * (1.0f / DM) + EPS);
-    u32x2* orow = (u32x2*)(F.U + (size_t)r * DM);
+    u32x2* orow = (u32x2*)(F.U + (size_t)r * DM); u32x2 pk[8];
 #pragma unroll
     for (int j = 0; j < 8; ++j) {
         f32x4 pa, pb;
         if (LDSP) { pa = PT[lane + 64 * j]; pb = PT[512 + lane + 64 * j]; }
         else { pa = ((const f32x4*)F.g_pre_mix)[lane + 64 * j] * (mod4(F, mrow, 512 + lane + 64 * j) + 1.0f); pb = mod4(F, mrow, lane + 64 * j); }
-        v[j] = (v[j] * rs) * pa + pb; orow[lane + 64 * j] = (u32x2){cvtpk(v[j][0], v[j][1]), cvtpk(v[j][2], v[j][3])};
+        v[j] = (v[j] * rs) * pa + pb; pk[j] = (u32x2){cvtpk(v[j][0], v[j][1]), cvtpk(v[j][2], v[j][3])}; if (!LDSP) orow[lane + 64 * j] = pk[j];
         if (!LDSP && (j & 1)) asm volatile("" ::: "memory"); }
     if (LDSP) {
         float amax = 0.f;
@@ -635,15 +738,34 @@
 #pragma unroll
         for (int j = 0; j < 8; ++j) o8[lane + 64 * j] = pack_i8(v[j][0] * qs, v[j][1] * qs, v[j][2] * qs, v[j][3] * qs);
     }
-    dt_from_row(F, r, v, W4);
+    dt_from_row(F, r, pk, W2);
 }
 __device__ __forceinline__ void ph1(Frame& F) {
-    LAS f32x4* W4 = (LAS f32x4*)F.lds;
+    LAS u32x4* W2 = (LAS u32x4*)F.lds;
     LAS f32x4* PT = (LAS f32x4*)(F.lds + P1PRM_OFF);
-    for (int i = F.tid; i < 16 * 512; i += 512) W4[i] = ((const f32x4*)F.WDT)[i];
+    const int gw = F.bid * 8 + F.wave, NGW = F.G * 8, lane = F.lane;
+    u32x4 wq[4]; const int wn0 = gw;
+    if (gw < 4096) quant_load<4>(F.WinT + (size_t)wn0 * DM, lane, wq);
+    u32x4 wq2[4]; const int gw2 = gw + NGW, wn1 = gw2;
+    if (gw2 < 4096) quant_load<4>(F.WinT + (size_t)wn1 * DM, lane, wq2);
+    for (int i = F.tid; i < 16 * 256; i += 512) { const int h = i >> 8, ln = i & 63, jj = (i >> 6) & 3;
+        const f32x4 a = ((const f32x4*)F.WDT)[h * 512 + ln + 64 * (2 * jj)], b = ((const f32x4*)F.WDT)[h * 512 + ln + 64 * (2 * jj + 1)];
+        W2[i] = (u32x4){cvtpk(a[0], a[1]), cvtpk(a[2], a[3]), cvtpk(b[0], b[1]), cvtpk(b[2], b[3])}; }
     { const int i = F.tid; PT[i] = ((const f32x4*)F.g_pre_mix)[i] * (mod4(F, 128, 512 + i) + 1.0f); PT[512 + i] = mod4(F, 128, i); }
+    if (gw < 4096) quant_proc<4>(wq, F.Win8 + (size_t)wn0 * DM, F.WSC1 + wn0, lane);
+    if (gw2 < 4096) quant_proc<4>(wq2, F.Win8 + (size_t)wn1 * DM, F.WSC1 + wn1, lane);
+    for (int i = gw + 2 * NGW; i < 4096; i += NGW) { const int n = i;
+        quant_row<4>(F.WinT + (size_t)n * DM, F.Win8 + (size_t)n * DM, F.WSC1 + n, lane); }
     __syncthreads();
-    const int gw = F.bid * 8 + F.wave, NGW = F.G * 8, lane = F.lane;
+    {
+        const bool spread = F.G >= 2 * NB;
+        const int rs0 = spread ? ((F.wave == 0 && !(F.bid & 1)) ? LP + (F.bid >> 1) : MT) : LP + gw, rstep = spread ? MT : NGW;
+        for (int r = rs0; r < MT; r += rstep) {
+            f32x4 v[8];
+            row_load8(F.xs + (size_t)(r - LP) * DM, lane, v);
+            ph1_proc<false>(F, r, v, r - LP, W2, PT);
+        }
+    }
     {
         f32x4 xa[8], xb[8];
         int r = gw;
@@ -652,16 +774,10 @@
         for (; r < LP; r += 2 * NGW) {
             const int r1 = r + NGW, r2 = r1 + NGW;
             if (r1 < LP) row_load8(F.xp + (size_t)r1 * DM, lane, xb);
-            ph1_proc<true>(F, r, xa, 128, W4, PT);
+            ph1_proc<true>(F, r, xa, 128, W2, PT);
             if (r2 < LP) row_load8(F.xp + (size_t)r2 * DM, lane, xa);
-            if (r1 < LP) ph1_proc<true>(F, r1, xb, 128, W4, PT);
-        }
-    }
-    for (int n = gw; n < NPROJ; n += NGW) quant_row<4>(F.WinT + (size_t)n * DM, F.Win8 + (size_t)n * DM, F.WSC1 + n, lane);
-    for (int r = LP + gw; r < MT; r += NGW) {
-        f32x4 v[8];
-        row_load8(F.xs + (size_t)(r - LP) * DM, lane, v);
-        ph1_proc<false>(F, r, v, r - LP, W4, PT);
+            if (r1 < LP) ph1_proc<true>(F, r1, xb, 128, W2, PT);
+        }
     }
 }
 
@@ -689,7 +805,7 @@
 #pragma unroll
             for (int e = 0; e < NCH; ++e) r[e] = 0.f;
         } else {
-            if constexpr (NCH == 8) { const u32x4 q = __builtin_nontemporal_load((const u32x4*)(base + (long)i * pitch));
+            if constexpr (NCH == 8) { const u32x4 q = *(const u32x4*)(base + (long)i * pitch);
                 r[0] = bflo(q.x); r[1] = bfhi(q.x); r[2] = bflo(q.y); r[3] = bfhi(q.y); r[4] = bflo(q.z); r[5] = bfhi(q.z); r[6] = bflo(q.w); r[7] = bfhi(q.w); }
             else { const u32x2 q = *(const u32x2*)(base + (long)i * pitch); r[0] = bflo(q.x); r[1] = bfhi(q.x); r[2] = bflo(q.y); r[3] = bfhi(q.y); }
         }
@@ -736,7 +852,7 @@
 }
 __device__ __forceinline__ void conv4_load(const bf16* base, int pitch, bool halo_valid, u32x2 (&raw)[11]) {
 #pragma unroll
-    for (int i = 0; i < 11; ++i) { raw[i] = (u32x2){0u, 0u}; if (i >= 3 || halo_valid) raw[i] = __builtin_nontemporal_load((const u32x2*)(base + (long)i * pitch)); }
+    for (int i = 0; i < 11; ++i) { raw[i] = (u32x2){0u, 0u}; if (i >= 3 || halo_valid) raw[i] = *(const u32x2*)(base + (long)i * pitch); }
 }
 __device__ __forceinline__ void conv4_apply(const u32x2 (&raw)[11], const float* cw, const float* cb, float (&out)[8][4]) {
     float w[4][4], b[4];
@@ -862,49 +978,53 @@
             *(LAS u32x4*)(lds + 32768 + d * 512 + ((ko ^ (d & 31)) * 16)) = w; }
     }
 }
-__device__ __forceinline__ void attn_compute(Frame& F, int qb, int kvh, LAS unsigned char* lds) {
+template <bool FIRST>
+__device__ __forceinline__ void attn_compute_t(Frame& F, int qb, int kvh, LAS unsigned char* lds) {
     const int lane = F.lane;
     const int g = F.wave >> 1, head = kvh * 4 + g, qhalf = F.wave & 1, ql = lane & 31, hi = lane >> 5;
     const float slope2 = LOG2E * exp2f(-0.5f * (float)(head + 1)), sink2 = F.sinks[head] * LOG2E;
-    const f32x4* ga4 = (const f32x4*)(F.g_att + head * 64);
 #pragma unroll 1
     for (int pass = 0; pass < 2; ++pass) {
         const int a0 = qhalf * 64 + pass * 32, a = a0 + ql; const size_t qrow = (size_t)qb * 128 + a;
         bf16x8 qf[4];
 #pragma unroll
         for (int ks = 0; ks < 4; ++ks) qf[ks] = *(const bf16x8*)(F.PROJ + proj_q(head) + qrow * 64 + 16 * ks + 8 * hi);
-        f32x16 st[5];
-#pragma unroll
-        for (int kt = 0; kt < 5; ++kt) {
-            f32x16 s = {};
+        const int lq = ql - 4 * hi; const float nb = -slope2 * ((float)lq + 128.0f);
+        const int t0 = 128 - a0 - 4 * hi;
+        float m = sink2, l = 0.f;
+        f32x16 o0 = {}, o1 = {};
+#pragma unroll
+        for (int kk = 0; kk < 5; ++kk) {
+            const int kt = 4 - kk;
+            f32x16 st = {};
             const int key = a0 + 32 * kt + ql;
 #pragma unroll
             for (int ks = 0; ks < 4; ++ks) { const bf16x8 kf = *(const LAS bf16x8*)(lds + key * 128 + (((2 * ks + hi) ^ ((key >> 1) & 7)) * 16));
-                s = __builtin_amdgcn_mfma_f32_32x32x16_bf16(kf, qf[ks], s, 0, 0, 0); }
-            st[kt] = s;
-        }
-        float m = sink2;
-#pragma unroll
-        for (int kt = 0; kt < 5; ++kt)
-#pragma unroll
-            for (int r = 0; r < 16; ++r) { const int j = a0 + 32 * kt + (r & 3) + 8 * (r >> 2) + 4 * hi; const int dist = a + 128 - j;
-                const bool valid = (dist >= 0) && (dist < 128) && (qb > 0 || j >= 128);
-                const float s2 = valid ? st[kt][r] * (0.125f * LOG2E) - slope2 * (float)dist : -INFINITY;
-                st[kt][r] = s2; m = fmaxf(m, s2); }
-        m = fmaxf(m, __shfl_xor(m, 32));
-        float l = 0.f;
-#pragma unroll
-        for (int kt = 0; kt < 5; ++kt)
-#pragma unroll
-            for (int r = 0; r < 16; ++r) { const float p = __builtin_amdgcn_exp2f(st[kt][r] - m); st[kt][r] = p; l += p; }
-        l += __shfl_xor(l, 32);
-        l += __builtin_amdgcn_exp2f(sink2 - m);
-        f32x16 o0 = {}, o1 = {};
-#pragma unroll
-        for (int kt = 0; kt < 5; ++kt)
+                st = __builtin_amdgcn_mfma_f32_32x32x16_bf16(kf, qf[ks], st, 0, 0, 0); }
+            float tm = -INFINITY;
+#pragma unroll
+            for (int r = 0; r < 16; ++r) { const int cr = (r & 3) + 8 * (r >> 2);
+                float s2 = st[r] * (0.125f * LOG2E) + (nb + slope2 * (float)(32 * kt + cr));
+                if (FIRST || kt == 0 || kt == 4) {
+                    bool ok = true;
+                    if (FIRST) ok = (32 * kt + cr) >= t0;
+                    if (kt == 0) ok = ok && (cr > lq);
+                    if (kt == 4) ok = ok && (cr <= lq);
+                    s2 = ok ? s2 : -INFINITY;
+                }
+                st[r] = s2; tm = fmaxf(tm, s2); }
+            tm = fmaxf(tm, __shfl_xor(tm, 32));
+            if (__any(tm > m)) {
+                const float mn = fmaxf(m, tm), f = __builtin_amdgcn_exp2f(m - mn);
+#pragma unroll
+                for (int r = 0; r < 16; ++r) { o0[r] *= f; o1[r] *= f; }
+                l *= f; m = mn;
+            }
+#pragma unroll
+            for (int r = 0; r < 16; ++r) { const float p = __builtin_amdgcn_exp2f(st[r] - m); st[r] = p; l += p; }
 #pragma unroll
             for (int s = 0; s < 2; ++s) {
-                u32x4 pw; pw.x = cvtpk(st[kt][8 * s + 0], st[kt][8 * s + 1]); pw.y = cvtpk(st[kt][8 * s + 2], st[kt][8 * s + 3]); pw.z = cvtpk(st[kt][8 * s + 4], st[kt][8 * s + 5]); pw.w = cvtpk(st[kt][8 * s + 6], st[kt][8 * s + 7]);
+                u32x4 pw; pw.x = cvtpk(st[8 * s + 0], st[8 * s + 1]); pw.y = cvtpk(st[8 * s + 2], st[8 * s + 3]); pw.z = cvtpk(st[8 * s + 4], st[8 * s + 5]); pw.w = cvtpk(st[8 * s + 6], st[8 * s + 7]);
                 const bf16x8 pf = __builtin_bit_cast(bf16x8, pw);
                 const int kc = ((a0 + 32 * kt) >> 3) + 2 * s;
 #pragma unroll
@@ -915,6 +1035,9 @@
                     const bf16x8 vf = __builtin_bit_cast(bf16x8, vw);
                     if (db == 0) o0 = __builtin_amdgcn_mfma_f32_32x32x16_bf16(vf, pf, o0, 0, 0, 0); else o1 = __builtin_amdgcn_mfma_f32_32x32x16_bf16(vf, pf, o1, 0, 0, 0); }
             }
+        }
+        l += __shfl_xor(l, 32);
+        l += __builtin_amdgcn_exp2f(sink2 - m);
         const float inv = 1.0f / l; float ssq = 0.f;
 #pragma unroll
         for (int r = 0; r < 16; ++r) { o0[r] *= inv; o1[r] *= inv; ssq += o0[r] * o0[r] + o1[r] * o1[r]; }
@@ -924,10 +1047,14 @@
 #pragma unroll
         for (int rq = 0; rq < 4; ++rq) {
             const int d0 = 8 * rq + 4 * hi;
-            { const f32x4 gg = ga4[d0 >> 2]; *(u32x2*)(orow + d0) = (u32x2){cvtpk(o0[4 * rq] * gg[0], o0[4 * rq + 1] * gg[1]), cvtpk(o0[4 * rq + 2] * gg[2], o0[4 * rq + 3] * gg[3])}; }
-            { const f32x4 gg = ga4[(32 + d0) >> 2]; *(u32x2*)(orow + 32 + d0) = (u32x2){cvtpk(o1[4 * rq] * gg[0], o1[4 * rq + 1] * gg[1]), cvtpk(o1[4 * rq + 2] * gg[2], o1[4 * rq + 3] * gg[3])}; }
-        }
-    }
+            *(u32x2*)(orow + d0) = (u32x2){cvtpk(o0[4 * rq], o0[4 * rq + 1]), cvtpk(o0[4 * rq + 2], o0[4 * rq + 3])};
+            *(u32x2*)(orow + 32 + d0) = (u32x2){cvtpk(o1[4 * rq], o1[4 * rq + 1]), cvtpk(o1[4 * rq + 2], o1[4 * rq + 3])};
+        }
+    }
+}
+
+__device__ __forceinline__ void attn_compute(Frame& F, int qb, int kvh, LAS unsigned char* lds) {
+    if (qb == 0) attn_compute_t<true>(F, qb, kvh, lds); else attn_compute_t<false>(F, qb, kvh, lds);
 }
 
 __device__ __forceinline__ void sample_attn_pair(Frame& F, int item0) {
@@ -938,36 +1065,38 @@
     const float* q = trow + C_Q + kvh * 256;
     const float* Kc = F.cache_k + ((size_t)b * 128 * 4 + kvh) * 64; const float* Vc = F.cache_v + ((size_t)b * 128 * 4 + kvh) * 64;
     float* Ko = F.out + O_KS + ((size_t)b * 128 * 4 + kvh) * 64; float* Vo = F.out + O_VS + ((size_t)b * 128 * 4 + kvh) * 64;
-    const int key = 32 * kq + (lane & 31), dh = lane >> 5;
+    const int ks = lane >> 4, d4 = lane & 15;
     f32x4 kv[8];
 #pragma unroll
-    for (int i = 0; i < 8; ++i) kv[i] = __builtin_nontemporal_load((const f32x4*)(Kc + (size_t)key * 256 + 32 * dh + 4 * i));
+    for (int i = 0; i < 8; ++i) kv[i] = __builtin_nontemporal_load((const f32x4*)(Kc + (size_t)(32 * kq + 4 * i + ks) * 256 + 4 * d4));
     float vv[32];
 #pragma unroll
     for (int j = 0; j < 32; ++j) vv[j] = __builtin_nontemporal_load(Vc + (size_t)(32 * kq + j) * 256 + lane);
-    float s[4] = {0.f, 0.f, 0.f, 0.f};
+    f32x4 qv[4];
+#pragma unroll
+    for (int g = 0; g < 4; ++g) qv[g] = *(const f32x4*)(q + g * 64 + 4 * d4);
+    float sc[8][4];
 #pragma unroll
     for (int i = 0; i < 8; ++i) {
-        if (key >= 1) *(f32x4*)(Ko + (size_t)(key - 1) * 256 + 32 * dh + 4 * i) = kv[i];
-#pragma unroll
-        for (int g = 0; g < 4; ++g) { const f32x4 qv = *(const f32x4*)(q + g * 64 + 32 * dh + 4 * i);
-            s[g] += (kv[i][0] * qv[0] + kv[i][1] * qv[1]) + (kv[i][2] * qv[2] + kv[i][3] * qv[3]); }
+        const int key = 32 * kq + 4 * i + ks;
+        if (key >= 1) *(f32x4*)(Ko + (size_t)(key - 1) * 256 + 4 * d4) = kv[i];
+#pragma unroll
+        for (int g = 0; g < 4; ++g) { float t = (kv[i][0] * qv[g][0] + kv[i][1] * qv[g][1]) + (kv[i][2] * qv[g][2] + kv[i][3] * qv[g][3]);
+            t += __shfl_xor(t, 1); t += __shfl_xor(t, 2); t += __shfl_xor(t, 4); t += __shfl_xor(t, 8); sc[i][g] = t; }
     }
     float mloc[4], lloc[4];
 #pragma unroll
     for (int g = 0; g < 4; ++g) {
         const int head = kvh * 4 + g; const float slope2 = LOG2E * exp2f(-0.5f * (float)(head + 1));
-        float sc = s[g] + __shfl_xor(s[g], 32);
-        sc = (key >= 1) ? sc * (0.125f * LOG2E) - slope2 * (float)(128 - key) : -INFINITY;
-        float m = sc;
-#pragma unroll
-        for (int o = 1; o < 32; o <<= 1) m = fmaxf(m, __shfl_xor(m, o));
-        m = fmaxf(m, -1e30f);
-        const float p = __builtin_amdgcn_exp2f(sc - m);
-        float l = p;
-#pragma unroll
-        for (int o = 1; o < 32; o <<= 1) l += __shfl_xor(l, o);
-        if (dh == 0) pl[(lane & 31) * 4 + g] = p;
+        float m = -1e30f;
+#pragma unroll
+        for (int i = 0; i < 8; ++i) { const int key = 32 * kq + 4 * i + ks;
+            sc[i][g] = (key >= 1) ? sc[i][g] * (0.125f * LOG2E) - slope2 * (float)(128 - key) : -INFINITY; m = fmaxf(m, sc[i][g]); }
+        m = fmaxf(m, __shfl_xor(m, 16)); m = fmaxf(m, __shfl_xor(m, 32));
+        float l = 0.f;
+#pragma unroll
+        for (int i = 0; i < 8; ++i) { const float p = __builtin_amdgcn_exp2f(sc[i][g] - m); l += p; if (d4 == 0) pl[(4 * i + ks) * 4 + g] = p; }
+        l += __shfl_xor(l, 16); l += __shfl_xor(l, 32);
         mloc[g] = m; lloc[g] = l;
     }
     LDS_WAIT();
@@ -1001,7 +1130,7 @@
             ov = ov / l;
             const float ssq = wave_sum(ov * ov);
             if (lane == 0) F.SSQA[row * 16 + head] = ssq;
-            F.MIX[row * DM + head * 64 + lane] = (bf16)(cvtpk(ov * F.g_att[head * 64 + lane], 0.f) & 0xffffu);
+            F.MIX[row * DM + head * 64 + lane] = (bf16)(cvtpk(ov, 0.f) & 0xffffu);
         }
     }
     __syncthreads();
@@ -1044,7 +1173,7 @@
     const float y = (ykeep + dsk * xm) * silu_f(z);
     const float ssq = wave_sum(y * y);
     if (lane == 0) F.SSQS[row * 16 + h] = ssq;
-    F.MIX[row * DM + 1024 + h * 64 + pm] = (bf16)(cvtpk(y * F.g_ssm[h * 64 + pm], 0.f) & 0xffffu);
+    F.MIX[row * DM + 1024 + h * 64 + pm] = (bf16)(cvtpk(y, 0.f) & 0xffffu);
 }
 
 __device__ __forceinline__ void ph3(Frame& F) {
@@ -1064,12 +1193,20 @@
     for (int wi = F.bid * 8 + F.wave; wi < NB * 16; wi += F.G * 8) sample_ssd_item(F, wi >> 4, wi & 15);
     for (int rep = 0; rep < 1 + ((PROBE_SUB >> 3) & 1); ++rep)
     for (int it = F.bid; it < NB * 2; it += F.G) sample_attn_pair(F, 2 * it);
-    for (int i = F.bid * 512 + F.tid; i < 129 * 2048; i += F.G * 512) { const int m = i >> 11, c = i & 2047; ((f32x4*)F.MODF)[i] = mod4(F, m, 1024 + c); }
+    for (int i = F.bid * 512 + F.tid; i < 129 * 2048; i += 2 * F.G * 512) {
+        const int i1 = i + F.G * 512; const bool h1 = i1 < 129 * 2048;
+        const f32x4 r0 = mod4(F, i >> 11, 1024 + (i & 2047));
+        f32x4 r1 = r0; if (h1) r1 = mod4(F, i1 >> 11, 1024 + (i1 & 2047));
+        ((f32x4*)F.MODF)[i] = r0; if (h1) ((f32x4*)F.MODF)[i1] = r1;
+    }
     const int gt = F.bid * 512 + F.tid, NT = F.G * 512;
-    for (int i = gt; i < 32768; i += NT) { const int j = i >> 8, cc = i & 255; F.out[O_KP + i] = F.TAIL[(size_t)j * NPROJ + C_K + cc]; F.out[O_VP + i] = F.TAIL[(size_t)j * NPROJ + C_V + cc]; }
-    for (int i = gt; i < 3 * CONVD; i += NT) { const int r = i / CONVD, ch = i % CONVD; F.out[O_CP + i] = F.TAIL[(size_t)(125 + r) * NPROJ + C_X + ch]; }
-    for (int i = gt; i < NB * 3 * CONVD; i += NT) { const int b = i / (3 * CONVD), r = (i / CONVD) % 3, ch = i % CONVD;
-        F.out[O_CS + i] = (r < 2) ? F.state_conv[(size_t)(b * 3 + r + 1) * CONVD + ch] : F.TAIL[(size_t)(128 + b) * NPROJ + C_X + ch]; }
+    for (int i = gt; i < 8192; i += NT) { const int j = i >> 6, cc = (i & 63) * 4;
+        const f32x4 kk = *(const f32x4*)(F.TAIL + (size_t)j * NPROJ + C_K + cc), vv = *(const f32x4*)(F.TAIL + (size_t)j * NPROJ + C_V + cc);
+        *(f32x4*)(F.out + O_KP + 4 * i) = kk; *(f32x4*)(F.out + O_VP + 4 * i) = vv; }
+    for (int i = gt; i < 3 * CONVD / 4; i += NT) { const int r = i / (CONVD / 4), ch = (i % (CONVD / 4)) * 4; *(f32x4*)(F.out + O_CP + 4 * i) = *(const f32x4*)(F.TAIL + (size_t)(125 + r) * NPROJ + C_X + ch); }
+    for (int i = gt; i < NB * 3 * CONVD / 4; i += NT) { const int b = i / (3 * CONVD / 4), r = (i / (CONVD / 4)) % 3, ch = (i % (CONVD / 4)) * 4;
+        const float* src = (r < 2) ? F.state_conv + (size_t)(b * 3 + r + 1) * CONVD + ch : F.TAIL + (size_t)(128 + b) * NPROJ + C_X + ch;
+        *(f32x4*)(F.out + O_CS + 4 * i) = *(const f32x4*)src; }
 }
 
 __device__ __forceinline__ void ph4(Frame& F) {
@@ -1114,10 +1251,14 @@
 #pragma unroll
         for (int ks = 0; ks < 4; ++ks) {
             const bf16x8 cf = *(const LAS bf16x8*)(lds + l * 256 + (((4 * ks + fq) ^ (l & 15)) * 16));
+            bf16x8 bfr[8];
 #pragma unroll
             for (int sf = 0; sf < 8; ++sf) if (sf <= w) { const int s = 16 * sf + fr;
-                const bf16x8 bfr = *(const LAS bf16x8*)(lds + 32768 + s * 256 + (((4 * ks + fq) ^ (s & 15)) * 16));
-                cb[sf] = __builtin_amdgcn_mfma_f32_16x16x32_bf16(bfr, cf, cb[sf], 0, 0, 0); }
+                bfr[sf] = *(const LAS bf16x8*)(lds + 32768 + s * 256 + (((4 * ks + fq) ^ (s & 15)) * 16)); }
+            __builtin_amdgcn_sched_barrier(0);
+#pragma unroll
+            for (int sf = 0; sf < 8; ++sf) if (sf <= w) cb[sf] = __builtin_amdgcn_mfma_f32_16x16x32_bf16(bfr[sf], cf, cb[sf], 0, 0, 0);
+            __builtin_amdgcn_sched_barrier(0);
         }
     }
     __syncthreads();
@@ -1131,12 +1272,13 @@
       hq0 = *(const u32x4*)hp; hq1 = *(const u32x4*)(hp + 8);
       const bf16* zp = F.PROJ + proj_z(g * 8) + trow * 64;
 #pragma unroll
-      for (int pf = 0; pf < 4; ++pf) zn[pf] = __builtin_nontemporal_load((const u32x2*)(zp + 16 * pf + 4 * fq));
+      for (int pf = 0; pf < 4; ++pf) zn[pf] = *(const u32x2*)(zp + 16 * pf + 4 * fq);
       *(LAS u32x4*)(lds + 106496 + hp_p * 256 + ((hp_c ^ (hp_p & 15)) * 16)) = hq0; *(LAS u32x4*)(lds + 106496 + hp_p * 256 + (((hp_c + 1) ^ (hp_p & 15)) * 16)) = hq1; }
     __syncthreads();
 #pragma unroll 1
     for (int hh = 0; hh < 8; ++hh) {
         const int h = g * 8 + hh;
+        if (tid < 256 && hh < 7) conv4_load(F.PROJ + proj_x(h + 1) + (long)(t0 + 8 * cto - 3) * 64 + 4 * co4, 64, (c > 0) || (cto > 0), rawn);
         if (hh < 7) {
             const bf16* hp = F.HPREV + ((size_t)(c * 16 + h + 1) * 64) * 128 + (size_t)hp_p * 128 + hp_c * 8;
             hq0 = *(const u32x4*)hp; hq1 = *(const u32x4*)(hp + 8);
@@ -1145,15 +1287,17 @@
         for (int pf = 0; pf < 4; ++pf) zw[pf] = zn[pf];
         if (hh < 7) { const bf16* zp = F.PROJ + proj_z(h + 1) + trow * 64;
 #pragma unroll
-            for (int pf = 0; pf < 4; ++pf) zn[pf] = __builtin_nontemporal_load((const u32x2*)(zp + 16 * pf + 4 * fq)); }
-        if (tid < 256 && hh < 7) conv4_load(F.PROJ + proj_x(h + 1) + (long)(t0 + 8 * cto - 3) * 64 + 4 * co4, 64, (c > 0) || (cto > 0), rawn);
+            for (int pf = 0; pf < 4; ++pf) zn[pf] = *(const u32x2*)(zp + 16 * pf + 4 * fq); }
         {
             const float al = acl[hh * 128 + l];
+            f32x4 avn = *(const LAS f32x4*)(acl + hh * 128 + 4 * fq);
 #pragma unroll
             for (int sf = 0; sf < 8; ++sf) if (sf <= (w | 1)) {
+                const f32x4 av = avn;
+                if (sf + 1 < 8 && sf + 1 <= (w | 1)) avn = *(const LAS f32x4*)(acl + hh * 128 + 16 * (sf + 1) + 4 * fq);
                 const int s0 = 16 * sf + 4 * fq; float mv[4];
 #pragma unroll
-                for (int r = 0; r < 4; ++r) { const int sx = s0 + r; mv[r] = (sf <= w && sx <= l) ? cb[sf][r] * __expf(al - acl[hh * 128 + sx]) : 0.f; }
+                for (int r = 0; r < 4; ++r) { const int sx = s0 + r; const float ev = cb[sf][r] * __expf(fminf(al - av[r], 0.f)); mv[r] = (sf <= w && sx <= l) ? ev : 0.f; }
                 *(LAS u32x2*)(lds + 32768 + l * 256 + (((s0 >> 3) ^ (l & 15)) * 16) + (s0 & 7) * 2) = (u32x2){cvtpk(mv[0], mv[1]), cvtpk(mv[2], mv[3])};
             }
         }
@@ -1161,11 +1305,19 @@
 #pragma unroll
         for (int pf = 0; pf < 4; ++pf) { y1[pf] = (f32x4){0.f, 0.f, 0.f, 0.f}; y2[pf] = (f32x4){0.f, 0.f, 0.f, 0.f}; }
 #pragma unroll
-        for (int ks = 0; ks < 4; ++ks) {
-            const bf16x8 cf = *(const LAS bf16x8*)(lds + l * 256 + (((4 * ks + fq) ^ (l & 15)) * 16));
-#pragma unroll
-            for (int pf = 0; pf < 4; ++pf) { const int p = 16 * pf + fr; const bf16x8 hfr = *(const LAS bf16x8*)(lds + 106496 + p * 256 + (((4 * ks + fq) ^ (p & 15)) * 16));
-                y2[pf] = __builtin_amdgcn_mfma_f32_16x16x32_bf16(hfr, cf, y2[pf], 0, 0, 0); }
+        for (int kp = 0; kp < 2; ++kp) {
+            bf16x8 cf[2], hfr[2][4];
+#pragma unroll
+            for (int k2 = 0; k2 < 2; ++k2) { const int ks = 2 * kp + k2;
+                cf[k2] = *(const LAS bf16x8*)(lds + l * 256 + (((4 * ks + fq) ^ (l & 15)) * 16));
+#pragma unroll
+                for (int pf = 0; pf < 4; ++pf) { const int p = 16 * pf + fr; hfr[k2][pf] = *(const LAS bf16x8*)(lds + 106496 + p * 256 + (((4 * ks + fq) ^ (p & 15)) * 16)); } }
+            __builtin_amdgcn_sched_barrier(0);
+#pragma unroll
+            for (int k2 = 0; k2 < 2; ++k2)
+#pragma unroll
+                for (int pf = 0; pf < 4; ++pf) y2[pf] = __builtin_amdgcn_mfma_f32_16x16x32_bf16(hfr[k2][pf], cf[k2], y2[pf], 0, 0, 0);
+            __builtin_amdgcn_sched_barrier(0);
         }
         if (tid < 256) {
             float o[8][4];
@@ -1189,9 +1341,13 @@
         for (int ks = 0; ks < 4; ++ks) {
             if (32 * ks <= 16 * w + 15) {
                 const bf16x8 mf = *(const LAS bf16x8*)(lds + 32768 + l * 256 + (((4 * ks + fq) ^ (l & 15)) * 16));
-#pragma unroll
-                for (int pf = 0; pf < 4; ++pf) { const int p = 16 * pf + fr; const bf16x8 xf = *(const LAS bf16x8*)(lds + 65536 + p * 256 + (((4 * ks + fq) ^ (p & 15)) * 16));
-                    y1[pf] = __builtin_amdgcn_mfma_f32_16x16x32_bf16(xf, mf, y1[pf], 0, 0, 0); }
+                bf16x8 xf[4];
+#pragma unroll
+                for (int pf = 0; pf < 4; ++pf) { const int p = 16 * pf + fr; xf[pf] = *(const LAS bf16x8*)(lds + 65536 + p * 256 + (((4 * ks + fq) ^ (p & 15)) * 16)); }
+                __builtin_amdgcn_sched_barrier(0);
+#pragma unroll
+                for (int pf = 0; pf < 4; ++pf) y1[pf] = __builtin_amdgcn_mfma_f32_16x16x32_bf16(xf[pf], mf, y1[pf], 0, 0, 0);
+                __builtin_amdgcn_sched_barrier(0);
             }
         }
         {
@@ -1199,11 +1355,11 @@
             bf16* op = F.MIX + trow * DM + 1024 + h * 64;
 #pragma unroll
             for (int pf = 0; pf < 4; ++pf) { const int p0 = 16 * pf + 4 * fq;
-                const u32x2 xw = *(const LAS u32x2*)(lds + 81920 + l * 128 + p0 * 2); const f32x4 gs = *(const f32x4*)(F.g_ssm + h * 64 + p0);
+                const u32x2 xw = *(const LAS u32x2*)(lds + 81920 + l * 128 + p0 * 2);
                 const float xv[4] = {bflo(xw.x), bfhi(xw.x), bflo(xw.y), bfhi(xw.y)}, zv[4] = {bflo(zw[pf].x), bfhi(zw[pf].x), bflo(zw[pf].y), bfhi(zw[pf].y)};
                 float yo[4];
 #pragma unroll
-                for (int r = 0; r < 4; ++r) { const float y = (y1[pf][r] + ea * y2[pf][r] + dsk * xv[r]) * silu_f(zv[r]); ssq += y * y; yo[r] = y * gs[r]; }
+                for (int r = 0; r < 4; ++r) { const float y = (y1[pf][r] + ea * y2[pf][r] + dsk * xv[r]) * silu_f(zv[r]); ssq += y * y; yo[r] = y; }
                 *(u32x2*)(op + p0) = (u32x2){cvtpk(yo[0], yo[1]), cvtpk(yo[2], yo[3])}; }
             ssq += __shfl_xor(ssq, 16); ssq += __shfl_xor(ssq, 32);
             if (fq == 0) F.SSQS[trow * 16 + h] = ssq;
@@ -1311,15 +1467,15 @@
                     *(u32x2*)(F.HB + row * DFF + col) = (u32x2){cvtpk(h[0], h[1]), cvtpk(h[2], h[3])};
                 } else {
                     f32x4 v = s0;
-                    if (MODE == 4 && I8) {
+                    if ((MODE == 4 || MODE == 2) && I8) {
                         i32x4 t0 = (i32x4){0, 0, 0, 0};
 #pragma unroll
                         for (int ww = 0; ww < 8; ++ww) t0 += __builtin_bit_cast(i32x4, red[((ww * NF + b) * 2 + mf) * 64 + lane]);
-                        const float sa = F.HSC[row]; const f32x4 wsd = *(const f32x4*)(F.WSCD + ng * 32 + b * 16 + 4 * fq);
+                        const float sa = (MODE == 2 ? F.MSC : F.HSC)[row]; const f32x4 wsd = *(const f32x4*)((MODE == 2 ? F.WSC2 : F.WSCD) + ng * 32 + b * 16 + 4 * fq);
 #pragma unroll
                         for (int r = 0; r < 4; ++r) v[r] = (float)t0[r] * (sa * wsd[r]);
                     }
-                    if (MODE == 2) {
+                    if (MODE == 2 && !I8) {
                         const f32x4* pa = (const f32x4*)(F.SSQA + row * 16); const f32x4* ps = (const f32x4*)(F.SSQS + row * 16);
                         float sa = 0.f, ss = 0.f;
 #pragma unroll
@@ -1379,12 +1535,23 @@
 }
 __device__ __forceinline__ void ph7(Frame& F) {
     LAS f32x4* T = (LAS f32x4*)F.lds;
+    const int gw = F.bid * 8 + F.wave, NGW = F.G * 8, lane = F.lane;
+    u32x4 wq[11];
+    if (gw < DM) quant_load<11>(F.WdT + (size_t)gw * DFF, lane, wq);
     { const int i = F.tid; const f32x4* mod = (const f32x4*)(F.MODF + (size_t)128 * 8192);
       T[i] = mod[i] * ((const f32x4*)F.g_post_mix)[i]; T[512 + i] = ((const f32x4*)F.g_pre_ffn)[i] * (mod[2 * 512 + i] + 1.0f); T[1024 + i] = mod[512 + i]; }
     __syncthreads();
-    const int gw = F.bid * 8 + F.wave, NGW = F.G * 8, lane = F.lane;
-    for (int n = gw; n < 2 * DFF; n += NGW) quant_row<4>(F.WguT + (size_t)n * DM, F.Wgu8 + (size_t)n * DM, F.WSC + n, lane);
-    for (int n = gw; n < DM; n += NGW) quant_row<11>(F.WdT + (size_t)n * DFF, F.Wd8 + (size_t)n * DFF, F.WSCD + n, lane);
+    if (gw < DM) quant_proc<11>(wq, F.Wd8 + (size_t)gw * DFF, F.WSCD + gw, lane);
+    for (int n = gw + NGW; n < DM; n += NGW) quant_row<11>(F.WdT + (size_t)n * DFF, F.Wd8 + (size_t)n * DFF, F.WSCD + n, lane);
+    {
+        const bool spread = F.G >= 2 * NB;
+        const int rs0 = spread ? ((F.wave == 0 && !(F.bid & 1)) ? LP + (F.bid >> 1) : MT) : LP + gw, rstep = spread ? MT : NGW;
+        for (int r = rs0; r < MT; r += rstep) {
+            P7In a; p7_load(F, r, F.xs + (size_t)(r - LP) * DM, a);
+            a.sq = F.SSQ2S[(r - LP) * 128 + lane] + F.SSQ2S[(r - LP) * 128 + 64 + lane];
+            p7_proc<false>(F, r, a, T, (const f32x4*)(F.MODF + (size_t)(r - LP) * 8192));
+        }
+    }
     {
         P7In a, b; int r = gw;
         if (r < LP) p7_load(F, r, F.xp + (size_t)r * DM, a);
@@ -1397,16 +1564,57 @@
             if (r1 < LP) p7_proc<true>(F, r1, b, T, nullptr);
         }
     }
-    for (int r = LP + gw; r < MT; r += NGW) {
-        P7In a; p7_load(F, r, F.xs + (size_t)(r - LP) * DM, a);
-        a.sq = F.SSQ2S[(r - LP) * 128 + lane] + F.SSQ2S[(r - LP) * 128 + 64 + lane];
-        p7_proc<false>(F, r, a, T, (const f32x4*)(F.MODF + (size_t)(r - LP) * 8192));
+}
+struct MqIn { u32x2 m[8]; float sq; };
+__device__ __forceinline__ void mq_load(const Frame& F, int r, MqIn& in) {
+    const int lane = F.lane;
+    const u32x2* mr = (const u32x2*)(F.MIX + (size_t)r * DM);
+#pragma unroll
+    for (int j = 0; j < 8; ++j) in.m[j] = __builtin_nontemporal_load(mr + lane + 64 * j);
+    in.sq = (lane < 16) ? F.SSQA[(size_t)r * 16 + lane] : (lane < 32) ? F.SSQS[(size_t)r * 16 + lane - 16] : 0.f;
+}
+__device__ __forceinline__ void mq_proc(const Frame& F, int r, const MqIn& in, const f32x4 (&gn)[8]) {
+    const int lane = F.lane;
+    float sq = in.sq;
+    sq += __shfl_xor(sq, 1); sq += __shfl_xor(sq, 2); sq += __shfl_xor(sq, 4); sq += __shfl_xor(sq, 8);
+    const float ra = 1.0f / sqrtf(__shfl(sq, 0) * (1.0f / 1024.0f) + EPS), rs = 1.0f / sqrtf(__shfl(sq, 16) * (1.0f / 1024.0f) + EPS);
+    f32x4 v[8]; float amax = 0.f;
+#pragma unroll
+    for (int j = 0; j < 8; ++j) { const float f = (j < 4) ? ra : rs; v[j] = (f32x4){bflo(in.m[j].x) * f, bfhi(in.m[j].x) * f, bflo(in.m[j].y) * f, bfhi(in.m[j].y) * f} * gn[j];
+        amax = fmaxf(amax, fmaxf(fmaxf(fabsf(v[j][0]), fabsf(v[j][1])), fmaxf(fabsf(v[j][2]), fabsf(v[j][3])))); }
+    amax = fmaxf(wave_max(amax), 1e-30f);
+    const float qs = 127.0f / amax;
+    if (lane == 0) F.MSC[r] = amax * (1.0f / 127.0f);
+    unsigned* o8 = (unsigned*)(F.MIX8 + (size_t)r * DM);
+#pragma unroll
+    for (int j = 0; j < 8; ++j) o8[lane + 64 * j] = pack_i8(v[j][0] * qs, v[j][1] * qs, v[j][2] * qs, v[j][3] * qs);
+}
+__device__ __forceinline__ void ph_mq(Frame& F) {
+    const int gw = F.bid * 8 + F.wave, NGW = F.G * 8;
+    const bool spread = F.G >= 2 * NB; const int NR = spread ? LP : MT;
+    const int rs = (spread && F.wave == 0 && !(F.bid & 1) && (F.bid >> 1) < NB) ? LP + (F.bid >> 1) : -1;
+    f32x4 gn[8];
+#pragma unroll
+    for (int j = 0; j < 8; ++j) gn[j] = (j < 4) ? ((const f32x4*)F.g_att)[F.lane + 64 * j] : ((const f32x4*)F.g_ssm)[F.lane + 64 * (j - 4)];
+    MqIn a, b, c; int r = gw;
+    if (rs >= 0) mq_load(F, rs, c);
+    if (r < NR) mq_load(F, r, a);
+    if (rs >= 0) mq_proc(F, rs, c, gn);
+#pragma unroll 1
+    for (; r < NR; r += 2 * NGW) {
+        const int r1 = r + NGW, r2 = r1 + NGW;
+        if (r1 < NR) mq_load(F, r1, b);
+        mq_proc(F, r, a, gn);
+        if (r2 < NR) mq_load(F, r2, a);
+        if (r1 < NR) mq_proc(F, r1, b, gn);
     }
 }
 __device__ __forceinline__ void ph_hq(Frame& F) {
     const int gw = F.bid * 8 + F.wave, NGW = F.G * 8;
+    const bool spread = F.G >= 2 * NB; const int NR = spread ? LP : MT;
+    if (spread && F.wave == 0 && !(F.bid & 1) && (F.bid >> 1) < NB) { const int r = LP + (F.bid >> 1); quant_row<11>(F.HB + (size_t)r * DFF, F.H8 + (size_t)r * DFF, F.HSC + r, F.lane); }
 #pragma unroll 1
-    for (int r = gw; r < MT; r += NGW) quant_row<11>(F.HB + (size_t)r * DFF, F.H8 + (size_t)r * DFF, F.HSC + r, F.lane);
+    for (int r = gw; r < NR; r += NGW) quant_row<11>(F.HB + (size_t)r * DFF, F.H8 + (size_t)r * DFF, F.HSC + r, F.lane);
 }
 struct P10In { u32x2 x[8]; u32x2 f[8]; float sq; };
 __device__ __forceinline__ void p10_load(const Frame& F, int r, P10In& in) {
@@ -1432,6 +1640,13 @@
     f32x4 cA[8];
 #pragma unroll
     for (int j = 0; j < 8; ++j) cA[j] = ((const f32x4*)(F.MODF + (size_t)128 * 8192))[3 * 512 + lane + 64 * j] * ((const f32x4*)F.g_post_ffn)[lane + 64 * j];
+    {
+        const bool spread = F.G >= 2 * NB;
+        const int rs0 = spread ? ((F.wave == 0 && !(F.bid & 1)) ? LP + (F.bid >> 1) : MT) : LP + gw, rstep = spread ? MT : NGW;
+        for (int r = rs0; r < MT; r += rstep) {
+            P10In a; p10_load(F, r, a); a.sq = F.SSQ4S[(r - LP) * 128 + lane] + F.SSQ4S[(r - LP) * 128 + 64 + lane]; p10_proc<true>(F, r, a, cA);
+        }
+    }
     {
         P10In a, b; int r = gw;
         if (r < LP) p10_load(F, r, a);
@@ -1444,12 +1659,9 @@
             if (r1 < LP) p10_proc<false>(F, r1, b, cA);
         }
     }
-    for (int r = LP + gw; r < MT; r += NGW) {
-        P10In a; p10_load(F, r, a); a.sq = F.SSQ4S[(r - LP) * 128 + lane] + F.SSQ4S[(r - LP) * 128 + 64 + lane]; p10_proc<true>(F, r, a, cA);
-    }
-}
-
-constexpr int N_PHASES = 12;
+}
+
+constexpr int N_PHASES = 13;
 struct Args { const float* in[27]; float* out; unsigned char* ws; int ph_lo, ph_hi; };
 __global__ void __launch_bounds__(512, 2) mk_fwd(Args args) {
     extern __shared__ __attribute__((aligned(16))) unsigned char lds_raw[];
@@ -1463,7 +1675,7 @@
     F.conv_w = args.in[15]; F.conv_b = args.in[16]; F.dt_bias = args.in[17]; F.a_log = args.in[18]; F.d_skip = args.in[19]; F.g_ssm = args.in[20]; F.w_out = args.in[21];
     F.g_pre_ffn = args.in[22]; F.g_post_ffn = args.in[23]; F.w_gate = args.in[24]; F.w_up = args.in[25]; F.w_down = args.in[26];
     F.out = args.out;
-    F.X1 = (bf16*)(ws + WS_X1); F.U8 = (signed char*)(ws + WS_U8); F.Wgu8 = (signed char*)(ws + WS_WGU8); F.ASC = (float*)(ws + WS_ASC); F.WSC = (float*)(ws + WS_WSC); F.H8 = (signed char*)(ws + WS_H8); F.Wd8 = (signed char*)(ws + WS_WD8); F.HSC = (float*)(ws + WS_HSC); F.WSCD = (float*)(ws + WS_WSCD); F.Win8 = (signed char*)(ws + WS_WIN8); F.U18 = (signed char*)(ws + WS_U18); F.ASC1 = (float*)(ws + WS_ASC1); F.WSC1 = (float*)(ws + WS_WSC1); F.WinT = (bf16*)(ws + WS_WIN); F.WoutT = (bf16*)(ws + WS_WOUT); F.WguT = (bf16*)(ws + WS_WGU); F.WdT = (bf16*)(ws + WS_WD);
+    F.X1 = (bf16*)(ws + WS_X1); F.U8 = (signed char*)(ws + WS_U8); F.Wgu8 = (signed char*)(ws + WS_WGU8); F.ASC = (float*)(ws + WS_ASC); F.WSC = (float*)(ws + WS_WSC); F.H8 = (signed char*)(ws + WS_H8); F.Wd8 = (signed char*)(ws + WS_WD8); F.HSC = (float*)(ws + WS_HSC); F.WSCD = (float*)(ws + WS_WSCD); F.Win8 = (signed char*)(ws + WS_WIN8); F.U18 = (signed char*)(ws + WS_U18); F.ASC1 = (float*)(ws + WS_ASC1); F.WSC1 = (float*)(ws + WS_WSC1); F.MIX8 = (signed char*)(ws + WS_MIX8); F.Wout8 = (signed char*)(ws + WS_WOUT8); F.MSC = (float*)(ws + WS_MSC); F.WSC2 = (float*)(ws + WS_WSC2); F.WinT = (bf16*)(ws + WS_WIN); F.WoutT = (bf16*)(ws + WS_WOUT); F.WguT = (bf16*)(ws + WS_WGU); F.WdT = (bf16*)(ws + WS_WD);
     F.U = (bf16*)(ws + WS_U); F.PROJ = (bf16*)(ws + WS_PROJ); F.MIX = (bf16*)(ws + WS_MIX); F.MIXOUT = (bf16*)(ws + WS_MIXOUT); F.HB = (bf16*)(ws + WS_H); F.FB = (bf16*)(ws + WS_F);
     F.HPREV = (bf16*)(ws + WS_HPREV);
     F.MODP = (float*)(ws + WS_MODP); F.MODF = (float*)(ws + WS_MODF); F.DT = (float*)(ws + WS_DT); F.SSQA = (float*)(ws + WS_SSQA); F.SSQS = (float*)(ws + WS_SSQS); F.SSQ2 = (float*)(ws + WS_SSQ2); F.SSQ4 = (float*)(ws + WS_SSQ4); F.SSQ2S = (float*)(ws + WS_SSQ2S); F.SSQ4S = (float*)(ws + WS_SSQ4S);
@@ -1477,11 +1689,10 @@
 #define IN(k) (lo <= (k) && (k) < hi)
 #define SEAM(k) do { if (IN(k) && IN((k) + 1)) xcd_barrier(bar); } while (0)
 
-#define RUN_G1() do { if (F.bid & 1) prep_late(F); { pg8::Gemm g{(const bf16*)F.U18, (const bf16*)F.Win8, LP, 2048, DM / 2, 0x98763210ull}; pg8::StaticOrder S; S.init(LP, 2048, F.G, F.bid); pg8::EpiProj<true> E{F.PROJ, NPROJ, F.TAIL, F.ASC1, F.WSC1}; pg8::gemm_phase<pg8::EpiProj<true>, true, true>(F.lds, g, S, E); }   \
-        { pg8::Gemm g{F.U, F.WinT, LP, 2048, DM, 0xFEDCBA54ull}; pg8::StaticOrder S; S.init(LP, 2048, F.G, F.bid); pg8::EpiProj<false> E{F.PROJ, NPROJ, F.TAIL, nullptr, nullptr}; pg8::gemm_phase<pg8::EpiProj<false>>(F.lds, g, S, E); }   \
+#define RUN_G1() do { if (F.bid & 1) prep_late(F); { pg8::Gemm g{(const bf16*)F.U18, (const bf16*)F.Win8, LP, 4096, DM / 2, 0ull}; pg8::StaticOrder S; S.init(LP, 4096, F.G, F.bid, 2); pg8::EpiProj<true> E{F.PROJ, NPROJ, F.TAIL, F.ASC1, F.WSC1}; pg8::gemm_phase<pg8::EpiProj<true>, true, true>(F.lds, g, S, E); }   \
         for (int rep_ = 0; rep_ < 1 + ((PROBE_SUB >> (7 + 1)) & 1); ++rep_) skinny_units<1>(F, F.U + (size_t)LP * DM, F.WinT, DM, NPROJ / 64); if (!(F.bid & 1)) prep_late(F); } while (0)
-#define RUN_G2() do { if (F.bid & 1) { for (int rep_ = 0; rep_ < 1 + ((PROBE_SUB >> (7 + 2)) & 1); ++rep_) skinny_units<2>(F, F.MIX + (size_t)LP * DM, F.WoutT, DM, DM / 32); } { pg8::Gemm g{F.MIX, F.WoutT, LP, DM, DM, 0ull}; pg8::StaticOrder S; S.init(LP, DM, F.G, F.bid, 4); pg8::EpiRowSsq<true> E{F.MIXOUT, DM, F.SSQ2, F.SSQA, F.SSQS, nullptr, nullptr}; pg8::gemm_phase<pg8::EpiRowSsq<true>>(F.lds, g, S, E); } \
-        if (!(F.bid & 1)) { for (int rep_ = 0; rep_ < 1 + ((PROBE_SUB >> (7 + 2)) & 1); ++rep_) skinny_units<2>(F, F.MIX + (size_t)LP * DM, F.WoutT, DM, DM / 32); } } while (0)
+#define RUN_G2() do { if (F.bid & 1) { for (int rep_ = 0; rep_ < 1 + ((PROBE_SUB >> (7 + 2)) & 1); ++rep_) skinny_units<2, true>(F, (const bf16*)(F.MIX8 + (size_t)LP * DM), (const bf16*)F.Wout8, DM / 2, DM / 32); } { pg8::Gemm g{(const bf16*)F.MIX8, (const bf16*)F.Wout8, LP, DM, DM / 2, 0ull}; pg8::StaticOrder S; S.init(LP, DM, F.G, F.bid, 4); pg8::EpiRowSsq<false, true> E{F.MIXOUT, DM, F.SSQ2, nullptr, nullptr, F.MSC, F.WSC2}; pg8::gemm_phase<pg8::EpiRowSsq<false, true>, true, true>(F.lds, g, S, E); } \
+        if (!(F.bid & 1)) { for (int rep_ = 0; rep_ < 1 + ((PROBE_SUB >> (7 + 2)) & 1); ++rep_) skinny_units<2, true>(F, (const bf16*)(F.MIX8 + (size_t)LP * DM), (const bf16*)F.Wout8, DM / 2, DM / 32); } } while (0)
 #define RUN_G3() do { if (F.bid & 1) { for (int rep_ = 0; rep_ < 1 + ((PROBE_SUB >> (7 + 3)) & 1); ++rep_) skinny_units<3, true>(F, (const bf16*)(F.U8 + (size_t)LP * DM), (const bf16*)F.Wgu8, DM / 2, DFF / 32); } { pg8::Gemm g{(const bf16*)F.U8, (const bf16*)F.Wgu8, LP, 2 * DFF, DM / 2, 0ull}; pg8::StaticOrder S; S.init(LP, 2 * DFF, F.G, F.bid); pg8::EpiSwiGLU E{F.HB, DFF, F.ASC, F.WSC}; pg8::gemm_phase<pg8::EpiSwiGLU, true, true>(F.lds, g, S, E); } \
         if (!(F.bid & 1)) { for (int rep_ = 0; rep_ < 1 + ((PROBE_SUB >> (7 + 3)) & 1); ++rep_) skinny_units<3, true>(F, (const bf16*)(F.U8 + (size_t)LP * DM), (const bf16*)F.Wgu8, DM / 2, DFF / 32); } } while (0)
 #define RUN_G4() do { if (F.bid & 1) { for (int rep_ = 0; rep_ < 1 + ((PROBE_SUB >> (7 + 4)) & 1); ++rep_) skinny_units<4, true>(F, (const bf16*)(F.H8 + (size_t)LP * DFF), (const bf16*)F.Wd8, DFF / 2, DM / 32); } { pg8::Gemm g{(const bf16*)F.H8, (const bf16*)F.Wd8, LP, DM, DFF / 2, 0ull}; pg8::StaticOrder S; S.init(LP, DM, F.G, F.bid, 4); pg8::EpiRowSsq<false, true> E{F.FB, DM, F.SSQ4, nullptr, nullptr, F.HSC, F.WSCD}; pg8::gemm_phase<pg8::EpiRowSsq<false, true>, true, true>(F.lds, g, S, E); } \
@@ -1493,12 +1704,13 @@
     PHASE(3, ph3(F));
     PHASE(4, ph4(F));
     PHASE(5, ph5(F));
-    PHASE(6, RUN_G2());
-    PHASE(7, ph7(F));
-    PHASE(8, RUN_G3());
-    PHASE(9, ph_hq(F));
-    PHASE(10, RUN_G4());
-    PHASE(11, ph10(F));
+    PHASE(6, ph_mq(F));
+    PHASE(7, RUN_G2());
+    PHASE(8, ph7(F));
+    PHASE(9, RUN_G3());
+    PHASE(10, ph_hq(F));
+    PHASE(11, RUN_G4());
+    PHASE(12, ph10(F));
 #undef IN
 #undef SEAM
 }
@@ -1517,7 +1729,7 @@
         grid = cus;
     }
     if (grid < 0) return;
-    (void)hipMemsetAsync((char*)d_ws + WS_CTL, 0, CTL_ZERO_BYTES, stream);
+    (void)hipMemsetAsync((char*)d_ws + WS_CTL + (size_t)CW_BAR * 4, 0, 16384, stream);
     Args a{};
     for (int i = 0; i < 27; ++i) a.in[i] = (const float*)d_in[i];
     a.out = (float*)d_out; a.ws = (unsigned char*)d_ws;
```
